# Kernel tuning notes

Hardware: AMD Instinct MI355X
Metric: run time of the kernel (lower is better)

Reference implementation:

```python
"""One inference step (prompt group + sample group, shared weights) of a 1-layer hybrid decoder.

Layer: x1 = x + W_o( sum_b sigmoid(G_b(h)) * P_b(branch_b(h)) ),  h = RMSNorm(x)
        branches on h, all from ONE combined input projection W_in:
          NSA  : native sparse attention, 8 q heads / 2 kv heads, three branches (compressed blocks,
                 top-16 gathered 64-token blocks, 512-token sliding window), each with its own K/V,
                 combined by per-head sigmoid gates; QK-norm + shared T5 relative bias
          GLA  : gated linear attention, 4 heads, d_k 64, d_v 128, low-rank (16) forget gate, chunked
          XATT : 4-head cross attention into 256 memory tokens (QK-norm, no positional bias)
        y = x1 + ConvFFN(RMSNorm(x1))  (gelu(causal depthwise conv3(x W_g)) * (x W_u)) W_down

Inputs: x_prompt (BATCH,SEQ,D), x_sample (DEC_BATCH,DEC_SEQ,D),
  cache_kv (N_PHYS,PAGE_SIZE,4,2,64) paged rows [k_cmp raw, v_cmp, k_sel normed, v_sel],
  cache_win (DEC_BATCH,min(WINDOW,PAST_LEN),2,2,64) [k_win normed, v_win],
  state_gla (DEC_BATCH,4,64,128), state_conv (DEC_BATCH,2,D_FF),
  cache_mem (DEC_BATCH,256,2,4,128) [k normed, v], page_table (DEC_BATCH,N_PAGES) int32,
  mem_prompt (BATCH,256,D), then weights.
Returns (y_prompt (BATCH,SEQ,D), y_sample (DEC_BATCH,DEC_SEQ,D),
  kv_rows_prompt (BATCH,SEQ,4,2,64), win_prompt (BATCH,min(WINDOW,SEQ),2,2,64),
  gla_prompt (BATCH,4,64,128), conv_prompt (BATCH,2,D_FF), mem_kv_prompt (BATCH,256,2,4,128),
  kv_rows_sample (DEC_BATCH,DEC_SEQ,4,2,64), win_sample (DEC_BATCH,min(WINDOW,PAST_LEN+DEC_SEQ),2,2,64),
  gla_sample (DEC_BATCH,4,64,128), conv_sample (DEC_BATCH,2,D_FF)).
"""
import math
import jax
import jax.numpy as jnp
from jax import lax
import numpy as np

D_MODEL = 1024
BATCH = 2
SEQ = 8192
DEC_BATCH = 32
DEC_SEQ = 1
PAST_LEN = 8192
PAGE_SIZE = 128

N_MEM = 256
NSA_HEADS = 8
NSA_KV_HEADS = 2
NSA_GROUP = NSA_HEADS // NSA_KV_HEADS
HEAD_DIM = 64
CMP_BLOCK = 32
CMP_STRIDE = 16
SEL_BLOCK = 64
SEL_TOP = 16
WINDOW = 512
Q_BLOCK = 128
N_KV_SLOTS = 4
FORCE_BONUS = 1e4
GLA_HEADS = 4
GLA_DK = 64
GLA_DV = 128
GLA_GATE_RANK = 16
GLA_GATE_TAU = 16.0
GLA_CHUNK = 64
X_HEADS = 4
X_HEAD_DIM = 128
N_BUCKETS = 32
MAX_DISTANCE = 128
D_FF = 2816
CONV_W = 3
N_BRANCH = 3
EPS = 1e-6
NEG_INF = -1e30
TINY = 1e-30

NSA_QW = NSA_HEADS * HEAD_DIM
NSA_KVW = 6 * NSA_KV_HEADS * HEAD_DIM
NSA_GW = 3 * NSA_HEADS
GLA_KW = GLA_HEADS * GLA_DK
GLA_VW = GLA_HEADS * GLA_DV
X_W = X_HEADS * X_HEAD_DIM
IN_SIZES = (NSA_QW, NSA_KVW, NSA_GW, GLA_KW, GLA_KW, GLA_VW, GLA_GATE_RANK, GLA_VW, X_W, N_BRANCH * D_MODEL)
D_IN = sum(IN_SIZES)


def _rmsnorm(x, g):
    xf = x.astype(jnp.float32)
    y = xf * lax.rsqrt(jnp.mean(xf * xf, axis=-1, keepdims=True) + EPS)
    return (y * g.astype(jnp.float32)).astype(x.dtype)


def _t5_bucket(rel):
    n = jnp.maximum(rel, 0)
    max_exact = N_BUCKETS // 2
    nf = jnp.maximum(n, 1).astype(jnp.float32)
    large = max_exact + (jnp.log(nf / max_exact) / math.log(MAX_DISTANCE / max_exact)
                         * (N_BUCKETS - max_exact)).astype(jnp.int32)
    return jnp.where(n < max_exact, n, jnp.minimum(large, N_BUCKETS - 1))


def _masked_softmax(s, mask, axis):
    s = jnp.where(mask, s, NEG_INF)
    m = jnp.max(s, axis=axis, keepdims=True)
    p = jnp.where(mask, jnp.exp(s - m), 0.0)
    return p / jnp.maximum(jnp.sum(p, axis=axis, keepdims=True), TINY)


def _compress(rows, pe, w1, w2):
    b, length, nkv, dh = rows.shape
    n_chunks = length // CMP_STRIDE
    n_cmp = (length - CMP_BLOCK) // CMP_STRIDE + 1
    chunks = rows[:, :n_chunks * CMP_STRIDE].reshape(b, n_chunks, CMP_STRIDE, nkv, dh)
    hid = None
    for r in range(CMP_BLOCK // CMP_STRIDE):
        sl = slice(r * CMP_STRIDE, (r + 1) * CMP_STRIDE)
        part = jnp.einsum('bcjkd,jde->bcke', chunks + pe[sl][None, None, :, None, :], w1[sl])[:, r:r + n_cmp]
        hid = part if hid is None else hid + part
    return jax.nn.gelu(hid) @ w2


def _cmp_sel_overlap(n_cmp, n_sel):
    cs = (jnp.arange(n_cmp) * CMP_STRIDE)[:, None]
    ss = (jnp.arange(n_sel) * SEL_BLOCK)[None, :]
    return ((cs < ss + SEL_BLOCK) & (cs + CMP_BLOCK > ss)).astype(jnp.float32)


def _nsa_attend(q, gates, k_cmp, v_cmp, k_sel, v_sel, k_win, v_win, q0, pw0, rel_bias):
    b, tq = q.shape[:2]
    length = k_sel.shape[1]
    lw = k_win.shape[1]
    n_cmp = k_cmp.shape[1]
    n_sel = -(-length // SEL_BLOCK)
    top = min(SEL_TOP, n_sel)
    qb = min(Q_BLOCK, tq)
    nqb = -(-tq // qb)
    tp = nqb * qb
    f32 = jnp.float32
    scale = HEAD_DIM ** -0.5

    def blocks(a):
        a = jnp.pad(a, [(0, 0), (0, tp - tq)] + [(0, 0)] * (a.ndim - 2))
        return jnp.moveaxis(a.reshape((b, nqb, qb) + a.shape[2:]), 1, 0)

    q_blk = blocks(q.reshape(b, tq, NSA_KV_HEADS, NSA_GROUP, HEAD_DIM))
    g_blk = blocks(gates.reshape(b, tq, NSA_KV_HEADS, NSA_GROUP, 3))
    pad_sel = n_sel * SEL_BLOCK - length
    ks_blk = jnp.pad(k_sel, ((0, 0), (0, pad_sel), (0, 0), (0, 0))).reshape(b, n_sel, SEL_BLOCK, NSA_KV_HEADS, HEAD_DIM)
    vs_blk = jnp.pad(v_sel, ((0, 0), (0, pad_sel), (0, 0), (0, 0))).reshape(b, n_sel, SEL_BLOCK, NSA_KV_HEADS, HEAD_DIM)
    kw_pad = jnp.pad(k_win, ((0, 0), (WINDOW, qb), (0, 0), (0, 0)))
    vw_pad = jnp.pad(v_win, ((0, 0), (WINDOW, qb), (0, 0), (0, 0)))
    kc = k_cmp.astype(f32)
    vc = v_cmp.astype(f32)
    cmp_end = jnp.arange(n_cmp) * CMP_STRIDE + (CMP_BLOCK - 1)
    sel_id = jnp.arange(n_sel)
    overlap = _cmp_sel_overlap(n_cmp, n_sel)
    bias_hg = rel_bias.astype(f32).reshape(N_BUCKETS, NSA_KV_HEADS, NSA_GROUP)
    bias_kg = jnp.transpose(bias_hg, (1, 0, 2))
    b_ix = jnp.arange(b)[:, None, None, None]
    k_ix = jnp.arange(NSA_KV_HEADS)[None, None, :, None]
    win_len = WINDOW + qb

    def one_block(args):
        n, qn, gn = args
        qs = q0 + n * qb
        tpos = qs + jnp.arange(qb)
        qf = qn.astype(f32) * scale
        s_c = jnp.einsum('bqkgd,bckd->bqkgc', qf, kc)
        bias_c = bias_hg[_t5_bucket(tpos[:, None] - cmp_end[None, :])]
        s_c = s_c + jnp.transpose(bias_c, (0, 2, 3, 1))[None]
        mask_c = (cmp_end[None, :] <= tpos[:, None])[None, :, None, None, :]
        p_c = _masked_softmax(s_c, mask_c, -1)
        o_c = jnp.einsum('bqkgc,bckd->bqkgd', p_c, vc)
        imp = jnp.einsum('bqkgc,cj->bqkj', p_c, overlap)
        tblk = (tpos // SEL_BLOCK)[:, None]
        valid = sel_id[None, :] * SEL_BLOCK <= tpos[:, None]
        forced = (sel_id[None, :] == 0) | (sel_id[None, :] == tblk) | (sel_id[None, :] == tblk - 1)
        score = jnp.where(valid[None, :, None, :],
                          imp + jnp.where(forced, FORCE_BONUS, 0.0)[None, :, None, :], NEG_INF)
        _, idx = lax.top_k(score, top)
        k_g = ks_blk[b_ix, idx, :, k_ix, :].astype(f32)
        v_g = vs_blk[b_ix, idx, :, k_ix, :].astype(f32)
        pos = idx[..., None] * SEL_BLOCK + jnp.arange(SEL_BLOCK)
        rel = tpos[None, :, None, None, None] - pos
        s_s = jnp.einsum('bqkgd,bqktsd->bqkgts', qf, k_g)
        bias_s = bias_kg[k_ix[..., None], _t5_bucket(rel)]
        s_s = s_s + jnp.moveaxis(bias_s, -1, 3)
        mask_s = ((rel >= 0) & (pos < length))[:, :, :, None]
        p_s = _masked_softmax(s_s, mask_s, (-2, -1))
        o_s = jnp.einsum('bqkgts,bqktsd->bqkgd', p_s, v_g)
        start = qs - pw0
        k_w = lax.dynamic_slice_in_dim(kw_pad, start, win_len, axis=1).astype(f32)
        v_w = lax.dynamic_slice_in_dim(vw_pad, start, win_len, axis=1).astype(f32)
        wpos = qs - WINDOW + jnp.arange(win_len)
        rel_w = tpos[:, None] - wpos[None, :]
        s_w = jnp.einsum('bqkgd,bskd->bqkgs', qf, k_w)
        s_w = s_w + jnp.transpose(bias_hg[_t5_bucket(rel_w)], (0, 2, 3, 1))[None]
        mask_w = ((rel_w >= 0) & (rel_w < WINDOW) & (wpos[None, :] >= pw0)
                  & (wpos[None, :] < pw0 + lw))[None, :, None, None, :]
        p_w = _masked_softmax(s_w, mask_w, -1)
        o_w = jnp.einsum('bqkgs,bskd->bqkgd', p_w, v_w)
        gf = gn.astype(f32)
        o = gf[..., 0:1] * o_c + gf[..., 1:2] * o_s + gf[..., 2:3] * o_w
        return o.astype(q.dtype)

    out = lax.map(one_block, (jnp.arange(nqb), q_blk, g_blk))
    return jnp.moveaxis(out, 0, 1).reshape(b, tp, NSA_HEADS, HEAD_DIM)[:, :tq]


def _gla(q, k, v, log_a, s0):
    b, t, nh, _ = q.shape
    dv = v.shape[-1]
    c = min(GLA_CHUNK, t)
    nc = -(-t // c)
    tp = nc * c

    def prep(a):
        a = jnp.pad(a.astype(jnp.float32), ((0, 0), (0, tp - t), (0, 0), (0, 0)))
        return jnp.transpose(a.reshape(b, nc, c, nh, a.shape[-1]), (1, 0, 3, 2, 4))

    causal = jnp.tril(jnp.ones((c, c), dtype=bool))[None, None, :, :, None]

    def step(s, inp):
        qc, kc, vc, ac = inp
        cb = jnp.cumsum(ac, axis=2)
        diff = cb[:, :, :, None, :] - cb[:, :, None, :, :]
        decay = jnp.exp(jnp.where(causal, diff, -jnp.inf))
        att = jnp.einsum('bhtd,bhsd,bhtsd->bhts', qc, kc, decay)
        o = jnp.einsum('bhtd,bhde->bhte', qc * jnp.exp(cb), s) + jnp.einsum('bhts,bhse->bhte', att, vc)
        last = cb[:, :, -1, :]
        s = jnp.exp(last)[..., None] * s + jnp.einsum('bhsd,bhse->bhde', kc * jnp.exp(last[:, :, None, :] - cb), vc)
        return s, o

    s_new, o = lax.scan(step, s0.astype(jnp.float32), (prep(q), prep(k), prep(v), prep(log_a)))
    o = jnp.transpose(o, (1, 0, 3, 2, 4)).reshape(b, tp, nh, dv)[:, :t]
    return o, s_new


def _conv_ffn(h, conv_past, w_up, conv_w, conv_b, w_down):
    t = h.shape[1]
    u, g = jnp.split(h @ w_up, 2, axis=-1)
    g_ext = jnp.concatenate([conv_past.astype(g.dtype), g], axis=1)
    gc = conv_b + sum(conv_w[j] * g_ext[:, j:j + t] for j in range(CONV_W))
    out = (jax.nn.gelu(gc) * u) @ w_down
    return out, g_ext[:, g_ext.shape[1] - (CONV_W - 1):]


def _memory_kv(mem, g_mem, w_mem_kv, g_x_k):
    b, m, _ = mem.shape
    kv = (_rmsnorm(mem, g_mem) @ w_mem_kv).reshape(b, m, 2, X_HEADS, X_HEAD_DIM)
    return jnp.stack([_rmsnorm(kv[:, :, 0], g_x_k), kv[:, :, 1]], axis=2)


def _layer(x, past_rows, win_past, gla_s0, conv_past, mem_kv, q0, p):
    b, t, _ = x.shape
    f32 = jnp.float32
    h = _rmsnorm(x, p['g_mix'])
    splits = [int(s) for s in np.cumsum(IN_SIZES)[:-1]]
    (nsa_q, nsa_kv, nsa_g, gla_q, gla_k, gla_v, gla_lr, gla_r, x_q, merge_g) = jnp.split(h @ p['w_in'], splits, axis=-1)

    g_k = p['g_nsa_k']
    q = _rmsnorm(nsa_q.reshape(b, t, NSA_HEADS, HEAD_DIM), p['g_nsa_q'])
    kv = nsa_kv.reshape(b, t, 6, NSA_KV_HEADS, HEAD_DIM)
    new_rows = jnp.stack([kv[:, :, 0], kv[:, :, 1], _rmsnorm(kv[:, :, 2], g_k[1]), kv[:, :, 3]], axis=2)
    new_win = jnp.stack([_rmsnorm(kv[:, :, 4], g_k[2]), kv[:, :, 5]], axis=2)
    rows = jnp.concatenate([past_rows.astype(x.dtype), new_rows], axis=1)
    win_all = jnp.concatenate([win_past.astype(x.dtype), new_win], axis=1)
    k_cmp = _rmsnorm(_compress(rows[:, :, 0], p['cmp_k_pe'], p['cmp_k_w1'], p['cmp_k_w2']), g_k[0])
    v_cmp = _compress(rows[:, :, 1], p['cmp_v_pe'], p['cmp_v_w1'], p['cmp_v_w2'])
    nsa_gates = jax.nn.sigmoid(nsa_g.reshape(b, t, NSA_HEADS, 3))
    o_nsa = _nsa_attend(q, nsa_gates, k_cmp, v_cmp, rows[:, :, 2], rows[:, :, 3],
                        win_all[:, :, 0], win_all[:, :, 1], q0, q0 - win_past.shape[1], p['rel_bias'])
    new_win_state = win_all[:, win_all.shape[1] - min(WINDOW, q0 + t):]

    gq = gla_q.reshape(b, t, GLA_HEADS, GLA_DK) * (GLA_DK ** -0.5)
    gk = gla_k.reshape(b, t, GLA_HEADS, GLA_DK)
    gv = gla_v.reshape(b, t, GLA_HEADS, GLA_DV)
    log_a = jax.nn.log_sigmoid((gla_lr @ p['w_gla_gate'] + p['b_gla_gate']).astype(f32)) / GLA_GATE_TAU
    o_gla, s_new = _gla(gq, gk, gv, log_a.reshape(b, t, GLA_HEADS, GLA_DK), gla_s0)
    o_gla = _rmsnorm(o_gla.astype(x.dtype), p['g_gla_o']).reshape(b, t, GLA_VW) * jax.nn.silu(gla_r)

    xq = _rmsnorm(x_q.reshape(b, t, X_HEADS, X_HEAD_DIM), p['g_x_q'])
    s_x = jnp.einsum('bthd,bmhd->bhtm', xq.astype(f32) * (X_HEAD_DIM ** -0.5), mem_kv[:, :, 0].astype(f32))
    o_x = jnp.einsum('bhtm,bmhd->bthd', jax.nn.softmax(s_x, axis=-1), mem_kv[:, :, 1].astype(f32))
    o_x = o_x.astype(x.dtype).reshape(b, t, X_W)

    mg = jax.nn.sigmoid(merge_g.reshape(b, t, N_BRANCH, D_MODEL))
    merged = (mg[:, :, 0] * (o_nsa.reshape(b, t, NSA_QW) @ p['w_nsa_out'])
              + mg[:, :, 1] * (o_gla @ p['w_gla_out'])
              + mg[:, :, 2] * (o_x @ p['w_x_out']))
    x1 = x + merged @ p['w_o']

    ffn, conv_state = _conv_ffn(_rmsnorm(x1, p['g_ffn']), conv_past, p['w_up'], p['conv_w'], p['conv_b'], p['w_down'])
    y = x1 + ffn
    return y, new_rows, new_win_state, s_new.astype(gla_s0.dtype), conv_state


def setup_inputs(seed: int = 0) -> dict:
    key = jax.random.key(seed)
    keys = iter(jax.random.split(key, 48))
    f32 = jnp.float32

    def nrm(shape, scale):
        return jax.random.normal(next(keys), shape, f32) * scale

    def gain(shape):
        return 1.0 + 0.05 * jax.random.normal(next(keys), shape, f32)

    n_pages = PAST_LEN // PAGE_SIZE
    n_used = DEC_BATCH * n_pages
    n_phys = n_used + max(1, n_used // 4)
    win_buf = min(WINDOW, PAST_LEN)
    d = D_MODEL
    x_prompt = nrm((BATCH, SEQ, d), 1.0)
    x_sample = nrm((DEC_BATCH, DEC_SEQ, d), 1.0)
    cache_kv = nrm((n_phys, PAGE_SIZE, N_KV_SLOTS, NSA_KV_HEADS, HEAD_DIM), 1.0)
    cache_win = nrm((DEC_BATCH, win_buf, 2, NSA_KV_HEADS, HEAD_DIM), 1.0)
    state_gla = nrm((DEC_BATCH, GLA_HEADS, GLA_DK, GLA_DV), 1.0)
    state_conv = nrm((DEC_BATCH, CONV_W - 1, D_FF), 1.0)
    cache_mem = nrm((DEC_BATCH, N_MEM, 2, X_HEADS, X_HEAD_DIM), 1.0)
    page_table = jax.random.permutation(next(keys), n_phys)[:n_used].reshape(DEC_BATCH, n_pages).astype(jnp.int32)
    mem_prompt = nrm((BATCH, N_MEM, d), 1.0)
    return {
        'x_prompt': x_prompt, 'x_sample': x_sample, 'cache_kv': cache_kv, 'cache_win': cache_win,
        'state_gla': state_gla, 'state_conv': state_conv, 'cache_mem': cache_mem,
        'page_table': page_table, 'mem_prompt': mem_prompt,
        'g_mix': gain((d,)),
        'w_in': nrm((d, D_IN), d ** -0.5),
        'g_nsa_q': gain((HEAD_DIM,)),
        'g_nsa_k': gain((3, HEAD_DIM)),
        'cmp_k_pe': nrm((CMP_BLOCK, HEAD_DIM), 0.1),
        'cmp_k_w1': nrm((CMP_BLOCK, HEAD_DIM, HEAD_DIM), (CMP_BLOCK * HEAD_DIM) ** -0.5),
        'cmp_k_w2': nrm((HEAD_DIM, HEAD_DIM), HEAD_DIM ** -0.5),
        'cmp_v_pe': nrm((CMP_BLOCK, HEAD_DIM), 0.1),
        'cmp_v_w1': nrm((CMP_BLOCK, HEAD_DIM, HEAD_DIM), (CMP_BLOCK * HEAD_DIM) ** -0.5),
        'cmp_v_w2': nrm((HEAD_DIM, HEAD_DIM), HEAD_DIM ** -0.5),
        'rel_bias': nrm((N_BUCKETS, NSA_HEADS), 0.5),
        'w_gla_gate': nrm((GLA_GATE_RANK, GLA_KW), GLA_GATE_RANK ** -0.5),
        'b_gla_gate': nrm((GLA_KW,), 0.1),
        'g_gla_o': gain((GLA_DV,)),
        'g_mem': gain((d,)),
        'w_mem_kv': nrm((d, 2 * X_W), d ** -0.5),
        'g_x_q': gain((X_HEAD_DIM,)),
        'g_x_k': gain((X_HEAD_DIM,)),
        'w_nsa_out': nrm((NSA_QW, d), NSA_QW ** -0.5),
        'w_gla_out': nrm((GLA_VW, d), GLA_VW ** -0.5),
        'w_x_out': nrm((X_W, d), X_W ** -0.5),
        'w_o': nrm((d, d), d ** -0.5),
        'g_ffn': gain((d,)),
        'w_up': nrm((d, 2 * D_FF), d ** -0.5),
        'conv_w': nrm((CONV_W, D_FF), CONV_W ** -0.5),
        'conv_b': nrm((D_FF,), 0.02),
        'w_down': nrm((D_FF, d), D_FF ** -0.5),
    }


def reference(x_prompt, x_sample, cache_kv, cache_win, state_gla, state_conv, cache_mem, page_table, mem_prompt,
              g_mix, w_in, g_nsa_q, g_nsa_k, cmp_k_pe, cmp_k_w1, cmp_k_w2, cmp_v_pe, cmp_v_w1, cmp_v_w2,
              rel_bias, w_gla_gate, b_gla_gate, g_gla_o, g_mem, w_mem_kv, g_x_q, g_x_k,
              w_nsa_out, w_gla_out, w_x_out, w_o, g_ffn, w_up, conv_w, conv_b, w_down):
    p = dict(g_mix=g_mix, w_in=w_in, g_nsa_q=g_nsa_q, g_nsa_k=g_nsa_k,
             cmp_k_pe=cmp_k_pe, cmp_k_w1=cmp_k_w1, cmp_k_w2=cmp_k_w2,
             cmp_v_pe=cmp_v_pe, cmp_v_w1=cmp_v_w1, cmp_v_w2=cmp_v_w2,
             rel_bias=rel_bias, w_gla_gate=w_gla_gate, b_gla_gate=b_gla_gate, g_gla_o=g_gla_o,
             g_x_q=g_x_q, w_nsa_out=w_nsa_out, w_gla_out=w_gla_out, w_x_out=w_x_out, w_o=w_o,
             g_ffn=g_ffn, w_up=w_up, conv_w=conv_w, conv_b=conv_b, w_down=w_down)
    dt = x_prompt.dtype
    bp = x_prompt.shape[0]
    db = x_sample.shape[0]

    mem_kv_p = _memory_kv(mem_prompt, g_mem, w_mem_kv, g_x_k)
    y_p, rows_p, win_p, gla_p, conv_p = _layer(
        x_prompt,
        jnp.zeros((bp, 0, N_KV_SLOTS, NSA_KV_HEADS, HEAD_DIM), dt),
        jnp.zeros((bp, 0, 2, NSA_KV_HEADS, HEAD_DIM), dt),
        jnp.zeros((bp, GLA_HEADS, GLA_DK, GLA_DV), dt),
        jnp.zeros((bp, CONV_W - 1, D_FF), dt),
        mem_kv_p, 0, p)

    n_pages = page_table.shape[1]
    past_len = n_pages * cache_kv.shape[1]
    past_rows = cache_kv[page_table].reshape((db, past_len) + cache_kv.shape[2:])
    y_s, rows_s, win_s, gla_s, conv_s = _layer(
        x_sample, past_rows, cache_win, state_gla, state_conv, cache_mem, past_len, p)

    return (y_p, y_s, rows_p, win_p, gla_p, conv_p, mem_kv_p, rows_s, win_s, gla_s, conv_s)
```

## Files before the change

kernel.hip:

```cpp
#include <hip/hip_runtime.h>
#include <hip/hip_cooperative_groups.h>
#include <cstdio>
#include <cstdint>
namespace cg = cooperative_groups;
#ifndef MK_N_LAUNCHES
#define MK_N_LAUNCHES 1
#endif
namespace pg8 {
#define PG8_LAS __attribute__((address_space(3)))
typedef unsigned short bf16_t;
typedef short bf16x8 __attribute__((ext_vector_type(8)));
typedef float f32x4 __attribute__((ext_vector_type(4)));
typedef unsigned u32x4 __attribute__((ext_vector_type(4)));
constexpr int BM = 256, BK = 64, HALF = 128, HTB = HALF * BK * 2  , STAGE_BYTES = 8 * HTB, NXCD = 8, WGM = 8;

__host__ __device__ __forceinline__ int lds_byte(int r, int c) { const int st = (r >> 4) * 2 + (c >> 5), rr = r & 15, cc = c & 31, ob = rr * 64 + cc * 2; return st * 1024 + (ob ^ (((ob >> 9) & 1) << 5)); }
__host__ __device__ __forceinline__ void stage_rc(int b, int& R, int& C) { const int st = b / 1024, sb = b % 1024, swz = sb ^ (((sb >> 9) & 1) << 5); R = (st >> 1) * 16 + swz / 64; C = (st & 1) * 32 + (swz % 64) / 2; }
__host__ __device__ __forceinline__ int perm32(int rho) { const int n = rho >> 4, i = rho & 15; return 8 * (i >> 2) + 4 * n + (i & 3); }

struct Unit { int pm, pn; };
struct Gemm { const bf16_t* A; const bf16_t* Bt; int M, N, K; int rstep = 256; };

struct StaticOrder {
    int nM, nN, nwg, G, c;
    __host__ __device__ void init(int M, int N, int G_, int c_) { nM = M / BM; nN = N / BM; nwg = nM * nN; G = G_; c = c_; }
    __host__ __device__ bool next(int i, Unit& u) const {
        const long L = (long)i * G + c; if (L >= nwg) return false;
        int wgid = (int)L; { const int q = nwg / NXCD, r = nwg % NXCD, xcd = wgid % NXCD, off = wgid / NXCD; wgid = (xcd < r ? xcd * (q + 1) : r * (q + 1) + (xcd - r) * q) + off; }
        const int nig = WGM * nN, gid = wgid / nig, fm = gid * WGM, gsz = (nM - fm) < WGM ? (nM - fm) : WGM;
        u.pm = fm + ((wgid % nig) % gsz); u.pn = (wgid % nig) / gsz; return true;
    }
    __device__ __forceinline__ void a_ready(const Unit&) const {}
    __device__ __forceinline__ void done(const Unit&) const {}
};

__device__ __forceinline__ unsigned cvt_pk_bf16(float lo, float hi) { unsigned r; asm volatile("v_cvt_pk_bf16_f32 %0, %1, %2" : "=v"(r) : "v"(lo), "v"(hi)); return r; }
__device__ __forceinline__ float bflo(unsigned w) { return __uint_as_float(w << 16); }
__device__ __forceinline__ float bfhi(unsigned w) { return __uint_as_float(w & 0xffff0000u); }
__device__ __forceinline__ float sigm(float x) { return 1.0f / (1.0f + __expf(-x)); }
struct EpiStore {
    static constexpr bool PERM = true, AFTER_DRAIN = false;
    bf16_t* O; int ldc; const float* ssq;
    __device__ __forceinline__ void operator()(const f32x4 (&acc)[2][2][4][2], const Unit& u, int wr, int wc, int fr, int fq) const {
        const int row0 = u.pm * BM + wr * 64 + fr, col0 = u.pn * BM + wc * 32 + 8 * fq;
#pragma unroll
        for (int ai = 0; ai < 2; ++ai)
#pragma unroll
            for (int m = 0; m < 4; ++m) { const int row = row0 + ai * HALF + m * 16; bf16_t* rowp = O + (size_t)row * ldc + col0;
                const float sc = ssq ? rsqrtf(ssq[row] * (1.0f / 1024.0f) + 1e-6f) : 1.0f;
#pragma unroll
                for (int bj = 0; bj < 2; ++bj) { const f32x4 v0 = acc[ai][bj][m][0] * sc, v1 = acc[ai][bj][m][1] * sc;
                    u32x4 w; w.x = cvt_pk_bf16(v0[0], v0[1]); w.y = cvt_pk_bf16(v0[2], v0[3]); w.z = cvt_pk_bf16(v1[0], v1[1]); w.w = cvt_pk_bf16(v1[2], v1[3]);
                    *(u32x4*)(rowp + bj * HALF) = w; } }
    }
};
template <int ACCUM> struct EpiMerge {
    static constexpr bool PERM = true, AFTER_DRAIN = false;
    const bf16_t* gate; int ldg; bf16_t* O; int ldc;
    __device__ __forceinline__ void operator()(const f32x4 (&acc)[2][2][4][2], const Unit& u, int wr, int wc, int fr, int fq) const {
        const int row0 = u.pm * BM + wr * 64 + fr, col0 = u.pn * BM + wc * 32 + 8 * fq;
#pragma unroll
        for (int ai = 0; ai < 2; ++ai)
#pragma unroll
            for (int m = 0; m < 4; ++m) { const int row = row0 + ai * HALF + m * 16; bf16_t* rowp = O + (size_t)row * ldc + col0; const bf16_t* gp = gate + (size_t)row * ldg + col0;
#pragma unroll
                for (int bj = 0; bj < 2; ++bj) {
                    const u32x4 g = *(const u32x4*)(gp + bj * HALF);
                    f32x4 v0 = acc[ai][bj][m][0], v1 = acc[ai][bj][m][1];
                    v0[0] *= sigm(bflo(g.x)); v0[1] *= sigm(bfhi(g.x)); v0[2] *= sigm(bflo(g.y)); v0[3] *= sigm(bfhi(g.y));
                    v1[0] *= sigm(bflo(g.z)); v1[1] *= sigm(bfhi(g.z)); v1[2] *= sigm(bflo(g.w)); v1[3] *= sigm(bfhi(g.w));
                    if (ACCUM) { const u32x4 o = *(const u32x4*)(rowp + bj * HALF);
                        v0[0] += bflo(o.x); v0[1] += bfhi(o.x); v0[2] += bflo(o.y); v0[3] += bfhi(o.y);
                        v1[0] += bflo(o.z); v1[1] += bfhi(o.z); v1[2] += bflo(o.w); v1[3] += bfhi(o.w); }
                    u32x4 w; w.x = cvt_pk_bf16(v0[0], v0[1]); w.y = cvt_pk_bf16(v0[2], v0[3]); w.z = cvt_pk_bf16(v1[0], v1[1]); w.w = cvt_pk_bf16(v1[2], v1[3]);
                    *(u32x4*)(rowp + bj * HALF) = w; } }
    }
};
struct MergeOrder {
    StaticOrder S0;
    __host__ __device__ void init(int G_, int c_) { S0.init(16384, 1024, G_, c_); }
    __host__ __device__ bool next(int i, Unit& u) const { Unit b; if (!S0.next(i / 3, b)) return false; const int br = i % 3; u.pm = 65 * br + b.pm; u.pn = 4 * br + b.pn; return true; }
    __device__ __forceinline__ void a_ready(const Unit&) const {}
    __device__ __forceinline__ void done(const Unit&) const {}
};
struct EpiMergeAll {
    static constexpr bool PERM = true, AFTER_DRAIN = false;
    const bf16_t* gate; int ldg; bf16_t* O; int ldc;
    __device__ __forceinline__ void operator()(const f32x4 (&acc)[2][2][4][2], const Unit& u, int wr, int wc, int fr, int fq) const {
        const int br = u.pn >> 2; Unit r; r.pm = u.pm - 65 * br; r.pn = u.pn & 3;
        if (br == 0) { EpiMerge<0> E{gate, ldg, O, ldc}; E(acc, r, wr, wc, fr, fq); }
        else { EpiMerge<1> E{gate + br * 1024, ldg, O, ldc}; E(acc, r, wr, wc, fr, fq); }
    }
};
struct EpiWo {
    static constexpr bool PERM = true, AFTER_DRAIN = false;
    const float* xp; const float* xs; bf16_t* X1B; float* ssq;
    __device__ __forceinline__ void operator()(const f32x4 (&acc)[2][2][4][2], const Unit& u, int wr, int wc, int fr, int fq) const {
        const int row0 = u.pm * BM + wr * 64 + fr, col0 = u.pn * BM + wc * 32 + 8 * fq;
#pragma unroll
        for (int ai = 0; ai < 2; ++ai)
#pragma unroll
            for (int m = 0; m < 4; ++m) { const int row = row0 + ai * HALF + m * 16;
                const float* xr = row < 16384 ? xp + (size_t)row * 1024 : (row < 16416 ? xs + (size_t)(row - 16384) * 1024 : nullptr);
                float ss = 0.f;
#pragma unroll
                for (int bj = 0; bj < 2; ++bj) { const int col = col0 + bj * HALF;
                    f32x4 x0 = (f32x4){0.f, 0.f, 0.f, 0.f}, x1 = x0;
                    if (xr) { x0 = *(const f32x4*)(xr + col); x1 = *(const f32x4*)(xr + col + 4); }
                    const f32x4 v0 = acc[ai][bj][m][0] + x0, v1 = acc[ai][bj][m][1] + x1;
                    u32x4 w; w.x = cvt_pk_bf16(v0[0], v0[1]); w.y = cvt_pk_bf16(v0[2], v0[3]); w.z = cvt_pk_bf16(v1[0], v1[1]); w.w = cvt_pk_bf16(v1[2], v1[3]);
                    *(u32x4*)(X1B + (size_t)row * 1024 + col) = w;
                    ss += (v0[0] * v0[0] + v0[1] * v0[1]) + (v0[2] * v0[2] + v0[3] * v0[3]) + (v1[0] * v1[0] + v1[1] * v1[1]) + (v1[2] * v1[2] + v1[3] * v1[3]); }
                ss += __shfl_xor(ss, 16); ss += __shfl_xor(ss, 32);
                if (fq == 0) atomicAdd(ssq + row, ss); }
    }
};
struct EpiDown {
    static constexpr bool PERM = true, AFTER_DRAIN = false;
    const bf16_t* X1B; float* yp;
    __device__ __forceinline__ void operator()(const f32x4 (&acc)[2][2][4][2], const Unit& u, int wr, int wc, int fr, int fq) const {
        const int row0 = u.pm * BM + wr * 64 + fr, col0 = u.pn * BM + wc * 32 + 8 * fq;
#pragma unroll
        for (int ai = 0; ai < 2; ++ai)
#pragma unroll
            for (int m = 0; m < 4; ++m) { const int row = row0 + ai * HALF + m * 16;
#pragma unroll
                for (int bj = 0; bj < 2; ++bj) { const int col = col0 + bj * HALF; const u32x4 x = *(const u32x4*)(X1B + (size_t)row * 1024 + col);
                    const f32x4 x0 = (f32x4){bflo(x.x), bfhi(x.x), bflo(x.y), bfhi(x.y)}, x1 = (f32x4){bflo(x.z), bfhi(x.z), bflo(x.w), bfhi(x.w)};
                    *(f32x4*)(yp + (size_t)row * 1024 + col) = acc[ai][bj][m][0] + x0; *(f32x4*)(yp + (size_t)row * 1024 + col + 4) = acc[ai][bj][m][1] + x1; } }
    }
};

__device__ __forceinline__ float gelu_tanh_e(float x) { const float u = 0.7978845608028654f * (x + 0.044715f * x * x * x); const float ex = __expf(2.0f * u); return 0.5f * x * (2.0f - 2.0f / (ex + 1.0f)); }
typedef unsigned u32x2_e __attribute__((ext_vector_type(2)));
struct EpiUpConv {
    static constexpr bool PERM = true, AFTER_DRAIN = false;
    bf16_t* ACT; const float* ssq; const float* cw; const float* cb; float* convp; PG8_LAS u32x4* xbuf;
    __device__ __forceinline__ void operator()(const f32x4 (&acc)[2][2][4][2], const Unit& u, int wr, int wc, int fr, int fq) const {
        constexpr int DFF_ = 2816, T_ = 8192, NTOK_ = 16384;
        const int base = 254 * u.pm, c0 = 128 * u.pn + 32 * wc + 8 * fq, lane = fq * 16 + fr;
        u32x4 gp[2][4]; float rs[2][4];
#pragma unroll
        for (int ai = 0; ai < 2; ++ai)
#pragma unroll
            for (int m = 0; m < 4; ++m) { const int t = base + ai * HALF + wr * 64 + m * 16 + fr;
                const float rsv = t < NTOK_ ? rsqrtf(ssq[t] * (1.0f / 1024.0f) + 1e-6f) : 0.f; rs[ai][m] = rsv;
                const f32x4 g0 = acc[ai][1][m][0] * rsv, g1 = acc[ai][1][m][1] * rsv;
                gp[ai][m].x = cvt_pk_bf16(g0[0], g0[1]); gp[ai][m].y = cvt_pk_bf16(g0[2], g0[3]); gp[ai][m].z = cvt_pk_bf16(g1[0], g1[1]); gp[ai][m].w = cvt_pk_bf16(g1[2], g1[3]); }
        if (fr >= 14) {
#pragma unroll
            for (int ai = 0; ai < 2; ++ai) xbuf[((ai * 2 + wr) * 2 + (fr - 14)) * 16 + 4 * wc + fq] = gp[ai][3]; }
        asm volatile("s_waitcnt lgkmcnt(0)" ::: "memory"); __builtin_amdgcn_s_barrier(); asm volatile("" ::: "memory");
#define ROR1(v) ((unsigned)__builtin_amdgcn_update_dpp(0, (int)(v), 0x121, 0xf, 0xf, false))
#define ROR2(v) ((unsigned)__builtin_amdgcn_update_dpp(0, (int)(v), 0x122, 0xf, 0xf, false))
#pragma unroll
        for (int hf = 0; hf < 2; ++hf) {
            const int ch = c0 + 4 * hf;
            const f32x4 w0 = *(const f32x4*)(cw + ch), w1 = *(const f32x4*)(cw + DFF_ + ch), w2 = *(const f32x4*)(cw + 2 * DFF_ + ch), bb = *(const f32x4*)(cb + ch);
#pragma unroll
            for (int ai = 0; ai < 2; ++ai)
#pragma unroll
                for (int m = 0; m < 4; ++m) { const int lr = ai * HALF + wr * 64 + m * 16 + fr, t = base + lr, tt = t & (T_ - 1), grp = ai * 2 + wr;
                    const unsigned cx = hf ? gp[ai][m].z : gp[ai][m].x, cy = hf ? gp[ai][m].w : gp[ai][m].y;
                    const unsigned sAx = ROR1(cx), sAy = ROR1(cy), sBx = ROR2(cx), sBy = ROR2(cy);
                    unsigned pAx = 0u, pAy = 0u, pBx = 0u, pBy = 0u;
                    if (m > 0) { const unsigned px = hf ? gp[ai][m > 0 ? m - 1 : 0].z : gp[ai][m > 0 ? m - 1 : 0].x, py = hf ? gp[ai][m > 0 ? m - 1 : 0].w : gp[ai][m > 0 ? m - 1 : 0].y;
// ... 179 lines not shown
constexpr size_t WS_VWINT = al_(WS_KWIN + (size_t)4 * T * 64 * 2);
constexpr size_t WS_GATES = al_(WS_VWINT + (size_t)4 * T * 64 * 2);
constexpr size_t WS_NEWKV = al_(WS_GATES + (size_t)NTOK * 24 * 4);
constexpr size_t WS_KCMP = al_(WS_NEWKV + (size_t)SB * 4 * 2 * 64 * 4);
constexpr size_t WS_VCMPT = al_(WS_KCMP + (size_t)4 * 512 * 64 * 2);
constexpr size_t WS_KCMPS = al_(WS_VCMPT + (size_t)4 * 512 * 64 * 2);
constexpr size_t WS_VCMPS = al_(WS_KCMPS + (size_t)SB * 2 * 512 * 64 * 4);
constexpr size_t WS_QTG = al_(WS_VCMPS + (size_t)SB * 2 * 512 * 64 * 4);
constexpr size_t WS_KTG = al_(WS_QTG + (size_t)NTOKP * 256 * 2);
constexpr size_t WS_VTG = al_(WS_KTG + (size_t)NTOKP * 256 * 2);
constexpr size_t WS_UP = al_(WS_VTG + (size_t)256 * 4 * 128 * 64 * 2);
constexpr size_t WS_DEC = al_(WS_UP + (size_t)256 * 4 * 128 * 64 * 4);
constexpr size_t WS_SC = al_(WS_DEC + (size_t)256 * 4 * 64 * 4);
constexpr size_t WS_XQ = al_(WS_SC + (size_t)256 * 4 * 128 * 64 * 2);
constexpr size_t WS_KMEM = al_(WS_XQ + (size_t)NTOK * 512 * 2);
constexpr size_t WS_VMEMT = al_(WS_KMEM + (size_t)8 * 256 * 128 * 2);
constexpr size_t WS_ONSA = al_(WS_VMEMT + (size_t)8 * 256 * 128 * 2);
constexpr size_t WS_OGLA = al_(WS_ONSA + (size_t)MPAD * 512 * 2);
constexpr size_t WS_OX = al_(WS_OGLA + (size_t)MPAD * 512 * 2);
constexpr size_t WS_MERGED = al_(WS_OX + (size_t)MPAD * 512 * 2);
constexpr size_t WS_X1 = al_(WS_MERGED + (size_t)MPAD * 1024 * 2);
constexpr size_t WS_X1B = al_(WS_X1 + (size_t)MPAD * 1024 * 4);
constexpr size_t WS_UG = al_(WS_X1B + (size_t)MPAD * 1024 * 2);
constexpr size_t WS_ACT = al_(WS_UG + (size_t)MPAD * DUP * 2);
constexpr size_t WS_MS = al_(WS_ACT + (size_t)MPAD * DFF * 2);
constexpr size_t WS_X1S = al_(WS_MS + (size_t)SB * 1024 * 4);
constexpr size_t WS_ONS = al_(WS_X1S + (size_t)SB * 1024 * 4);
constexpr size_t WS_PARK = al_(WS_ONS + (size_t)SB * 512 * 4);
constexpr size_t WS_CTL = al_(WS_PARK + (size_t)2048 * 4096);
constexpr size_t CTL_BYTES = 16384;
constexpr size_t WS_END = al_(WS_CTL + CTL_BYTES);
constexpr int RING_BYTES = 131072, LDS_BYTES = 155648;

struct Args { const float* in[N_IN]; float* out; unsigned char* ws; int ph_lo, ph_hi, sub, pad; };

__device__ __forceinline__ unsigned f2bf(float f) { unsigned u = __float_as_uint(f); return (u + 0x7fffu + ((u >> 16) & 1u)) >> 16; }
__device__ __forceinline__ unsigned pk2(float lo, float hi) { return pg8::cvt_pk_bf16(lo, hi); }
__device__ __forceinline__ float bf2f(unsigned short u) { return __uint_as_float((unsigned)u << 16); }
__device__ __forceinline__ float bflo(unsigned w) { return __uint_as_float(w << 16); }
__device__ __forceinline__ float bfhi(unsigned w) { return __uint_as_float(w & 0xffff0000u); }
__device__ __forceinline__ void unpack8(const u32x4 w, float (&f)[8]) { f[0] = bflo(w.x); f[1] = bfhi(w.x); f[2] = bflo(w.y); f[3] = bfhi(w.y); f[4] = bflo(w.z); f[5] = bfhi(w.z); f[6] = bflo(w.w); f[7] = bfhi(w.w); }
__device__ __forceinline__ u32x4 pack8(const float (&f)[8]) { u32x4 w; w.x = pk2(f[0], f[1]); w.y = pk2(f[2], f[3]); w.z = pk2(f[4], f[5]); w.w = pk2(f[6], f[7]); return w; }
__device__ __forceinline__ bf16x8 as_frag(u32x4 w) { return __builtin_bit_cast(bf16x8, w); }
__device__ __forceinline__ bf16x8 frag_pk(f32x4 a, f32x4 b) { u32x4 w; w.x = pk2(a[0], a[1]); w.y = pk2(a[2], a[3]); w.z = pk2(b[0], b[1]); w.w = pk2(b[2], b[3]); return as_frag(w); }
__device__ __forceinline__ bf16x8 ldfrag(const bf16* p) { return as_frag(*(const u32x4*)p); }
__device__ __forceinline__ bf16x8 ldfrag2(const bf16* p0, const bf16* p1) { const u32x2 a = *(const u32x2*)p0, b = *(const u32x2*)p1; u32x4 w; w.x = a.x; w.y = a.y; w.z = b.x; w.w = b.y; return as_frag(w); }
__device__ __forceinline__ bf16x8 ldfrag_f32(const float* p) { const f32x4 a = *(const f32x4*)p, b = *(const f32x4*)(p + 4); return frag_pk(a, b); }
#define MFMA16(a, b, c) __builtin_amdgcn_mfma_f32_16x16x32_bf16((a), (b), (c), 0, 0, 0)
__device__ __forceinline__ float sigmoidf_(float x) { return 1.0f / (1.0f + __expf(-x)); }
__device__ __forceinline__ float gelu_tanh(float x) { const float u = 0.7978845608028654f * (x + 0.044715f * x * x * x); const float e = __expf(2.0f * u); return 0.5f * x * (2.0f - 2.0f / (e + 1.0f)); }
__device__ __forceinline__ float wave_sum(float v) {
#pragma unroll
    for (int o = 1; o < 64; o <<= 1) v += __shfl_xor(v, o);
    return v;
}
__device__ __forceinline__ float wave_max(float v) {
#pragma unroll
    for (int o = 1; o < 64; o <<= 1) v = fmaxf(v, __shfl_xor(v, o));
    return v;
}
__device__ __forceinline__ float absmax_arr(const float* g, int n, int lane) { float m = 0.f; for (int i = lane; i < n; i += 64) m = fmaxf(m, fabsf(g[i])); return wave_max(m); }
__device__ __forceinline__ int t5_bucket(int n) {
    if (n < 16) return n;
    if (n >= 128) return 31;
    const int v = 16 + (int)(__logf((float)n * 0.0625f) / 2.0794415416798357f * 16.0f);
    return v < 31 ? v : 31;
}

#define XB_TMO      128
#define XB_XCNT(j)  (256  + 64 * (j))
#define XB_XSUB(j)  (1280 + 64 * (j))
#define XB_XGEN(j)  (2304 + 64 * (j))
#define XB_TOP      3328
#define XB_TOPGEN   3392
#define XCD_BAR_WORDS 3456
#define XB_SPIN_CAP (1u << 18)

__device__ __forceinline__ unsigned xb_ld(unsigned* p)              { return __hip_atomic_load(p, __ATOMIC_RELAXED, __HIP_MEMORY_SCOPE_AGENT); }
__device__ __forceinline__ unsigned xb_add(unsigned* p, unsigned v) { return __hip_atomic_fetch_add(p, v, __ATOMIC_RELAXED, __HIP_MEMORY_SCOPE_AGENT); }
__device__ __forceinline__ unsigned xb_xcc_id() { return (unsigned)__builtin_amdgcn_s_getreg((3 << 11) | 20) & 0xFu; }
#define XB_SPIN(cond, bar) do { unsigned _sp = 0; while (cond) { __builtin_amdgcn_s_sleep(1); \
    if ((++_sp & 255u) == 0u) { if (xb_ld(&(bar)[XB_TMO])) break; if (_sp > XB_SPIN_CAP) { atomicAdd(&(bar)[XB_TMO], 1u); break; } } } } while (0)

// ... 23 lines not shown

__device__ __forceinline__ void xcd_barrier(const XcdBarrier& b) {
    asm volatile("s_waitcnt vmcnt(0)" ::: "memory");
    __syncthreads();
    if (threadIdx.x == 0) {
        unsigned* bar = b.bar;
        __builtin_amdgcn_s_waitcnt(0);
        unsigned nloc = b.st[0], nx = b.st[1];
        if (nloc == 0u) { xcd_barrier_complete(bar, b.x, nloc, nx); b.st[0] = nloc; b.st[1] = nx; }
        const unsigned old = xb_add(&bar[XB_XSUB(b.x)], 1u);
        const unsigned gen = old / nloc;
        if (old + 1u == (gen + 1u) * nloc) {
            __builtin_amdgcn_fence(__ATOMIC_RELEASE, "agent");
            asm volatile("s_waitcnt vmcnt(0)" ::: "memory");
            const unsigned og = xb_add(&bar[XB_TOP], 1u);
            const unsigned tg = og / nx;
            if (og + 1u == (tg + 1u) * nx) xb_add(&bar[XB_TOPGEN], 1u);
            else XB_SPIN(xb_ld(&bar[XB_TOPGEN]) == tg, bar);
            __builtin_amdgcn_fence(__ATOMIC_ACQUIRE, "agent");
            xb_add(&bar[XB_XGEN(b.x)], 1u);
            asm volatile("s_waitcnt vmcnt(0)" ::: "memory");
        } else {
            XB_SPIN(xb_ld(&bar[XB_XGEN(b.x)]) == gen, bar);
            __builtin_amdgcn_fence(__ATOMIC_ACQUIRE, "agent");
            asm volatile("s_waitcnt vmcnt(0)" ::: "memory");
        }
    }
    __syncthreads();
}

struct Frame {
    LAS unsigned char* lds;
    int wave, G, bid, gw, NGW;
    const float* const* in; float* out; unsigned char* ws;
};
#define WSP(T_, off) ((T_*)(F.ws + (off)))
__device__ __forceinline__ int lane_id_() { unsigned z = 0u; asm volatile("" : "+v"(z)); return (int)__builtin_amdgcn_mbcnt_hi(~0u, __builtin_amdgcn_mbcnt_lo(~0u, z)); }
#define LANE_ lane_id_()
#define TID_ (F.wave * 64 + lane_id_())

__device__ __host__ __forceinline__ int upmap(int n) { return n < 2816 ? (n >> 7) * 256 + (n & 127) : ((n - 2816) >> 7) * 256 + 128 + ((n - 2816) & 127); }
template <bool UPMAP = false>
__device__ __forceinline__ void transpose_item(const float* W, int K, int N, bf16* WT, const float* kscale, LAS float* scr, int item, int nblk, int lane) {
    const int kb = item / nblk, nb = item % nblk, k0 = 64 * kb, n0 = 32 * nb, n0d = UPMAP ? upmap(n0) : n0;
#pragma unroll
    for (int i = 0; i < 8; ++i) { const int kk = 8 * i + (lane >> 3); const int n = n0 + 4 * (lane & 7);
        f32x4 v = n < N ? *(const f32x4*)(W + (size_t)(k0 + kk) * N + n) : (f32x4){0.f, 0.f, 0.f, 0.f}; if (kscale) v = v * kscale[k0 + kk];
        LAS float* d = scr + kk * 33 + 4 * (lane & 7); d[0] = v[0]; d[1] = v[1]; d[2] = v[2]; d[3] = v[3]; }
    asm volatile("s_waitcnt lgkmcnt(0)" ::: "memory");
    const int c = lane & 7;
#pragma unroll
    for (int j = 0; j < 4; ++j) { const int n = (lane >> 3) + 8 * j; const LAS float* s = scr + (8 * c) * 33 + n;
        u32x4 o; o.x = pk2(s[0 * 33], s[1 * 33]); o.y = pk2(s[2 * 33], s[3 * 33]); o.z = pk2(s[4 * 33], s[5 * 33]); o.w = pk2(s[6 * 33], s[7 * 33]);
        *(u32x4*)(WT + (size_t)(n0d + n) * K + k0 + 8 * c) = o; }
    asm volatile("s_waitcnt lgkmcnt(0)" ::: "memory");
}
__device__ __forceinline__ void rms_row_to_bf16(const float* xrow, const float* g, bf16* orow, int lane) {
    unsigned long long* o8 = (unsigned long long*)orow + lane;
    if (!xrow) {
#pragma unroll
        for (int j = 0; j < 4; ++j) o8[64 * j] = 0ull;
        return; }
    const f32x4* xr = (const f32x4*)xrow + lane; const f32x4* gr = (const f32x4*)g + lane;
    f32x4 v[4]; float s = 0.f;
#pragma unroll
    for (int j = 0; j < 4; ++j) { v[j] = xr[64 * j]; s += (v[j].x * v[j].x + v[j].y * v[j].y) + (v[j].z * v[j].z + v[j].w * v[j].w); }
    const float rs = rsqrtf(wave_sum(s) * (1.f / 1024.f) + EPS);
#pragma unroll
    for (int j = 0; j < 4; ++j) { const f32x4 gg = gr[64 * j]; const f32x4 y = v[j] * rs * gg;
        o8[64 * j] = (unsigned long long)pk2(y.x, y.y) | ((unsigned long long)pk2(y.z, y.w) << 32); }
}
__device__ __forceinline__ void p0_prologue(Frame& F) {
    LAS float* scr = (LAS float*)(F.lds + F.wave * 16384);
    const int gw = F.gw, NGW = F.NGW;
    constexpr int IT_IN = 16 * 208, IT_MEM = 16 * 32, IT_BR = 8 * 32, IT_O = 16 * 32, IT_UP = 16 * 176, IT_DOWN = 44 * 32, IT_W1 = 32 * 2, IT_W2 = 1 * 2;
    constexpr int NITEMS = IT_IN + IT_MEM + 3 * IT_BR + IT_O + IT_UP + IT_DOWN + 2 * IT_W1 + 2 * IT_W2;
    const int ipw = (NITEMS + NGW - 1) / NGW;
    for (int it = gw * ipw; it < NITEMS && it < (gw + 1) * ipw; ++it) {
        int r = it;
        if (r < IT_UP) { transpose_item<true>(F.in[I_WUP], 1024, DUP, WSP(bf16, WS_WTUP), F.in[I_GFFN], scr, r, 176, LANE_); continue; } r -= IT_UP;
        if (r < IT_IN) { transpose_item(F.in[I_WIN], 1024, DIN, WSP(bf16, WS_WTIN), nullptr, scr, r, 208, LANE_); continue; } r -= IT_IN;
        if (r < IT_DOWN) { transpose_item(F.in[I_WDOWN], DFF, 1024, WSP(bf16, WS_WTDOWN), nullptr, scr, r, 32, LANE_); continue; } r -= IT_DOWN;
        if (r < IT_MEM) { transpose_item(F.in[I_WMEM], 1024, 1024, WSP(bf16, WS_WTMEM), nullptr, scr, r, 32, LANE_); continue; } r -= IT_MEM;
        if (r < IT_O) { transpose_item(F.in[I_WO], 1024, 1024, WSP(bf16, WS_WTO), nullptr, scr, r, 32, LANE_); continue; } r -= IT_O;
        if (r < IT_BR) { transpose_item(F.in[I_WNSA], 512, 1024, WSP(bf16, WS_WTNSA), nullptr, scr, r, 32, LANE_); continue; } r -= IT_BR;
        if (r < IT_BR) { transpose_item(F.in[I_WGLA], 512, 1024, WSP(bf16, WS_WTGLA), nullptr, scr, r, 32, LANE_); continue; } r -= IT_BR;
        if (r < IT_BR) { transpose_item(F.in[I_WX], 512, 1024, WSP(bf16, WS_WTX), nullptr, scr, r, 32, LANE_); continue; } r -= IT_BR;
        if (r < IT_W1) { transpose_item(F.in[I_CKW1], 2048, 64, WSP(bf16, WS_W1T), nullptr, scr, r, 2, LANE_); continue; } r -= IT_W1;
        if (r < IT_W1) { transpose_item(F.in[I_CVW1], 2048, 64, WSP(bf16, WS_W1T) + 64 * 2048, nullptr, scr, r, 2, LANE_); continue; } r -= IT_W1;
        if (r < IT_W2) { transpose_item(F.in[I_CKW2], 64, 64, WSP(bf16, WS_W2T), nullptr, scr, r, 2, LANE_); continue; } r -= IT_W2;
        transpose_item(F.in[I_CVW2], 64, 64, WSP(bf16, WS_W2T) + 64 * 64, nullptr, scr, r, 2, LANE_);
    }
    for (int m = gw; m < MPAD + 512; m += NGW) {
        if (m < MPAD) { const float* xr = m < NTOKP ? F.in[I_XP] + (size_t)m * 1024 : (m < NTOK ? F.in[I_XS] + (size_t)(m - NTOKP) * 1024 : nullptr);
            rms_row_to_bf16(xr, F.in[I_GMIX], WSP(bf16, WS_XN) + (size_t)m * 1024, LANE_); }
        else { const int mm = m - MPAD; rms_row_to_bf16(F.in[I_MEMP] + (size_t)mm * 1024, F.in[I_GMEM], WSP(bf16, WS_MN) + (size_t)mm * 1024, LANE_); }
    }
    { float* ssq = WSP(float, WS_SSQ); for (int i = F.bid * NTHR + TID_; i < MPAD; i += F.G * NTHR) ssq[i] = 0.f; }
    { float* ms = WSP(float, WS_MS); float* x1s = WSP(float, WS_X1S); const float* xs = F.in[I_XS];
      for (int i = F.bid * NTHR + TID_; i < SB * 1024; i += F.G * NTHR) { ms[i] = 0.f; x1s[i] = xs[i]; }
      float* ons = WSP(float, WS_ONS); for (int i = F.bid * NTHR + TID_; i < SB * 512; i += F.G * NTHR) ons[i] = 0.f; }
    { const f32x4* src = (const f32x4*)F.in[I_CWIN]; f32x4* dst = (f32x4*)(F.out + O_WINS);
      for (int i = F.bid * NTHR + TID_; i < SB * 511 * 64; i += F.G * NTHR) { const int b = i / (511 * 64), r = i % (511 * 64); dst[(size_t)b * 512 * 64 + r] = src[(size_t)b * 512 * 64 + 64 + r]; } }
}

struct TokRaw { u32x4 q, kva, kvb, xq; unsigned short g; };
__device__ __forceinline__ TokRaw p2_token_load(Frame& F, int tok) {
    const int lane = LANE_; const bf16* pr = WSP(bf16, WS_PROJ) + (size_t)tok * DINP; TokRaw r;
    r.q = *(const u32x4*)(pr + C_Q + 8 * lane); r.kva = *(const u32x4*)(pr + C_KV + 8 * lane); r.kvb = *(const u32x4*)(pr + C_KV + 512 + 8 * lane);
    r.xq = *(const u32x4*)(pr + C_XQ + 8 * lane); r.g = pr[C_G + (lane < 24 ? lane : 0)]; return r; }
struct VtAcc { unsigned s[8][4]; unsigned w[8][4]; };
template <int J>
__device__ __forceinline__ void p2_token(Frame& F, int tok, const TokRaw& raw, VtAcc& va) {
    const int lane = LANE_;
    const bool prompt = tok < NTOKP; const int b = tok >> 13, t = tok & (T - 1), sb = tok - NTOKP;
    float f[8];
    { unpack8(raw.q, f); float ss = 0.f;
#pragma unroll
      for (int i = 0; i < 8; ++i) ss += f[i] * f[i];
      ss += __shfl_xor(ss, 1); ss += __shfl_xor(ss, 2); ss += __shfl_xor(ss, 4);
      const float rs = rsqrtf(ss * (1.f / 64.f) + EPS) * QSCALE; const float* g = F.in[I_GNQ] + 8 * (lane & 7);
#pragma unroll
      for (int i = 0; i < 8; ++i) f[i] *= rs * g[i];
      *(u32x4*)(WSP(bf16, WS_QN) + (size_t)tok * 512 + 8 * lane) = pack8(f); }
    { unpack8(raw.kva, f); float ss = 0.f;
#pragma unroll
      for (int i = 0; i < 8; ++i) ss += f[i] * f[i];
      ss += __shfl_xor(ss, 1); ss += __shfl_xor(ss, 2); ss += __shfl_xor(ss, 4);
      const int grp = lane >> 3, slot = grp >> 1, kv = grp & 1, d0 = 8 * (lane & 7);
      if (slot == 2) { const float rs = rsqrtf(ss * (1.f / 64.f) + EPS); const float* g = F.in[I_GNK] + 64 + d0;
#pragma unroll
          for (int i = 0; i < 8; ++i) f[i] *= rs * g[i]; }
      float* orow = prompt ? F.out + O_KVP + (size_t)tok * 512 + 8 * lane : F.out + O_KVS + (size_t)sb * 512 + 8 * lane;
      *(f32x4*)orow = (f32x4){f[0], f[1], f[2], f[3]}; *(f32x4*)(orow + 4) = (f32x4){f[4], f[5], f[6], f[7]};
      if (prompt) {
          if (slot == 2) *(u32x4*)(WSP(bf16, WS_KSEL) + ((size_t)(b * 2 + kv) * T + t) * 64 + d0) = pack8(f);
          if (J < 0) { if (slot == 3) { bf16* vt = WSP(bf16, WS_VSELT) + (((size_t)(b * 2 + kv) * 128 + (t >> 6)) * 64 + d0) * 64 + (t & 63);
#pragma unroll
              for (int i = 0; i < 8; ++i) vt[i * 64] = (bf16)f2bf(f[i]); } }
          else {
#pragma unroll
              for (int i = 0; i < 8; ++i) { const unsigned hv = f2bf(f[i]); if ((J & 1) == 0) va.s[i][(J >> 1) & 3] = hv; else va.s[i][(J >> 1) & 3] |= hv << 16; }
              if (J == 7 && slot == 3) { bf16* vt = WSP(bf16, WS_VSELT) + (((size_t)(b * 2 + kv) * 128 + (t >> 6)) * 64 + d0) * 64 + ((t & 63) - 7);
#pragma unroll
                  for (int i = 0; i < 8; ++i) *(u32x4*)(vt + i * 64) = (u32x4){va.s[i][0], va.s[i][1], va.s[i][2], va.s[i][3]}; } }
      } else if (slot >= 2) { float* nk = WSP(float, WS_NEWKV) + ((size_t)(sb * 4 + (slot - 2)) * 2 + kv) * 64 + d0;
#pragma unroll
          for (int i = 0; i < 8; ++i) nk[i] = f[i]; }
    }
    { unpack8(raw.kvb, f); float ss = 0.f;
#pragma unroll
      for (int i = 0; i < 8; ++i) ss += f[i] * f[i];
      ss += __shfl_xor(ss, 1); ss += __shfl_xor(ss, 2); ss += __shfl_xor(ss, 4);
      const int grp = lane >> 3, slot = 4 + (grp >> 1), kv = grp & 1, d0 = 8 * (lane & 7);
      if (lane < 32) {
          if (slot == 4) { const float rs = rsqrtf(ss * (1.f / 64.f) + EPS); const float* g = F.in[I_GNK] + 128 + d0;
#pragma unroll
              for (int i = 0; i < 8; ++i) f[i] *= rs * g[i]; }
          if (prompt) {
              if (slot == 4) *(u32x4*)(WSP(bf16, WS_KWIN) + ((size_t)(b * 2 + kv) * T + t) * 64 + d0) = pack8(f);
              else if (J < 0) { bf16* vt = WSP(bf16, WS_VWINT) + (((size_t)(b * 2 + kv) * 128 + (t >> 6)) * 64 + d0) * 64 + (t & 63);
#pragma unroll
                  for (int i = 0; i < 8; ++i) vt[i * 64] = (bf16)f2bf(f[i]); }
              else {
#pragma unroll
                  for (int i = 0; i < 8; ++i) { const unsigned hv = f2bf(f[i]); if ((J & 1) == 0) va.w[i][(J >> 1) & 3] = hv; else va.w[i][(J >> 1) & 3] |= hv << 16; }
                  if (J == 7) { bf16* vt = WSP(bf16, WS_VWINT) + (((size_t)(b * 2 + kv) * 128 + (t >> 6)) * 64 + d0) * 64 + ((t & 63) - 7);
#pragma unroll
                      for (int i = 0; i < 8; ++i) *(u32x4*)(vt + i * 64) = (u32x4){va.w[i][0], va.w[i][1], va.w[i][2], va.w[i][3]}; } }
              if (t >= T - 512) { float* orow = F.out + O_WINP + ((size_t)b * 512 + (t - (T - 512))) * 256 + 8 * lane;
                  *(f32x4*)orow = (f32x4){f[0], f[1], f[2], f[3]}; *(f32x4*)(orow + 4) = (f32x4){f[4], f[5], f[6], f[7]}; }
          } else {
              float* nk = WSP(float, WS_NEWKV) + ((size_t)(sb * 4 + (slot - 2)) * 2 + kv) * 64 + d0;
#pragma unroll
              for (int i = 0; i < 8; ++i) nk[i] = f[i];
              float* orow = F.out + O_WINS + ((size_t)sb * 512 + 511) * 256 + 8 * lane;
              *(f32x4*)orow = (f32x4){f[0], f[1], f[2], f[3]}; *(f32x4*)(orow + 4) = (f32x4){f[4], f[5], f[6], f[7]};
          }
      }
    }
    if (lane < 24) WSP(float, WS_GATES)[(size_t)tok * 24 + lane] = sigmoidf_(bf2f(raw.g));
    { unpack8(raw.xq, f); float ss = 0.f;
#pragma unroll
      for (int i = 0; i < 8; ++i) ss += f[i] * f[i];
      ss += __shfl_xor(ss, 1); ss += __shfl_xor(ss, 2); ss += __shfl_xor(ss, 4); ss += __shfl_xor(ss, 8);
      const float rs = rsqrtf(ss * (1.f / 128.f) + EPS) * XSCALE; const float* g = F.in[I_GXQ] + 8 * (lane & 15);
#pragma unroll
      for (int i = 0; i < 8; ++i) f[i] *= rs * g[i];
      *(u32x4*)(WSP(bf16, WS_XQ) + (size_t)tok * 512 + 8 * lane) = pack8(f); }
}
__device__ __forceinline__ void p2_memrow(Frame& F, int row) {
    const int lane = LANE_, b = row >> 8, m = row & 255, head = lane >> 4, d0 = 8 * (lane & 15);
    const bf16* pr = WSP(bf16, WS_MEMPROJ) + (size_t)row * 1024; float f[8];
    { unpack8(*(const u32x4*)(pr + 8 * lane), f); float ss = 0.f;
#pragma unroll
      for (int i = 0; i < 8; ++i) ss += f[i] * f[i];
      ss += __shfl_xor(ss, 1); ss += __shfl_xor(ss, 2); ss += __shfl_xor(ss, 4); ss += __shfl_xor(ss, 8);
      const float rs = rsqrtf(ss * (1.f / 128.f) + EPS); const float* g = F.in[I_GXK] + d0;
#pragma unroll
      for (int i = 0; i < 8; ++i) f[i] *= rs * g[i];
      float* orow = F.out + O_MEMP + ((size_t)row * 2 + 0) * 512 + 8 * lane;
      *(f32x4*)orow = (f32x4){f[0], f[1], f[2], f[3]}; *(f32x4*)(orow + 4) = (f32x4){f[4], f[5], f[6], f[7]};
      *(u32x4*)(WSP(bf16, WS_KMEM) + ((size_t)(b * 4 + head) * 256 + m) * 128 + d0) = pack8(f); }
    { unpack8(*(const u32x4*)(pr + 512 + 8 * lane), f);
      float* orow = F.out + O_MEMP + ((size_t)row * 2 + 1) * 512 + 8 * lane;
      *(f32x4*)orow = (f32x4){f[0], f[1], f[2], f[3]}; *(f32x4*)(orow + 4) = (f32x4){f[4], f[5], f[6], f[7]};
      bf16* vt = WSP(bf16, WS_VMEMT) + ((size_t)(b * 4 + head) * 128 + d0) * 256 + m;
#pragma unroll
      for (int i = 0; i < 8; ++i) vt[i * 256] = (bf16)f2bf(f[i]); }
}

constexpr int CMP_TASKS_S = SB * 2 * 2, CMP_TASKS_P = NB * 2 * 2;
__device__ __forceinline__ int cmp_tile_off16(int row, int c16) { return row * 128 + ((c16 ^ (row & 7)) << 4); }
__device__ __forceinline__ void p2_compress(Frame& F, int task) {
    const int lane = LANE_, r = lane & 15, q = lane >> 4, w = F.wave, tid_ = w * 64 + lane;
    const bool smp = task < CMP_TASKS_S; const int x = smp ? task : task - CMP_TASKS_S;
    const int b = x >> 2, iq = x & 3, kv = (w >> 1) & 1, slot = w & 1, i0 = 128 * iq + 64 * (w >> 2);
    const bf16* W1t = WSP(bf16, WS_W1T) + (size_t)slot * 64 * 2048;
    const bf16* W2t = WSP(bf16, WS_W2T) + (size_t)slot * 64 * 64;
    const int* pt = (const int*)F.in[I_PT] + b * 64;
    const float* ckv = F.in[I_CKV]; const float* pe = F.in[slot ? I_CVPE : I_CKPE];
    const bf16* proj = WSP(bf16, WS_PROJ);
    LAS unsigned char* wb = F.lds;
    const int srow = tid_ >> 3, sc16 = tid_ & 7, soff = cmp_tile_off16(srow, sc16);
    int kb0[2]; kb0[0] = r * 128 + (((0 + q) ^ (r & 7)) << 4); kb0[1] = r * 128 + (((4 + q) ^ (r & 7)) << 4);
    f32x4 acc[4][4];
#pragma unroll
    for (int nt = 0; nt < 4; ++nt)
#pragma unroll
        for (int it = 0; it < 4; ++it) acc[nt][it] = (f32x4){0.f, 0.f, 0.f, 0.f};
    const bf16* wsrc = WSP(bf16, WS_W1T) + (size_t)srow * 2048 + sc16 * 8;
    u32x4 rw = *(const u32x4*)wsrc, rw1 = *(const u32x4*)(wsrc + 64 * 2048);
    LAS unsigned char* xt = F.lds + 32768 + w * 8192;
    u32x4 xr[16];
    const int xrow = smp ? (lane >> 4) : (lane >> 3), xch = smp ? (lane & 15) : (lane & 7);
#define CMP_LOAD_ROWS(KP) do { if (smp) { _Pragma("unroll") for (int i = 0; i < 16; ++i) { const int ib = i0 + 4 * i + xrow; int tok = 16 * ib + (KP); tok = tok < T ? tok : T - 1; \
            const int page = pt[tok >> 7]; xr[i] = *(const u32x4*)(ckv + (((size_t)page * 128 + (tok & 127)) * 4 + slot) * 128 + kv * 64 + 4 * xch); } } \
        else { _Pragma("unroll") for (int i = 0; i < 8; ++i) { const int ib = i0 + 8 * i + xrow; int tok = 16 * ib + (KP); tok = tok < T ? tok : T - 1; \
            xr[i] = *(const u32x4*)(proj + ((size_t)b * T + tok) * DINP + C_KV + slot * 128 + kv * 64 + 8 * xch); } } } while (0)
    CMP_LOAD_ROWS(0);
    __syncthreads();
#pragma unroll 1
    for (int kp = 0; kp < 32; ++kp) {
        if (smp) { const f32x4 p4 = *(const f32x4*)(pe + 64 * kp + 4 * xch);
#pragma unroll
            for (int i = 0; i < 16; ++i) { const f32x4 v = __builtin_bit_cast(f32x4, xr[i]) + p4; u32x2 wv; wv.x = pk2(v[0], v[1]); wv.y = pk2(v[2], v[3]);
                const int row = 4 * i + xrow; *(LAS u32x2*)(xt + cmp_tile_off16(row, xch >> 1) + 8 * (xch & 1)) = wv; } }
        else { const f32x4 p0 = *(const f32x4*)(pe + 64 * kp + 8 * xch), p1 = *(const f32x4*)(pe + 64 * kp + 8 * xch + 4);
#pragma unroll
            for (int i = 0; i < 8; ++i) { float f8[8]; unpack8(xr[i], f8);
                u32x4 wv; wv.x = pk2(f8[0] + p0[0], f8[1] + p0[1]); wv.y = pk2(f8[2] + p0[2], f8[3] + p0[3]); wv.z = pk2(f8[4] + p1[0], f8[5] + p1[1]); wv.w = pk2(f8[6] + p1[2], f8[7] + p1[3]);
                const int row = 8 * i + xrow; *(LAS u32x4*)(xt + cmp_tile_off16(row, xch)) = wv; } }
        if (kp + 1 < 32) CMP_LOAD_ROWS(kp + 1);
        *(LAS u32x4*)(wb + (kp & 1) * 16384 + soff) = rw; *(LAS u32x4*)(wb + (kp & 1) * 16384 + 8192 + soff) = rw1;
        __syncthreads();
        if (kp + 1 < 32) { rw = *(const u32x4*)(wsrc + 64 * (kp + 1)); rw1 = *(const u32x4*)(wsrc + 64 * 2048 + 64 * (kp + 1)); }
        LAS const unsigned char* wt = wb + (kp & 1) * 16384 + slot * 8192;
#pragma unroll
        for (int ks2 = 0; ks2 < 2; ++ks2) {
            bf16x8 xf[4];
#pragma unroll
            for (int it = 0; it < 4; ++it) xf[it] = as_frag(*(LAS const u32x4*)(xt + kb0[ks2] + it * 2048));
#pragma unroll
            for (int nt = 0; nt < 4; ++nt) { const bf16x8 a = as_frag(*(LAS const u32x4*)(wt + kb0[ks2] + nt * 2048));
#pragma unroll
                for (int it = 0; it < 4; ++it) acc[nt][it] = MFMA16(a, xf[it], acc[nt][it]); } }
        asm volatile("s_waitcnt lgkmcnt(0)" ::: "memory");
    }
#undef CMP_LOAD_ROWS
    const float* gk0 = F.in[I_GNK];
#pragma unroll
    for (int it = 0; it < 4; ++it) {
        f32x4 g[4];
#pragma unroll
        for (int nt = 0; nt < 4; ++nt)
#pragma unroll
            for (int i = 0; i < 4; ++i) g[nt][i] = gelu_tanh(acc[nt][it][i]);
        const bf16x8 b0 = frag_pk(g[0], g[1]), b1 = frag_pk(g[2], g[3]);
        f32x4 o[4]; float ss = 0.f;
#pragma unroll
        for (int mt = 0; mt < 4; ++mt) { const bf16* wr = W2t + (size_t)(16 * mt + r) * 64 + 4 * q;
            o[mt] = MFMA16(ldfrag2(wr, wr + 16), b0, ((f32x4){0.f, 0.f, 0.f, 0.f}));
            o[mt] = MFMA16(ldfrag2(wr + 32, wr + 48), b1, o[mt]);
            ss += (o[mt][0] * o[mt][0] + o[mt][1] * o[mt][1]) + (o[mt][2] * o[mt][2] + o[mt][3] * o[mt][3]); }
        ss += __shfl_xor(ss, 16); ss += __shfl_xor(ss, 32);
        if (slot == 0) { const float rs = rsqrtf(ss * (1.f / 64.f) + EPS);
#pragma unroll
            for (int mt = 0; mt < 4; ++mt) { const f32x4 gg = *(const f32x4*)(gk0 + 16 * mt + 4 * q); o[mt] = o[mt] * rs * gg; } }
        const int i = i0 + 16 * it + r;
        if (smp) { float* dst = WSP(float, slot ? WS_VCMPS : WS_KCMPS) + ((size_t)(b * 2 + kv) * 512 + i) * 64 + 4 * q;
#pragma unroll
            for (int mt = 0; mt < 4; ++mt) *(f32x4*)(dst + 16 * mt) = o[mt]; }
        else if (slot == 0) { bf16* dst = WSP(bf16, WS_KCMP) + ((size_t)(b * 2 + kv) * 512 + i) * 64 + 4 * q;
#pragma unroll
            for (int mt = 0; mt < 4; ++mt) { u32x2 wv; wv.x = pk2(o[mt][0], o[mt][1]); wv.y = pk2(o[mt][2], o[mt][3]); *(u32x2*)(dst + 16 * mt) = wv; } }
        else { bf16* dst = WSP(bf16, WS_VCMPT) + ((size_t)(b * 2 + kv) * 64 + 4 * q) * 512 + i;
#pragma unroll
            for (int mt = 0; mt < 4; ++mt)
#pragma unroll
                for (int e = 0; e < 4; ++e) dst[(size_t)(16 * mt + e) * 512] = (bf16)f2bf(o[mt][e]); }
    }
}

__device__ __forceinline__ int swz64(int row, int col) { return row * 64 + ((((col >> 3) ^ (row & 7)) << 3) | (col & 7)); }
__device__ __forceinline__ float log_sigmoid_(float z) { return fminf(z, 0.f) - __logf(1.0f + __expf(-fabsf(z))); }
__device__ __forceinline__ void p2_gla_chunk(Frame& F, int bc) {
    const int lane = LANE_, r = lane & 15, q = lane >> 4, h = F.wave >> 1, eh = F.wave & 1;
    LAS bf16* ktT = (LAS bf16*)(F.lds + F.wave * 16384);
    LAS bf16* vT = ktT + 4096;
    const bf16* proj = WSP(bf16, WS_PROJ) + (size_t)bc * 64 * DINP;
    float wg[16];
#pragma unroll
    for (int j = 0; j < 16; ++j) wg[j] = F.in[I_WGG][j * 256 + h * 64 + lane];
    const float bg = F.in[I_BGG][h * 64 + lane];
    bf16* qtg = WSP(bf16, WS_QTG) + (size_t)bc * 64 * 256 + h * 64 + lane;
    bf16* ktg = WSP(bf16, WS_KTG) + (size_t)bc * 64 * 256 + h * 64 + lane;
    LAS float* lrs = (LAS float*)(F.lds + RING_BYTES);
    { const int tid_ = F.wave * 64 + lane; if (tid_ < 128) { float f8[8]; unpack8(*(const u32x4*)(proj + (size_t)(tid_ >> 1) * DINP + C_LR + 8 * (tid_ & 1)), f8);
#pragma unroll
        for (int i = 0; i < 8; ++i) lrs[(tid_ >> 1) * 16 + 8 * (tid_ & 1) + i] = f8[i]; } }
    __syncthreads();
    float cb = 0.f;
    bf16 kr[16], qr[16], vr[16], kn[16], qn[16], vn[16];
#pragma unroll
    for (int i = 0; i < 16; ++i) { const bf16* pr = proj + (size_t)i * DINP; kr[i] = pr[C_GK + h * 64 + lane]; qr[i] = pr[C_GQ + h * 64 + lane]; vr[i] = pr[C_GV + h * 128 + eh * 64 + lane]; }
#pragma unroll 1
    for (int tb = 0; tb < 4; ++tb) {
        const int tn = tb < 3 ? tb + 1 : 3;
#pragma unroll
        for (int i = 0; i < 16; ++i) { const bf16* pr = proj + (size_t)(16 * tn + i) * DINP; kn[i] = pr[C_GK + h * 64 + lane]; qn[i] = pr[C_GQ + h * 64 + lane]; vn[i] = pr[C_GV + h * 128 + eh * 64 + lane]; }
#pragma unroll
        for (int i = 0; i < 16; ++i) { const int t = 16 * tb + i;
            float z = bg;
#pragma unroll
            for (int j4 = 0; j4 < 4; ++j4) { const f32x4 l4 = *(LAS const f32x4*)(lrs + t * 16 + 4 * j4); z += l4[0] * wg[4 * j4] + l4[1] * wg[4 * j4 + 1] + l4[2] * wg[4 * j4 + 2] + l4[3] * wg[4 * j4 + 3]; }
            cb += log_sigmoid_(z) * 0.0625f;
            const float kk = bf2f(kr[i]) * __expf(-cb);
            const float qq = bf2f(qr[i]) * 0.125f * __expf(cb);
            const bf16 kb = (bf16)f2bf(kk);
            if (eh == 0) { qtg[(size_t)t * 256] = (bf16)f2bf(qq); ktg[(size_t)t * 256] = kb; }
            ktT[swz64(lane, t)] = kb;
            const bf16 vv = vr[i];
            vT[swz64(lane, t)] = vv; }
#pragma unroll
        for (int i = 0; i < 16; ++i) { kr[i] = kn[i]; qr[i] = qn[i]; vr[i] = vn[i]; }
    }
    const float dec = __expf(cb);
// ... 2 lines not shown
    {
        bf16* vrow = WSP(bf16, WS_VTG) + ((size_t)(bc * 4 + h) * 128 + eh * 64) * 64;
#pragma unroll
        for (int i = 0; i < 8; ++i) { const int e = 8 * i + (lane >> 3), c8 = lane & 7;
            *(u32x4*)(vrow + (size_t)e * 64 + c8 * 8) = *(const LAS u32x4*)(vT + swz64(e, c8 * 8)); } }
    f32x4 acc[4][4];
#pragma unroll
    for (int et = 0; et < 4; ++et)
#pragma unroll
        for (int dt = 0; dt < 4; ++dt) acc[et][dt] = (f32x4){0.f, 0.f, 0.f, 0.f};
#pragma unroll
    for (int ks = 0; ks < 2; ++ks) {
        bf16x8 bfr[4];
#pragma unroll
        for (int dt = 0; dt < 4; ++dt) bfr[dt] = as_frag(*(const LAS u32x4*)(ktT + swz64(16 * dt + r, 32 * ks + 8 * q)));
#pragma unroll
        for (int et = 0; et < 4; ++et) { const bf16x8 a = as_frag(*(const LAS u32x4*)(vT + swz64(16 * et + r, 32 * ks + 8 * q)));
#pragma unroll
            for (int dt = 0; dt < 4; ++dt) acc[et][dt] = MFMA16(a, bfr[dt], acc[et][dt]); }
    }
    float* up = WSP(float, WS_UP) + ((size_t)(bc * 4 + h) * 128 + eh * 64) * 64;
#pragma unroll
    for (int dt = 0; dt < 4; ++dt) { const float dd = __shfl(dec, 16 * dt + r);
#pragma unroll
        for (int et = 0; et < 4; ++et)
#pragma unroll
            for (int i = 0; i < 4; ++i) up[(size_t)(16 * et + 4 * q + i) * 64 + 16 * dt + r] = acc[et][dt][i] * dd; }
}

__device__ __forceinline__ void p2_gla_sample(Frame& F, int task) {
    const int lane = LANE_, b = task >> 2, h = task & 3, tok = NTOKP + b;
    const bf16* pr = WSP(bf16, WS_PROJ) + (size_t)tok * DINP;
    LAS float* sh = (LAS float*)(F.lds + F.wave * 16384);
    { float z = F.in[I_BGG][h * 64 + lane];
#pragma unroll
      for (int j = 0; j < 16; ++j) z += bf2f(pr[C_LR + j]) * F.in[I_WGG][j * 256 + h * 64 + lane];
      sh[lane] = __expf(log_sigmoid_(z) * 0.0625f); sh[64 + lane] = bf2f(pr[C_GK + h * 64 + lane]); sh[128 + lane] = bf2f(pr[C_GQ + h * 64 + lane]) * 0.125f; }
    asm volatile("s_waitcnt lgkmcnt(0)" ::: "memory");
    const float v0 = bf2f(pr[C_GV + h * 128 + lane]), v1 = bf2f(pr[C_GV + h * 128 + 64 + lane]);
    const float* s0 = F.in[I_SGLA] + (size_t)(b * 4 + h) * 64 * 128; float* s1 = F.out + O_GLAS + (size_t)(b * 4 + h) * 64 * 128;
    float o0 = 0.f, o1 = 0.f;
#pragma unroll 4
    for (int d = 0; d < 64; ++d) { const float a = sh[d], k = sh[64 + d], qq = sh[128 + d];
        const float n0 = a * s0[d * 128 + lane] + k * v0, n1 = a * s0[d * 128 + 64 + lane] + k * v1;
        s1[d * 128 + lane] = n0; s1[d * 128 + 64 + lane] = n1; o0 += qq * n0; o1 += qq * n1; }
    const float rs = rsqrtf(wave_sum(o0 * o0 + o1 * o1) * (1.f / 128.f) + EPS);
    const float r0 = bf2f(pr[C_GR + h * 128 + lane]), r1 = bf2f(pr[C_GR + h * 128 + 64 + lane]);
    bf16* og = WSP(bf16, WS_OGLA) + (size_t)tok * 512 + h * 128;
    og[lane] = (bf16)f2bf(o0 * rs * F.in[I_GGO][lane] * r0 * sigmoidf_(r0));
    og[64 + lane] = (bf16)f2bf(o1 * rs * F.in[I_GGO][64 + lane] * r1 * sigmoidf_(r1));
}

__device__ __forceinline__ void p3_gla_scan(Frame& F, int task) {
    const int lane = LANE_, b = task >> 9, h = (task >> 7) & 3, e = task & 127;
    const float* up = WSP(float, WS_UP); const float* dec = WSP(float, WS_DEC); bf16* sc = WSP(bf16, WS_SC);
    float S = 0.f;
#pragma unroll 1
    for (int c0 = 0; c0 < 128; c0 += 32) {
        float uu[32], dd[32];
#pragma unroll
        for (int i = 0; i < 32; ++i) { const int bc = b * 128 + c0 + i; uu[i] = up[((size_t)(bc * 4 + h) * 128 + e) * 64 + lane]; dd[i] = dec[(size_t)(bc * 4 + h) * 64 + lane]; }
#pragma unroll
        for (int i = 0; i < 32; ++i) { const int bc = b * 128 + c0 + i; sc[((size_t)(bc * 4 + h) * 128 + e) * 64 + lane] = (bf16)f2bf(S); S = dd[i] * S + uu[i]; } }
    F.out[O_GLAP + ((size_t)(b * 4 + h) * 64 + lane) * 128 + e] = S;
}

__device__ __forceinline__ void p4_gla_out(Frame& F, int task) {
    const int lane = LANE_, r = lane & 15, q = lane >> 4, bc = task >> 4, h = (task >> 2) & 3, tt = task & 3;
    const bf16* qtg = WSP(bf16, WS_QTG) + (size_t)bc * 64 * 256 + h * 64;
    const bf16* ktg = WSP(bf16, WS_KTG) + (size_t)bc * 64 * 256 + h * 64;
    const bf16* vtg = WSP(bf16, WS_VTG) + (size_t)(bc * 4 + h) * 128 * 64;
    const bf16* sc = WSP(bf16, WS_SC) + (size_t)(bc * 4 + h) * 128 * 64;
    const bf16* proj = WSP(bf16, WS_PROJ) + (size_t)bc * 64 * DINP;
    bf16* og = WSP(bf16, WS_OGLA) + (size_t)bc * 64 * 512 + h * 128;
    const float* ggo = F.in[I_GGO];
    {
        bf16x8 qf[2];
#pragma unroll
        for (int ks = 0; ks < 2; ++ks) qf[ks] = ldfrag(qtg + (size_t)(16 * tt + r) * 256 + 32 * ks + 8 * q);
        f32x4 sT[4];
#pragma unroll
        for (int st = 0; st < 4; ++st) { sT[st] = (f32x4){0.f, 0.f, 0.f, 0.f};
            if (st <= tt) {
#pragma unroll
                for (int ks = 0; ks < 2; ++ks) sT[st] = MFMA16(ldfrag(ktg + (size_t)(16 * st + r) * 256 + 32 * ks + 8 * q), qf[ks], sT[st]);
                if (st == tt) {
#pragma unroll
                    for (int i = 0; i < 4; ++i) if (4 * q + i > r) sT[st][i] = 0.f; } } }
        const bf16x8 p01 = frag_pk(sT[0], sT[1]), p23 = frag_pk(sT[2], sT[3]);
        f32x4 acc[8]; float ss = 0.f;
#pragma unroll
        for (int et = 0; et < 8; ++et) { acc[et] = (f32x4){0.f, 0.f, 0.f, 0.f};
            const bf16* srow = sc + (size_t)(16 * et + r) * 64 + 8 * q;
            acc[et] = MFMA16(ldfrag(srow), qf[0], acc[et]); acc[et] = MFMA16(ldfrag(srow + 32), qf[1], acc[et]);
            const bf16* vrow = vtg + (size_t)(16 * et + r) * 64 + 4 * q;
            acc[et] = MFMA16(ldfrag2(vrow, vrow + 16), p01, acc[et]);
            if (tt >= 2) acc[et] = MFMA16(ldfrag2(vrow + 32, vrow + 48), p23, acc[et]);
            ss += (acc[et][0] * acc[et][0] + acc[et][1] * acc[et][1]) + (acc[et][2] * acc[et][2] + acc[et][3] * acc[et][3]); }
        ss += __shfl_xor(ss, 16); ss += __shfl_xor(ss, 32);
        const float rs = rsqrtf(ss * (1.f / 128.f) + EPS);
        const bf16* pr = proj + (size_t)(16 * tt + r) * DINP + C_GR + h * 128 + 4 * q;
        bf16* orow = og + (size_t)(16 * tt + r) * 512 + 4 * q;
#pragma unroll
        for (int et = 0; et < 8; ++et) { const u32x2 rw = *(const u32x2*)(pr + 16 * et); const f32x4 gg = *(const f32x4*)(ggo + 16 * et + 4 * q);
            const float r0 = bflo(rw.x), r1 = bfhi(rw.x), r2 = bflo(rw.y), r3 = bfhi(rw.y);
            u32x2 w; w.x = pk2(acc[et][0] * rs * gg[0] * r0 * sigmoidf_(r0), acc[et][1] * rs * gg[1] * r1 * sigmoidf_(r1));
            w.y = pk2(acc[et][2] * rs * gg[2] * r2 * sigmoidf_(r2), acc[et][3] * rs * gg[3] * r3 * sigmoidf_(r3));
            *(u32x2*)(orow + 16 * et) = w; }
    }
}

__device__ __forceinline__ void p3_xatt(Frame& F, int n, float mb) {
    const int lane = LANE_, r = lane & 15, q = lane >> 4, w = F.wave, tid_ = w * 64 + lane;
    const int b = n >> 7, h = (n >> 5) & 3, chunk = n & 31;
    const bf16* km = WSP(bf16, WS_KMEM) + (size_t)(b * 4 + h) * 256 * 128;
    const bf16* vm = WSP(bf16, WS_VMEMT) + (size_t)(b * 4 + h) * 128 * 256;
    LAS unsigned char* kl = F.lds; LAS unsigned char* vl = F.lds + 65536;
    __syncthreads();
    { u32x4 gk[8], gv[8];
#pragma unroll
      for (int i = 0; i < 8; ++i) { gk[i] = *(const u32x4*)(km + (size_t)(i * 512 + tid_) * 8); gv[i] = *(const u32x4*)(vm + (size_t)(i * 512 + tid_) * 8); }
#pragma unroll
      for (int i = 0; i < 8; ++i) { const int id = i * 512 + tid_;
          *(LAS u32x4*)(kl + (id >> 4) * 256 + ((((id & 15) ^ ((id >> 4) & 15))) << 4)) = gk[i];
          *(LAS u32x4*)(vl + (id >> 5) * 512 + ((((id & 31) ^ ((id >> 5) & 15))) << 4)) = gv[i]; } }
    __syncthreads();
    int kb4[4];
#pragma unroll
    for (int ks = 0; ks < 4; ++ks) kb4[ks] = r * 256 + (((4 * ks + q) ^ r) << 4);
#pragma unroll 1
    for (int tile = 0; tile < 2; ++tile) {
        const int tok0 = b * T + chunk * 256 + w * 32 + tile * 16;
        const bf16* xq = WSP(bf16, WS_XQ) + (size_t)(tok0 + r) * 512 + h * 128 + 8 * q;
        bf16x8 qf[4];
#pragma unroll
        for (int ks = 0; ks < 4; ++ks) qf[ks] = ldfrag(xq + 32 * ks);
        f32x4 o[8]; float l = 0.f;
#pragma unroll
        for (int dt = 0; dt < 8; ++dt) o[dt] = (f32x4){0.f, 0.f, 0.f, 0.f};
#pragma unroll 2
        for (int kk = 0; kk < 8; ++kk) {
            f32x4 p[2];
#pragma unroll
            for (int a = 0; a < 2; ++a) { p[a] = (f32x4){0.f, 0.f, 0.f, 0.f};
#pragma unroll
                for (int ks = 0; ks < 4; ++ks) p[a] = MFMA16(as_frag(*(LAS const u32x4*)(kl + kb4[ks] + (2 * kk + a) * 4096)), qf[ks], p[a]);
#pragma unroll
                for (int i = 0; i < 4; ++i) { p[a][i] = __builtin_amdgcn_exp2f(p[a][i] - mb); l += p[a][i]; } }
            const bf16x8 pf = frag_pk(p[0], p[1]);
            const int v0 = r * 512 + (((4 * kk + (q >> 1)) ^ r) << 4) + 8 * (q & 1), v1 = r * 512 + (((4 * kk + 2 + (q >> 1)) ^ r) << 4) + 8 * (q & 1);
#pragma unroll
            for (int dt = 0; dt < 8; ++dt) { const u32x2 x0 = *(LAS const u32x2*)(vl + v0 + dt * 8192), x1 = *(LAS const u32x2*)(vl + v1 + dt * 8192);
                u32x4 wv; wv.x = x0.x; wv.y = x0.y; wv.z = x1.x; wv.w = x1.y; o[dt] = MFMA16(as_frag(wv), pf, o[dt]); }
        }
        l += __shfl_xor(l, 16); l += __shfl_xor(l, 32);
        const float inv = 1.f / l;
        bf16* ox = WSP(bf16, WS_OX) + (size_t)(tok0 + r) * 512 + h * 128 + 4 * q;
#pragma unroll
        for (int dt = 0; dt < 8; ++dt) { u32x2 wv; wv.x = pk2(o[dt][0] * inv, o[dt][1] * inv); wv.y = pk2(o[dt][2] * inv, o[dt][3] * inv); *(u32x2*)(ox + 16 * dt) = wv; }
    }
}
__device__ __forceinline__ void p3_xatt_sample(Frame& F, int task) {
    const int lane = LANE_, w = F.wave, tid_ = w * 64 + lane, b = task >> 2, h = task & 3, tok = NTOKP + b;
    LAS float* qs = (LAS float*)F.lds; LAS float* sc = qs + 128; LAS float* part = qs + 384;
    const float* cm = F.in[I_CMEM] + (size_t)b * 256 * 1024 + h * 128;
    __syncthreads();
    if (tid_ < 128) qs[tid_] = bf2f(WSP(bf16, WS_XQ)[(size_t)tok * 512 + h * 128 + tid_]);
    __syncthreads();
    {
        const int l8 = lane & 7, kq = lane >> 3;
#pragma unroll
        for (int ps = 0; ps < 4; ++ps) { const int key = 32 * w + 8 * ps + kq; const float* kr = cm + (size_t)key * 1024; float s = 0.f;
#pragma unroll
            for (int j = 0; j < 4; ++j) { const int d = (j * 8 + l8) * 4; const f32x4 kv = *(const f32x4*)(kr + d); const f32x4 qv = *(LAS const f32x4*)(qs + d);
                s += (qv[0] * kv[0] + qv[1] * kv[1]) + (qv[2] * kv[2] + qv[3] * kv[3]); }
            s += __shfl_xor(s, 1); s += __shfl_xor(s, 2); s += __shfl_xor(s, 4);
            if (l8 == 0) sc[key] = s; }
    }
    __syncthreads();
    if (w == 0) { float s[4]; float m = -INFINITY;
#pragma unroll
        for (int k = 0; k < 4; ++k) { s[k] = sc[lane + 64 * k]; m = fmaxf(m, s[k]); }
        m = wave_max(m); float l = 0.f;
#pragma unroll
        for (int k = 0; k < 4; ++k) { s[k] = __builtin_amdgcn_exp2f(s[k] - m); l += s[k]; }
        l = wave_sum(l); const float inv = 1.f / l;
#pragma unroll
        for (int k = 0; k < 4; ++k) sc[lane + 64 * k] = s[k] * inv; }
    __syncthreads();
    { float o0 = 0.f, o1 = 0.f; const float* vv = cm + 512 + (size_t)(32 * w) * 1024;
#pragma unroll 8
      for (int mm = 0; mm < 32; ++mm) { const float p = sc[32 * w + mm]; o0 += p * vv[(size_t)mm * 1024 + lane]; o1 += p * vv[(size_t)mm * 1024 + 64 + lane]; }
      part[w * 128 + lane] = o0; part[w * 128 + 64 + lane] = o1; }
    __syncthreads();
    if (tid_ < 128) { float o = 0.f;
#pragma unroll
        for (int w2 = 0; w2 < 8; ++w2) o += part[w2 * 128 + tid_];
        WSP(bf16, WS_OX)[(size_t)tok * 512 + h * 128 + tid_] = (bf16)f2bf(o); }
}

constexpr int NL_Q = 0;
constexpr int NL_U = 16384;
constexpr int NL_OS = 81920;
constexpr int NL_TB = 16384;
constexpr int NL_SEL = 147456;
constexpr int NL_BT = 147968;
constexpr int NL_LINV = 152096;
constexpr int NL_END = 152608;
static_assert(NL_END <= LDS_BYTES, "NSA LDS map");

__device__ __forceinline__ void nsa_tables(Frame& F) {
    LAS float* bt = (LAS float*)(F.lds + NL_BT);
    for (int i = TID_; i < 129 * 8; i += NTHR) bt[i] = F.in[I_RB][t5_bucket(i >> 3) * 8 + (i & 7)] * LOG2E;
    __syncthreads();
}
__device__ __forceinline__ float nsa_bound(Frame& F) {
    const float gq = absmax_arr(F.in[I_GNQ], 64, LANE_), gk = absmax_arr(F.in[I_GNK], 192, LANE_), bm = absmax_arr(F.in[I_RB], 256, LANE_);
    return (8.0f * gq * gk * 1.02f + bm) * LOG2E;
}
__device__ __forceinline__ unsigned fkey(float x) { const unsigned u = __float_as_uint(x); return (u & 0x80000000u) ? ~u : (u | 0x80000000u); }

__device__ __forceinline__ int tile_off16(int row, int c16) { return row * 128 + ((c16 ^ (row & 7)) << 4); }
struct TileAddr { int kb[2]; int vb[2][2]; };
__device__ __forceinline__ TileAddr tile_addr(int r, int q) { TileAddr a;
    for (int ks = 0; ks < 2; ++ks) a.kb[ks] = r * 128 + (((4 * ks + q) ^ (r & 7)) << 4);
    for (int s = 0; s < 2; ++s) for (int pc = 0; pc < 2; ++pc) a.vb[s][pc] = r * 128 + (((4 * s + 2 * pc + (q >> 1)) ^ (r & 7)) << 4) + 8 * (q & 1);
    return a; }
__device__ __forceinline__ bf16x8 tile_kfrag(LAS const unsigned char* kb, const TileAddr& ta, int kt, int ks) { return as_frag(*(LAS const u32x4*)(kb + ta.kb[ks] + kt * 2048)); }
__device__ __forceinline__ bf16x8 tile_vfrag(LAS const unsigned char* vb, const TileAddr& ta, int dt, int s) {
    const u32x2 a = *(LAS const u32x2*)(vb + ta.vb[s][0] + dt * 2048), b = *(LAS const u32x2*)(vb + ta.vb[s][1] + dt * 2048);
    u32x4 w; w.x = a.x; w.y = a.y; w.z = b.x; w.w = b.y; return as_frag(w); }

#define OPAQUE_V(x) asm volatile("" : "+v"(x))
__device__ __forceinline__ void p3_nsa_prompt(Frame& F, int n, float mb, int dbg) {
    int lane0 = LANE_; OPAQUE_V(lane0);
    const int lane = lane0, r = lane & 15, q = lane >> 4, w = F.wave;
    int combo, ti;
    if (F.G == 256) { const int xcd = F.bid & 7, u = (F.bid >> 3) * 2 + (xcd & 1), rnd = n >> 8; combo = xcd >> 1; ti = rnd == 0 ? u : rnd == 1 ? 127 - u : rnd == 2 ? 128 + u : 255 - u; }
    else { const int idx = n & 255; combo = n >> 8; ti = (combo & 1) ? 255 - idx : idx; }
    const int b = combo >> 1, kv = combo & 1, t0 = 32 * ti, bk = b * 2 + kv;
    LAS bf16* Qs = (LAS bf16*)(F.lds + NL_Q); LAS float* U = (LAS float*)(F.lds + NL_U) + w * 2048; LAS unsigned* selm = (LAS unsigned*)(F.lds + NL_SEL);
    LAS const float* bt = (LAS const float*)(F.lds + NL_BT); LAS float* linv = (LAS float*)(F.lds + NL_LINV) + w * 16;
    LAS unsigned char* stA = F.lds + NL_OS;
    LAS unsigned char* stC = F.lds + NL_U;
    LAS unsigned char* stB = F.lds + NL_TB + w * 16384;
    const int tid_ = w * 64 + lane, srow = tid_ >> 3, sc16 = tid_ & 7, soff = tile_off16(srow, sc16);
    const TileAddr ta = tile_addr(r, q);
    __syncthreads();
    { const int tk = TID_ >> 4, ch = TID_ & 15; const bf16* src = WSP(bf16, WS_QN) + (size_t)(b * T + t0 + tk) * 512 + kv * 256 + ch * 16;
      const u32x4 a0 = *(const u32x4*)src, a1 = *(const u32x4*)(src + 8);
      *(LAS u32x4*)(Qs + tk * 256 + ch * 16) = a0; *(LAS u32x4*)(Qs + tk * 256 + ch * 16 + 8) = a1;
      if (TID_ < 128) selm[TID_] = 0u; }
    __syncthreads();
    const int tw = t0 + 4 * w, tr = tw + (r >> 2), h = kv * 4 + (r & 3);
    bf16x8 qf[2];
#pragma unroll
    for (int ks = 0; ks < 2; ++ks) qf[ks] = as_frag(*(LAS const u32x4*)(Qs + (16 * w + r) * 64 + 32 * ks + 8 * q));
    int ncvb = (t0 + 31 - 31) / 16 + 1; ncvb = ncvb < 511 ? ncvb : 511;
    const int nst = (ncvb + 63) >> 6;
    const int tlast = tw + 3; int ncv = tlast >= 31 ? (tlast - 31) / 16 + 1 : 0; ncv = ncv < 511 ? ncv : 511;
    const int nstw = (ncv + 63) >> 6;
    f32x4 oc[4]; float lc = 0.f, carry = 0.f;
#pragma unroll
    for (int dt = 0; dt < 4; ++dt) oc[dt] = (f32x4){0.f, 0.f, 0.f, 0.f};
    {
        const bf16* kc = WSP(bf16, WS_KCMP) + (size_t)bk * 512 * 64 + srow * 64 + sc16 * 8; const bf16* vc = WSP(bf16, WS_VCMPT) + (size_t)bk * 64 * 512 + srow * 512 + sc16 * 8;
        const int nst2 = (nst + 1) >> 1;
        u32x4 rk0 = *(const u32x4*)kc, rv0 = *(const u32x4*)vc, rk1 = *(const u32x4*)(kc + 4096), rv1 = *(const u32x4*)(vc + 64);
#pragma unroll 1
        for (int s2 = 0; s2 < nst2; ++s2) {
            LAS unsigned char* bb = stA + (s2 & 1) * 32768;
            *(LAS u32x4*)(bb + soff) = rk0; *(LAS u32x4*)(bb + 8192 + soff) = rv0; *(LAS u32x4*)(bb + 16384 + soff) = rk1; *(LAS u32x4*)(bb + 24576 + soff) = rv1;
            __syncthreads();
            if (s2 + 1 < nst2) { rk0 = *(const u32x4*)(kc + (size_t)(2 * s2 + 2) * 4096); rv0 = *(const u32x4*)(vc + (2 * s2 + 2) * 64);
                                 rk1 = *(const u32x4*)(kc + (size_t)(2 * s2 + 3) * 4096); rv1 = *(const u32x4*)(vc + (2 * s2 + 3) * 64); }
#pragma unroll
            for (int sub = 0; sub < 2; ++sub) { const int st = 2 * s2 + sub; LAS unsigned char* kb = bb + sub * 16384; LAS unsigned char* vb = kb + 8192;
            if (st < nstw && !(dbg & 1)) {
                f32x4 p[4];
#pragma unroll
                for (int kt = 0; kt < 4; ++kt) { const int tile = 4 * st + kt; p[kt] = (f32x4){0.f, 0.f, 0.f, 0.f};
                    p[kt] = MFMA16(tile_kfrag(kb, ta, kt, 0), qf[0], p[kt]); p[kt] = MFMA16(tile_kfrag(kb, ta, kt, 1), qf[1], p[kt]);
                    float G = 0.f;
#pragma unroll
                    for (int i = 0; i < 4; ++i) { const int c = 16 * tile + 4 * q + i, rel = tr - (16 * c + 31); const bool ok = rel >= 0 && c < 511;
                        const int rc = rel < 0 ? 0 : (rel > 128 ? 128 : rel);
                        const float xv = p[kt][i] + bt[rc * 8 + h] - mb;
                        const float e = __builtin_amdgcn_exp2f(ok ? xv : -1e30f); p[kt][i] = e; G += e; }
                    const float send = (q == 3) ? carry : p[kt][3]; const float prev = __shfl(send, (lane + 48) & 63); carry = p[kt][3];
                    U[r * 128 + 4 * tile + q] = G + prev; lc += G; }
                const bf16x8 pf0 = frag_pk(p[0], p[1]), pf1 = frag_pk(p[2], p[3]);
#pragma unroll
                for (int dt = 0; dt < 4; ++dt) { oc[dt] = MFMA16(tile_vfrag(vb, ta, dt, 0), pf0, oc[dt]); oc[dt] = MFMA16(tile_vfrag(vb, ta, dt, 1), pf1, oc[dt]); }
            } }
        }
    }
    lc += __shfl_xor(lc, 16); lc += __shfl_xor(lc, 32);
    const float lcinv = lc > 0.f ? 1.f / lc : 0.f;
    if (q == 0) linv[r] = lcinv;
    asm volatile("s_waitcnt lgkmcnt(0)" ::: "memory");
    if (!(dbg & 8)) {
        const int tk = lane >> 4, jr = lane & 15, t = tw + tk, tblk = t >> 6, jlim = 16 * nstw;
        const float li0 = linv[4 * tk], li1 = linv[4 * tk + 1], li2 = linv[4 * tk + 2], li3 = linv[4 * tk + 3];
        unsigned key[8];
#pragma unroll
        for (int m = 0; m < 8; ++m) { const int j = jr + 16 * m; float v = 0.f;
            if (j < jlim) v = U[(4 * tk) * 128 + j] * li0 + U[(4 * tk + 1) * 128 + j] * li1 + U[(4 * tk + 2) * 128 + j] * li2 + U[(4 * tk + 3) * 128 + j] * li3;
            const bool forced = (j == 0) || (j == tblk) || (j == tblk - 1);
            const float sc = (j <= tblk) ? v + (forced ? 1e4f : 0.f) : -1e30f;
            key[m] = fkey(sc); }
        unsigned pre = 0u;
#pragma unroll 1
        for (int bit = 31; bit >= 0; --bit) { const unsigned cand = pre | (1u << bit); int cnt = 0;
#pragma unroll
            for (int m = 0; m < 8; ++m) cnt += key[m] >= cand ? 1 : 0;
            cnt += __shfl_xor(cnt, 1); cnt += __shfl_xor(cnt, 2); cnt += __shfl_xor(cnt, 4); cnt += __shfl_xor(cnt, 8);
            if (cnt >= 16) pre = cand; }
        int ngt = 0;
#pragma unroll
        for (int m = 0; m < 8; ++m) ngt += key[m] > pre ? 1 : 0;
        ngt += __shfl_xor(ngt, 1); ngt += __shfl_xor(ngt, 2); ngt += __shfl_xor(ngt, 4); ngt += __shfl_xor(ngt, 8);
        const int need = 16 - ngt; int run = 0; const unsigned kinv = fkey(-1e30f);
#pragma unroll
        for (int m = 0; m < 8; ++m) { const bool tie = key[m] == pre; const unsigned long long bal = __ballot(tie);
            const unsigned grp = (unsigned)(bal >> (16 * tk)) & 0xffffu; const int rank = __popc(grp & ((1u << jr) - 1u));
            const bool sel = (key[m] > pre || (tie && run + rank < need)) && key[m] > kinv;
            run += __popc(grp);
            if (sel) atomicOr((unsigned*)(selm + jr + 16 * m), 1u << (4 * w + tk)); }
    }
    __syncthreads();
    f32x4 ow[4]; float lw = 0.f;
#pragma unroll
    for (int dt = 0; dt < 4; ++dt) ow[dt] = (f32x4){0.f, 0.f, 0.f, 0.f};
    {
        int lc_ = lane0; OPAQUE_V(lc_); const int lane = lc_, r = lane & 15, q = lane >> 4, tr = tw + (r >> 2), h = kv * 4 + (r & 3); const TileAddr ta = tile_addr(r, q);
        const int tid_ = w * 64 + lane, srow = tid_ >> 3, sc16 = tid_ & 7, soff = tile_off16(srow, sc16);
        const int jlob = (t0 - 511 > 0 ? t0 - 511 : 0) >> 6, jhib = (t0 + 31) >> 6, nstc = jhib - jlob + 1;
        const int jlo = (tw - 511 > 0 ? tw - 511 : 0) >> 6, jhi = (tw + 3) >> 6;
        const bf16* kwin = WSP(bf16, WS_KWIN) + (size_t)bk * T * 64 + srow * 64 + sc16 * 8; const bf16* vwin = WSP(bf16, WS_VWINT) + (size_t)bk * 128 * 4096 + srow * 64 + sc16 * 8;
        const int nstc2 = (nstc + 1) >> 1;
        u32x4 rk0 = *(const u32x4*)(kwin + (size_t)jlob * 4096), rv0 = *(const u32x4*)(vwin + (size_t)jlob * 4096), rk1 = *(const u32x4*)(kwin + (size_t)(jlob + 1) * 4096), rv1 = *(const u32x4*)(vwin + (size_t)(jlob + 1) * 4096);
#pragma unroll 1
        for (int s2 = 0; s2 < nstc2; ++s2) { const int j0 = jlob + 2 * s2;
            LAS unsigned char* bb = stC + (s2 & 1) * 32768;
            *(LAS u32x4*)(bb + soff) = rk0; *(LAS u32x4*)(bb + 8192 + soff) = rv0; *(LAS u32x4*)(bb + 16384 + soff) = rk1; *(LAS u32x4*)(bb + 24576 + soff) = rv1;
            __syncthreads();
            if (s2 + 1 < nstc2) { rk0 = *(const u32x4*)(kwin + (size_t)(j0 + 2) * 4096); rv0 = *(const u32x4*)(vwin + (size_t)(j0 + 2) * 4096);
                                  rk1 = *(const u32x4*)(kwin + (size_t)(j0 + 3) * 4096); rv1 = *(const u32x4*)(vwin + (size_t)(j0 + 3) * 4096); }
#pragma unroll
            for (int sub = 0; sub < 2; ++sub) { const int j = j0 + sub; LAS unsigned char* kb = bb + sub * 16384; LAS unsigned char* vb = kb + 8192;
            if (j >= jlo && j <= jhi && !(dbg & 2)) {
                f32x4 p[4];
#pragma unroll
                for (int kt = 0; kt < 4; ++kt) { p[kt] = (f32x4){0.f, 0.f, 0.f, 0.f};
                    p[kt] = MFMA16(tile_kfrag(kb, ta, kt, 0), qf[0], p[kt]); p[kt] = MFMA16(tile_kfrag(kb, ta, kt, 1), qf[1], p[kt]);
#pragma unroll
                    for (int i = 0; i < 4; ++i) { const int rel = tr - (64 * j + 16 * kt + 4 * q + i); const bool ok = rel >= 0 && rel < 512;
                        const int rc = rel < 0 ? 0 : (rel > 128 ? 128 : rel);
                        const float xv = p[kt][i] + bt[rc * 8 + h] - mb;
                        const float e = __builtin_amdgcn_exp2f(ok ? xv : -1e30f); p[kt][i] = e; lw += e; } }
                const bf16x8 pf0 = frag_pk(p[0], p[1]), pf1 = frag_pk(p[2], p[3]);
#pragma unroll
                for (int dt = 0; dt < 4; ++dt) { ow[dt] = MFMA16(tile_vfrag(vb, ta, dt, 0), pf0, ow[dt]); ow[dt] = MFMA16(tile_vfrag(vb, ta, dt, 1), pf1, ow[dt]); }
            } }
        }
        lw += __shfl_xor(lw, 16); lw += __shfl_xor(lw, 32);
    }
    f32x4 ocw[4];
    { const float* gt = WSP(float, WS_GATES) + (size_t)(b * T + tr) * 24 + h * 3;
      const float g0 = gt[0] * lcinv, g2 = gt[2] * (lw > 0.f ? 1.f / lw : 0.f);
#pragma unroll
      for (int dt = 0; dt < 4; ++dt) ocw[dt] = oc[dt] * g0 + ow[dt] * g2; }
    __syncthreads();
    f32x4 osf[4]; float lsf = 0.f;
    {
        int lb_ = lane0; OPAQUE_V(lb_); const int lane = lb_, r = lane & 15, q = lane >> 4, h = kv * 4 + (r & 3); const TileAddr ta = tile_addr(r, q);
        const int half = w >> 2, jw = w & 3;
        f32x4 osa[4][4]; float lsa[4];
#pragma unroll
        for (int x = 0; x < 4; ++x) { lsa[x] = 0.f;
#pragma unroll
            for (int dt = 0; dt < 4; ++dt) osa[x][dt] = (f32x4){0.f, 0.f, 0.f, 0.f}; }
        const int jmax = (t0 + 31) >> 6;
        const int brow = lane >> 3, bc16 = lane & 7, boff = brow * 64 + bc16 * 8, bsoff = tile_off16(brow, bc16); const float bfar = bt[128 * 8 + h];
        const bf16* ksel = WSP(bf16, WS_KSEL) + (size_t)bk * T * 64 + boff; const bf16* vsel = WSP(bf16, WS_VSELT) + (size_t)bk * 128 * 4096 + boff;
        LAS const bf16* Qh = Qs + (64 * half + r) * 64 + 8 * q;
        u32x4 gk[8], gv[8];
        if (jw <= jmax) {
#pragma unroll
            for (int i = 0; i < 8; ++i) { gk[i] = *(const u32x4*)(ksel + (size_t)jw * 4096 + i * 512); gv[i] = *(const u32x4*)(vsel + (size_t)jw * 4096 + i * 512); } }
#pragma unroll 1
        for (int j = jw; j <= jmax; j += 4) {
            const unsigned msel = ((unsigned)__builtin_amdgcn_readfirstlane((int)selm[j]) >> (16 * half)) & 0xffffu;
            const bool act = msel != 0u && !(dbg & 4);
            asm volatile("s_waitcnt lgkmcnt(0)" ::: "memory");
#pragma unroll
            for (int i = 0; i < 8; ++i) { *(LAS u32x4*)(stB + bsoff + i * 1024) = gk[i]; *(LAS u32x4*)(stB + 8192 + bsoff + i * 1024) = gv[i]; }
            if (j + 4 <= jmax) {
#pragma unroll
                for (int i = 0; i < 8; ++i) { gk[i] = *(const u32x4*)(ksel + (size_t)(j + 4) * 4096 + i * 512); gv[i] = *(const u32x4*)(vsel + (size_t)(j + 4) * 4096 + i * 512); } }
            if (!act) continue;
            asm volatile("s_waitcnt lgkmcnt(0)" ::: "memory");
            const bool far = (t0 - (64 * j + 63)) >= 128;
#pragma unroll 1
            for (int x = 0; x < 4; ++x) {
                const unsigned nib = (msel >> (4 * x)) & 15u;
                if (nib) {
                    asm volatile("" ::: "memory");
                    const bool tokv = (nib >> (r >> 2)) & 1u; const int t = t0 + 16 * half + 4 * x + (r >> 2);
                    const bf16x8 qs0 = as_frag(*(LAS const u32x4*)(Qh + x * 1024)), qs1 = as_frag(*(LAS const u32x4*)(Qh + x * 1024 + 32));
                    f32x4 p[4]; float ls = 0.f;
#pragma unroll
                    for (int kt = 0; kt < 4; ++kt) { p[kt] = (f32x4){0.f, 0.f, 0.f, 0.f};
                        p[kt] = MFMA16(tile_kfrag(stB, ta, kt, 0), qs0, p[kt]); p[kt] = MFMA16(tile_kfrag(stB, ta, kt, 1), qs1, p[kt]); }
                    if (dbg & 32) { ls = p[0][0]; } else
                    if (far) {
                        const float cb_ = bfar - mb;
#pragma unroll
                        for (int kt = 0; kt < 4; ++kt)
#pragma unroll
                            for (int i = 0; i < 4; ++i) { const float e = __builtin_amdgcn_exp2f(tokv ? p[kt][i] + cb_ : -1e30f); p[kt][i] = e; ls += e; }
                    } else {
#pragma unroll
                        for (int kt = 0; kt < 4; ++kt)
#pragma unroll
                            for (int i = 0; i < 4; ++i) { const int rel = t - (64 * j + 16 * kt + 4 * q + i); const bool ok = tokv && rel >= 0;
                                const int rc = rel < 0 ? 0 : (rel > 128 ? 128 : rel);
                                const float xv = p[kt][i] + bt[rc * 8 + h] - mb;
                                const float e = __builtin_amdgcn_exp2f(ok ? xv : -1e30f); p[kt][i] = e; ls += e; }
                    }
                    lsa[0] += ls;
                    const bf16x8 pf0 = frag_pk(p[0], p[1]), pf1 = frag_pk(p[2], p[3]);
#pragma unroll
                    for (int dt = 0; dt < 4; ++dt) if (!(dbg & 64)) { osa[0][dt] = MFMA16(tile_vfrag(stB + 8192, ta, dt, 0), pf0, osa[0][dt]); osa[0][dt] = MFMA16(tile_vfrag(stB + 8192, ta, dt, 1), pf1, osa[0][dt]); }
                }
                { const float l0 = lsa[0]; lsa[0] = lsa[1]; lsa[1] = lsa[2]; lsa[2] = lsa[3]; lsa[3] = l0;
#pragma unroll
                  for (int dt = 0; dt < 4; ++dt) { const f32x4 o0 = osa[0][dt]; osa[0][dt] = osa[1][dt]; osa[1][dt] = osa[2][dt]; osa[2][dt] = osa[3][dt]; osa[3][dt] = o0; } }
            }
        }
#pragma unroll
        for (int dt = 0; dt < 4; ++dt) osf[dt] = (f32x4){0.f, 0.f, 0.f, 0.f};
#pragma unroll
        for (int x = 0; x <= 4; ++x) {
            __syncthreads();
            if (x > 0 && jw == x - 1) {
#pragma unroll
                for (int w2 = 0; w2 < 4; ++w2) { LAS const float* rp = (LAS const float*)(F.lds + NL_U + ((x - 1) & 1) * 32768) + (4 * half + w2) * 1024 + lane * 16;
#pragma unroll
                    for (int dt = 0; dt < 4; ++dt) osf[dt] += *(LAS const f32x4*)(rp + 4 * dt);
                    lsf += ((LAS const float*)(F.lds + NL_Q + ((x - 1) & 1) * 2048))[(4 * half + w2) * 64 + lane]; } }
            if (x < 4) { LAS float* Rb = (LAS float*)(F.lds + NL_U + (x & 1) * 32768); LAS float* RLb = (LAS float*)(F.lds + NL_Q + (x & 1) * 2048);
#pragma unroll
                for (int dt = 0; dt < 4; ++dt) *(LAS f32x4*)(Rb + w * 1024 + lane * 16 + 4 * dt) = osa[x][dt];
                RLb[w * 64 + lane] = lsa[x]; }
        }
        lsf += __shfl_xor(lsf, 16); lsf += __shfl_xor(lsf, 32);
    }
    {
        int lf_ = lane0; OPAQUE_V(lf_); const int r = lf_ & 15, q = lf_ >> 4, tr = tw + (r >> 2), h = kv * 4 + (r & 3);
        const int tok = b * T + tr; const float g1 = WSP(float, WS_GATES)[(size_t)tok * 24 + h * 3 + 1] * (lsf > 0.f ? 1.f / lsf : 0.f);
        bf16* on = WSP(bf16, WS_ONSA) + (size_t)tok * 512 + h * 64 + 4 * q;
#pragma unroll
        for (int dt = 0; dt < 4; ++dt) { const f32x4 o = ocw[dt] + osf[dt] * g1;
            u32x2 wv; wv.x = pk2(o[0], o[1]); wv.y = pk2(o[2], o[3]); *(u32x2*)(on + 16 * dt) = wv; }
    }
}

constexpr int SL_Q = 0;
constexpr int SL_S = 1024;
constexpr int SL_O = 17408;
// ... 23 lines not shown
    if (F.wave < 4) { LAS float* row = sc + F.wave * 1024; float m = -INFINITY;
        for (int n = LANE_; n < nkp; n += 64) m = fmaxf(m, row[n]);
        m = wave_max(m); float l = 0.f;
        for (int n = LANE_; n < nkp; n += 64) { const float e = __builtin_amdgcn_exp2f(row[n] - m); row[n] = e; l += e; }
        l = wave_sum(l); const float inv = 1.f / l;
        for (int n = LANE_; n < nkp; n += 64) row[n] *= inv; }
    __syncthreads();
    {
        const int d = LANE_; float o0 = 0.f, o1 = 0.f, o2 = 0.f, o3 = 0.f;
        for (int n0 = F.wave; n0 < nkp; n0 += 128) {
            float v[16];
#pragma unroll
            for (int u = 0; u < 16; ++u) { const int n = n0 + 8 * u; v[u] = n < nk ? vptr(n)[d] : 0.f; }
#pragma unroll
            for (int u = 0; u < 16; ++u) { const int n = n0 + 8 * u; if (n < nkp) { o0 += sc[n] * v[u]; o1 += sc[1024 + n] * v[u]; o2 += sc[2048 + n] * v[u]; o3 += sc[3072 + n] * v[u]; } }
        }
        part[(F.wave * 4 + 0) * 64 + d] = o0; part[(F.wave * 4 + 1) * 64 + d] = o1; part[(F.wave * 4 + 2) * 64 + d] = o2; part[(F.wave * 4 + 3) * 64 + d] = o3; }
    __syncthreads();
    if (TID_ < 256) { float a = 0.f;
#pragma unroll
        for (int w8 = 0; w8 < 8; ++w8) a += part[w8 * 256 + TID_];
        odst[TID_] = a; }
    __syncthreads();
}
__device__ __forceinline__ void p3_nsa_sample(Frame& F, int task, int part) {
    const int b = task >> 1, kv = task & 1, tok = NTOKP + b, bk = b * 2 + kv;
    LAS float* qs = (LAS float*)(F.lds + SL_Q); LAS float* sc = (LAS float*)(F.lds + SL_S); LAS float* ob = (LAS float*)(F.lds + SL_O);
    LAS float* imp = (LAS float*)(F.lds + SL_IMP); LAS int* sidx = (LAS int*)(F.lds + SL_IDX);
    __syncthreads();
    if (TID_ < 256) qs[TID_] = bf2f(WSP(bf16, WS_QN)[(size_t)tok * 512 + kv * 256 + TID_]);
    __syncthreads();
    const float* kcs = WSP(float, WS_KCMPS) + (size_t)bk * 512 * 64; const float* vcs = WSP(float, WS_VCMPS) + (size_t)bk * 512 * 64;
    const float* nkv = WSP(float, WS_NEWKV) + (size_t)b * 4 * 2 * 64 + kv * 64;
    const float* ckv = F.in[I_CKV]; const int* pt = (const int*)F.in[I_PT] + b * 64; const float* cwin = F.in[I_CWIN] + (size_t)b * 512 * 256;
    if (part == 0) {
    sample_segment(F, 511, kv, [&](int n) { return kcs + (size_t)n * 64; }, [&](int n) { return vcs + (size_t)n * 64; }, [&](int n) { return T - (16 * n + 31); }, ob);
    if (TID_ < 129) { const int j = TID_; float v = 0.f;
        for (int c = 4 * j - 1; c <= 4 * j + 3; ++c) if (c >= 0 && c < 511) v += (sc[c] + sc[1024 + c]) + (sc[2048 + c] + sc[3072 + c]);
        imp[j] = v; }
    __syncthreads();
    if (F.wave == 0) { const int lane = LANE_; unsigned key[3];
#pragma unroll
        for (int m = 0; m < 3; ++m) { const int j = lane + 64 * m; float s = -1e30f;
            if (j < 129) { const bool forced = (j == 0) || (j == 128) || (j == 127); s = imp[j] + (forced ? 1e4f : 0.f); }
            key[m] = (j < 129) ? fkey(s) : 0u; }
        unsigned pre = 0u;
#pragma unroll 1
        for (int bit = 31; bit >= 0; --bit) { const unsigned cand = pre | (1u << bit); int cnt = 0;
#pragma unroll
            for (int m = 0; m < 3; ++m) cnt += __popcll(__ballot(key[m] >= cand));
            if (cnt >= 16) pre = cand; }
        int ngt = 0;
#pragma unroll
        for (int m = 0; m < 3; ++m) ngt += __popcll(__ballot(key[m] > pre));
        int need = 16 - ngt, cnt = 0;
#pragma unroll
        for (int m = 0; m < 3; ++m) { const bool gt = key[m] > pre, tie = key[m] == pre; const unsigned long long tb = __ballot(tie);
            const int trank = __popcll(tb & ((1ull << lane) - 1ull)); const bool sel = gt || (tie && trank < need);
            need -= __popcll(tb); need = need < 0 ? 0 : need;
            const unsigned long long sb = __ballot(sel); const int pos = cnt + __popcll(sb & ((1ull << lane) - 1ull));
            if (sel && pos < 16) sidx[pos] = lane + 64 * m; cnt += __popcll(sb); } }
    __syncthreads();
    sample_segment(F, 1024, kv,
        [&](int n) -> const float* { const int pos = 64 * sidx[n >> 6] + (n & 63); if (pos > T) return nullptr; if (pos == T) return nkv;
                                     return ckv + (((size_t)pt[pos >> 7] * 128 + (pos & 127)) * 4 + 2) * 128 + kv * 64; },
        [&](int n) -> const float* { const int pos = 64 * sidx[n >> 6] + (n & 63); if (pos >= T) return nkv + 128;
                                     return ckv + (((size_t)pt[pos >> 7] * 128 + (pos & 127)) * 4 + 3) * 128 + kv * 64; },
        [&](int n) { return T - (64 * sidx[n >> 6] + (n & 63)); }, ob + 256);
    } else {
    sample_segment(F, 512, kv,
        [&](int n) -> const float* { return n < 511 ? cwin + (size_t)(n + 1) * 256 + kv * 64 : nkv + 256; },
        [&](int n) -> const float* { return n < 511 ? cwin + (size_t)(n + 1) * 256 + 128 + kv * 64 : nkv + 384; },
        [&](int n) { return 511 - n; }, ob + 512);
    }
    if (TID_ < 256) { const int g = TID_ >> 6, d = TID_ & 63, h = kv * 4 + g; const float* gt = WSP(float, WS_GATES) + (size_t)tok * 24 + h * 3;
        const float v = part == 0 ? gt[0] * ob[TID_] + gt[1] * ob[256 + TID_] : gt[2] * ob[512 + TID_];
        atomicAdd(WSP(float, WS_ONS) + (size_t)b * 512 + h * 64 + d, v); }
}

template <bool A_F32>
__device__ __forceinline__ void skinny_mma(f32x4 (&acc)[2], float (&ssq)[2], const void* A, int lda, const bf16* Bt, int K, int n0, int k0, int nks, int r, int q) {
    acc[0] = (f32x4){0.f, 0.f, 0.f, 0.f}; acc[1] = acc[0]; ssq[0] = 0.f; ssq[1] = 0.f;
#pragma unroll 4
    for (int ks = 0; ks < nks; ++ks) { const int k = k0 + 32 * ks + 8 * q;
        const bf16x8 a = ldfrag(Bt + (size_t)(n0 + r) * K + k);
#pragma unroll
        for (int mt = 0; mt < 2; ++mt) { bf16x8 bfr;
            if (A_F32) { const float* p = (const float*)A + (size_t)(16 * mt + r) * lda + k; const f32x4 x0 = *(const f32x4*)p, x1 = *(const f32x4*)(p + 4);
                ssq[mt] += (x0[0] * x0[0] + x0[1] * x0[1]) + (x0[2] * x0[2] + x0[3] * x0[3]) + (x1[0] * x1[0] + x1[1] * x1[1]) + (x1[2] * x1[2] + x1[3] * x1[3]); bfr = frag_pk(x0, x1); }
            else bfr = ldfrag((const bf16*)A + (size_t)(16 * mt + r) * lda + k);
            acc[mt] = MFMA16(a, bfr, acc[mt]); } }
}
__device__ __forceinline__ void s5_merge(Frame& F, int t) {
    const int lane = LANE_, r = lane & 15, q = lane >> 4, br = t >> 7, nt = (t >> 1) & 63, kc = t & 1;
    const bf16* A = (br == 0 ? WSP(bf16, WS_ONSA) : br == 1 ? WSP(bf16, WS_OGLA) : WSP(bf16, WS_OX)) + (size_t)NTOKP * 512;
    const bf16* Bt = br == 0 ? WSP(bf16, WS_WTNSA) : br == 1 ? WSP(bf16, WS_WTGLA) : WSP(bf16, WS_WTX);
    f32x4 acc[2]; float ssq[2];
    if (br == 0) skinny_mma<true>(acc, ssq, WSP(float, WS_ONS), 512, Bt, 512, 16 * nt, 256 * kc, 8, r, q);
    else skinny_mma<false>(acc, ssq, A, 512, Bt, 512, 16 * nt, 256 * kc, 8, r, q);
    float* ms = WSP(float, WS_MS); const bf16* gate = WSP(bf16, WS_PROJ) + (size_t)NTOKP * DINP + C_MG + br * 1024;
#pragma unroll
    for (int mt = 0; mt < 2; ++mt) { const int m = 16 * mt + r; const u32x2 g = *(const u32x2*)(gate + (size_t)m * DINP + 16 * nt + 4 * q);
        float* d = ms + (size_t)m * 1024 + 16 * nt + 4 * q;
        atomicAdd(d + 0, acc[mt][0] * sigmoidf_(bflo(g.x))); atomicAdd(d + 1, acc[mt][1] * sigmoidf_(bfhi(g.x)));
        atomicAdd(d + 2, acc[mt][2] * sigmoidf_(bflo(g.y))); atomicAdd(d + 3, acc[mt][3] * sigmoidf_(bfhi(g.y))); }
}
__device__ __forceinline__ void s6_wo(Frame& F, int t) {
    const int lane = LANE_, r = lane & 15, q = lane >> 4, nt = t >> 2, kc = t & 3;
    f32x4 acc[2]; float ssq[2]; skinny_mma<true>(acc, ssq, WSP(float, WS_MS), 1024, WSP(bf16, WS_WTO), 1024, 16 * nt, 256 * kc, 8, r, q);
    float* x1s = WSP(float, WS_X1S);
#pragma unroll
    for (int mt = 0; mt < 2; ++mt) { float* d = x1s + (size_t)(16 * mt + r) * 1024 + 16 * nt + 4 * q;
#pragma unroll
        for (int i = 0; i < 4; ++i) atomicAdd(d + i, acc[mt][i]); }
}
__device__ __forceinline__ void s7_up(Frame& F, int t) {
    const int lane = LANE_, r = lane & 15, q = lane >> 4, c0 = 16 * t + 4 * q;
    f32x4 au[2], ag[2]; float ssq[2], ssq2[2];
    skinny_mma<true>(au, ssq, WSP(float, WS_X1S), 1024, WSP(bf16, WS_WTUP), 1024, upmap(16 * t), 0, 32, r, q);
    skinny_mma<true>(ag, ssq2, WSP(float, WS_X1S), 1024, WSP(bf16, WS_WTUP), 1024, upmap(DFF + 16 * t), 0, 32, r, q);
    const float* cw = F.in[I_CONVW]; const float* cb = F.in[I_CONVB]; const float* sconv = F.in[I_SCONV];
    const f32x4 w0 = *(const f32x4*)(cw + c0), w1 = *(const f32x4*)(cw + DFF + c0), w2 = *(const f32x4*)(cw + 2 * DFF + c0), bb = *(const f32x4*)(cb + c0);
#pragma unroll
    for (int mt = 0; mt < 2; ++mt) { const int sb = 16 * mt + r; float s = ssq[mt]; s += __shfl_xor(s, 16); s += __shfl_xor(s, 32); const float rs = rsqrtf(s * (1.f / 1024.f) + EPS);
        const f32x4 g2 = ag[mt] * rs, uu = au[mt] * rs;
        const f32x4 g0 = *(const f32x4*)(sconv + ((size_t)sb * 2 + 0) * DFF + c0), g1 = *(const f32x4*)(sconv + ((size_t)sb * 2 + 1) * DFF + c0);
        float* o = F.out + O_CONVS + (size_t)sb * 2 * DFF + c0; *(f32x4*)o = g1; *(f32x4*)(o + DFF) = g2;
        float a[4];
#pragma unroll
        for (int i = 0; i < 4; ++i) a[i] = gelu_tanh(bb[i] + w0[i] * g0[i] + w1[i] * g1[i] + w2[i] * g2[i]) * uu[i];
        u32x2 w; w.x = pk2(a[0], a[1]); w.y = pk2(a[2], a[3]);
        *(u32x2*)(WSP(bf16, WS_ACT) + (size_t)(NTOKP + sb) * DFF + c0) = w; }
}
__device__ __forceinline__ void s9_down(Frame& F, int t) {
    const int lane = LANE_, r = lane & 15, q = lane >> 4, nt = t / 11, kc = t % 11;
    f32x4 acc[2]; float ssq[2]; skinny_mma<false>(acc, ssq, WSP(bf16, WS_ACT) + (size_t)NTOKP * DFF, DFF, WSP(bf16, WS_WTDOWN), DFF, 16 * nt, 256 * kc, 8, r, q);
    float* ys = F.out + O_YS;
#pragma unroll
    for (int mt = 0; mt < 2; ++mt) { float* d = ys + (size_t)(16 * mt + r) * 1024 + 16 * nt + 4 * q;
#pragma unroll
        for (int i = 0; i < 4; ++i) atomicAdd(d + i, acc[mt][i]); }
}

constexpr int N_PHASES = 9;
__global__ void __launch_bounds__(NTHR, 2) mega_fwd(Args args) {
    extern __shared__ __attribute__((aligned(16))) unsigned char lds_raw[];
    cg::grid_group grid = cg::this_grid();
    Frame F;
    F.lds = (LAS unsigned char*)lds_raw;
    F.wave = __builtin_amdgcn_readfirstlane((int)(threadIdx.x >> 6));
    F.G = gridDim.x; F.bid = blockIdx.x; F.gw = F.bid * NWAVES + F.wave; F.NGW = F.G * NWAVES;
    F.in = args.in; F.out = args.out; F.ws = args.ws;
    const int lo = args.ph_lo, hi = args.ph_hi, sub = args.sub;
    volatile LAS unsigned* xst = (volatile LAS unsigned*)(F.lds + 152640);
    if (threadIdx.x < 2) xst[threadIdx.x] = 0u;
    __syncthreads();
    XcdBarrier xbar; xbar.bar = (unsigned*)(args.ws + WS_CTL); xbar.x = 0; xbar.st = xst;
    if (lo == 0 && hi == N_PHASES) xbar = xcd_barrier_post((unsigned*)(args.ws + WS_CTL), xst);
#define SUB(i) ((sub >> (i)) & 1)
#ifndef PROBE_REP
#define PROBE_REP -1
#endif
#define IN(k) (lo <= (k) && (k) < hi)
#define REP(k) for (int rep_ = 0; rep_ < ((k) == PROBE_REP ? 2 : 1); ++rep_)
#define SEAM(k) do { if (IN(k) && IN((k) + 1)) { xcd_barrier(xbar); } { unsigned char* w_ = F.ws; asm volatile("" : "+s"(w_)); F.ws = w_; float* o_ = F.out; asm volatile("" : "+s"(o_)); F.out = o_; } } while (0)
    typedef pg8::StaticOrder SO;
    if (lo < 0) grid.sync();
    int p2_gla_sample_task = -1;
    constexpr int KSPLIT = 9;

    REP(0) if (IN(0)) { p0_prologue(F); }
    SEAM(0);
    if (IN(1)) {
        { pg8::Gemm g{WSP(bf16, WS_XN), WSP(bf16, WS_WTIN), MPAD, DINP, 1024}; SO S; S.init(MPAD, DINP, F.G, F.bid);
          pg8::EpiStore E{WSP(bf16, WS_PROJ), DINP, nullptr};
          pg8::gemm_phase<pg8::EpiStore, SO, true, true>(F.lds, g, S, E, F.wave); }
        __syncthreads();
        { pg8::Gemm g{WSP(bf16, WS_MN), WSP(bf16, WS_WTMEM), 512, 1024, 1024}; SO S; S.init(512, 1024, F.G, F.G - 1 - F.bid);
          pg8::EpiStore E{WSP(bf16, WS_MEMPROJ), 1024, nullptr};
          pg8::gemm_phase<pg8::EpiStore, SO, true, true>(F.lds, g, S, E, F.wave); }
    }
    SEAM(1);
    if (IN(2)) {
        if (F.G == 256) {
            const int bid = F.bid;
            { const bool cblk = bid < 136; const int pidx = cblk ? -1 : ((bid - 136) << 3) + F.wave;
                if (SUB(0)) { const int tok0 = 8 * F.gw; VtAcc va; TokRaw raw = p2_token_load(F, tok0), nxt;
#define P2_TOK8(J) nxt = p2_token_load(F, tok0 + ((J) < 7 ? (J) + 1 : 7)); p2_token<J>(F, tok0 + (J), raw, va); raw = nxt;
                    P2_TOK8(0) P2_TOK8(1) P2_TOK8(2) P2_TOK8(3) P2_TOK8(4) P2_TOK8(5) P2_TOK8(6) P2_TOK8(7)
#undef P2_TOK8
                    if (!cblk && pidx >= 512 && pidx < 512 + SB) { const int tok = NTOKP + pidx - 512; p2_token<-1>(F, tok, p2_token_load(F, tok), va); }
                    if (!cblk && pidx < 512) p2_memrow(F, pidx); }
                if (!cblk && SUB(3) && pidx >= 832) p2_gla_sample_task = pidx - 832; }
            if (SUB(1) && bid < CMP_TASKS_S + CMP_TASKS_P) p2_compress(F, bid);
            if (SUB(2) && bid >= 136) { for (int bc = bid - 136; bc < 256; bc += 120) { __syncthreads(); p2_gla_chunk(F, bc); } }
            __syncthreads();
            if (p2_gla_sample_task >= 0) p2_gla_sample(F, p2_gla_sample_task);
        } else {
            if (SUB(0)) { VtAcc va; for (int tok = F.gw; tok < NTOK; tok += F.NGW) p2_token<-1>(F, tok, p2_token_load(F, tok), va);
            for (int row = F.gw; row < 512; row += F.NGW) p2_memrow(F, row); }
            if (SUB(1)) for (int t = F.bid; t < CMP_TASKS_S + CMP_TASKS_P; t += F.G) p2_compress(F, t);
            if (SUB(2)) for (int bc = F.bid; bc < 256; bc += F.G) { __syncthreads(); p2_gla_chunk(F, bc); }
            __syncthreads();
            if (SUB(3)) for (int t = F.gw; t < SB * 4; t += F.NGW) p2_gla_sample(F, t);
        }
    }
    SEAM(2);
    REP(3) if (IN(3)) {
        nsa_tables(F);
        const float mb = nsa_bound(F);
        if (SUB(4)) for (int n = F.bid; n < 1024; n += F.G) p3_nsa_prompt(F, n, mb, (sub >> 8) & 255);
        __syncthreads();
        if (SUB(7)) for (int t = F.gw; t < 1024; t += F.NGW) p3_gla_scan(F, t);
    }
    SEAM(3);
    if (IN(4)) {
        nsa_tables(F);
        if (!SUB(5)) {} else if (F.G == 256) { if (F.bid >= 192) p3_nsa_sample(F, 255 - F.bid, 0); else if (F.bid >= 128) p3_nsa_sample(F, 191 - F.bid, 1); }
        else for (int t = F.bid; t < SB * 4; t += F.G) p3_nsa_sample(F, t >> 1, t & 1);
        __syncthreads();
        { const float gq = absmax_arr(F.in[I_GXQ], 128, LANE_), gk = absmax_arr(F.in[I_GXK], 128, LANE_);
          const float mbx = 11.313708498984761f * gq * gk * 1.02f * LOG2E;
          if (SUB(6)) for (int t = F.bid; t < 256; t += F.G) p3_xatt(F, t, mbx); }
        __syncthreads();
        if (!SUB(0)) {} else if (F.G == 256) { if (F.bid >= 64 && F.bid < 192) p3_xatt_sample(F, F.bid - 64); } else for (int t = F.bid; t < SB * 4; t += F.G) p3_xatt_sample(F, t);
        __syncthreads();
        if (!SUB(1)) {} else if (F.G == 256) {
            if (F.bid < 128) { for (int k = 0; k < 3; ++k) p4_gla_out(F, k * 1024 + F.gw); }
            else if (F.bid < 192) { const int wi = ((F.bid - 128) << 3) + F.wave; for (int k = 0; k < 2; ++k) p4_gla_out(F, 3072 + k * 512 + wi); }
        } else for (int t = F.gw; t < 4096; t += F.NGW) p4_gla_out(F, t);
    }
    SEAM(4);
    if (IN(5)) {
        const bf16* gate = WSP(bf16, WS_PROJ) + C_MG;
        for (int t = F.gw; t < 384; t += F.NGW) s5_merge(F, t);
        static_assert(WS_OGLA - WS_ONSA == (size_t)MPAD * 512 * 2 && WS_OX - WS_OGLA == (size_t)MPAD * 512 * 2 && WS_WTGLA - WS_WTNSA == (size_t)1024 * 512 * 2 && WS_WTX - WS_WTGLA == (size_t)1024 * 512 * 2 && MPAD == 65 * 256, "branch operands contiguous");
        { pg8::Gemm g{WSP(bf16, WS_ONSA), WSP(bf16, WS_WTNSA), 3 * MPAD, 3 * 1024, 512}; pg8::MergeOrder S; S.init(F.G, F.bid);
          pg8::EpiMergeAll E{gate, DINP, WSP(bf16, WS_MERGED), 1024};
          pg8::gemm_phase<pg8::EpiMergeAll, pg8::MergeOrder, true, true>(F.lds, g, S, E, F.wave); }
    }
    SEAM(5);
    if (IN(6)) {
        for (int t = F.gw; t < 256; t += F.NGW) s6_wo(F, t);
        pg8::Gemm g{WSP(bf16, WS_MERGED), WSP(bf16, WS_WTO), NTOKP, 1024, 1024}; SO S; S.init(NTOKP, 1024, F.G, F.bid);
        pg8::EpiWo E{F.in[I_XP], F.in[I_XS], WSP(bf16, WS_X1B), WSP(float, WS_SSQ)};
        pg8::gemm_phase<pg8::EpiWo, SO, true, true>(F.lds, g, S, E, F.wave);
    }
    SEAM(6);
    if (IN(7)) {
        { const float* x1s = WSP(float, WS_X1S); float* ys = F.out + O_YS; for (int i = F.bid * NTHR + TID_; i < SB * 1024; i += F.G * NTHR) ys[i] = x1s[i]; }
        for (int t = F.gw; t < 176; t += F.NGW) s7_up(F, t);
        pg8::Gemm g{WSP(bf16, WS_X1B), WSP(bf16, WS_WTUP), 65 * 256, DUP, 1024, 254}; SO S; S.init(65 * 256, DUP, F.G, F.bid);
        pg8::EpiUpConv E{WSP(bf16, WS_ACT), WSP(float, WS_SSQ), F.in[I_CONVW], F.in[I_CONVB], F.out + O_CONVP, (LAS pg8::u32x4*)(F.lds + RING_BYTES)};
        pg8::gemm_phase<pg8::EpiUpConv, SO, true, true>(F.lds, g, S, E, F.wave);
    }
    SEAM(7);
    if (IN(8)) {
        for (int t = F.gw; t < 704; t += F.NGW) s9_down(F, t);
        pg8::Gemm g{WSP(bf16, WS_ACT), WSP(bf16, WS_WTDOWN), NTOKP, 1024, DFF}; SO S; S.init(NTOKP, 1024, F.G, F.bid);
        pg8::EpiDown E{WSP(bf16, WS_X1B), F.out + O_Y};
        pg8::gemm_phase<pg8::EpiDown, SO, true, true>(F.lds, g, S, E, F.wave);
    }
#undef IN
#undef SEAM
}

extern "C" void kernel_launch(void* const* d_in, const int* in_sizes, int n_in, void* d_out, int out_size, void* d_ws, size_t ws_size, hipStream_t stream) {
    static int grid = 0;
    if (grid == 0) {
        if (n_in != N_IN || (size_t)out_size != O_END || ws_size < WS_END) {
            fprintf(stderr, "kernel_launch: built for %d inputs, %zu outputs, >= %zu bytes of workspace; got %d, %d, %zu\n", (int)N_IN, (size_t)O_END, (size_t)WS_END, n_in, out_size, ws_size); grid = -1; return; }
        int dev = 0, cus = 0, per_cu = 0;
        if (hipGetDevice(&dev) != hipSuccess || hipDeviceGetAttribute(&cus, hipDeviceAttributeMultiprocessorCount, dev) != hipSuccess) { grid = -1; return; }
        if (hipFuncSetAttribute((const void*)mega_fwd, hipFuncAttributeMaxDynamicSharedMemorySize, LDS_BYTES) != hipSuccess) { fprintf(stderr, "kernel_launch: hipFuncSetAttribute failed\n"); grid = -1; return; }
        if (hipOccupancyMaxActiveBlocksPerMultiprocessor(&per_cu, (const void*)mega_fwd, NTHR, LDS_BYTES) != hipSuccess || per_cu < 1) { fprintf(stderr, "kernel_launch: occupancy query gave %d\n", per_cu); per_cu = 1; }
        (void)hipGetLastError();
        grid = cus * (per_cu < 1 ? 1 : 1);
    }
    if (grid < 0) return;
    Args a{};
    for (int i = 0; i < N_IN; ++i) a.in[i] = (const float*)d_in[i];
    a.out = (float*)d_out; a.ws = (unsigned char*)d_ws;
#if MK_N_LAUNCHES == 1
    a.ph_lo = 0; a.ph_hi = N_PHASES; a.sub = 0xff;
    (void)hipMemsetAsync((unsigned char*)d_ws + WS_CTL, 0, CTL_BYTES, stream);
    void* kargs[] = {&a};
    hipError_t e = hipLaunchCooperativeKernel((const void*)mega_fwd, dim3(grid), dim3(NTHR), kargs, LDS_BYTES, stream);
    if (e != hipSuccess) fprintf(stderr, "kernel_launch: cooperative launch failed: %s (grid %d)\n", hipGetErrorString(e), grid);
#ifdef PROBE_EXTRA
    a.ph_lo = PROBE_EXTRA; a.ph_hi = PROBE_EXTRA + 1;
#ifdef PROBE_SUB
    a.sub = PROBE_SUB;
#endif
    hipLaunchKernelGGL(mega_fwd, dim3(grid), dim3(NTHR), LDS_BYTES, stream, a);
#endif
#else
    a.sub = 0xff;
    for (int p = 0; p < N_PHASES; ++p) { a.ph_lo = p; a.ph_hi = p + 1; hipLaunchKernelGGL(mega_fwd, dim3(grid), dim3(NTHR), LDS_BYTES, stream, a); }
#endif
}
```

Baseline: 1.652 ms.

## Retune megakernel: global address space, nontemporal IO, pipelined transposes, rebalanced phase work

```diff
diff --git a/kernel.hip b/kernel.hip
--- a/kernel.hip
+++ b/kernel.hip
@@ -37,7 +37,7 @@
 __device__ __forceinline__ unsigned cvt_pk_bf16(float lo, float hi) { unsigned r; asm volatile("v_cvt_pk_bf16_f32 %0, %1, %2" : "=v"(r) : "v"(lo), "v"(hi)); return r; }
 __device__ __forceinline__ float bflo(unsigned w) { return __uint_as_float(w << 16); }
 __device__ __forceinline__ float bfhi(unsigned w) { return __uint_as_float(w & 0xffff0000u); }
-__device__ __forceinline__ float sigm(float x) { return 1.0f / (1.0f + __expf(-x)); }
+__device__ __forceinline__ float sigm(float x) { return __builtin_amdgcn_rcpf(1.0f + __expf(-x)); }
 struct EpiStore {
     static constexpr bool PERM = true, AFTER_DRAIN = false;
     bf16_t* O; int ldc; const float* ssq;
@@ -60,20 +60,31 @@
     __device__ __forceinline__ void operator()(const f32x4 (&acc)[2][2][4][2], const Unit& u, int wr, int wc, int fr, int fq) const {
         const int row0 = u.pm * BM + wr * 64 + fr, col0 = u.pn * BM + wc * 32 + 8 * fq;
 #pragma unroll
-        for (int ai = 0; ai < 2; ++ai)
-#pragma unroll
-            for (int m = 0; m < 4; ++m) { const int row = row0 + ai * HALF + m * 16; bf16_t* rowp = O + (size_t)row * ldc + col0; const bf16_t* gp = gate + (size_t)row * ldg + col0;
+        for (int ai = 0; ai < 2; ++ai) {
+            u32x4 g[4][2], o[4][2];
+#pragma unroll
+            for (int m = 0; m < 4; ++m)
+#pragma unroll
+                for (int bj = 0; bj < 2; ++bj) g[m][bj] = __builtin_nontemporal_load((const u32x4*)(gate + (size_t)(row0 + ai * HALF + m * 16) * ldg + col0 + bj * HALF));
+            if (ACCUM) {
+#pragma unroll
+                for (int m = 0; m < 4; ++m)
+#pragma unroll
+                    for (int bj = 0; bj < 2; ++bj) o[m][bj] = *(const u32x4*)(O + (size_t)(row0 + ai * HALF + m * 16) * ldc + col0 + bj * HALF); }
+#pragma unroll
+            for (int m = 0; m < 4; ++m) { const int row = row0 + ai * HALF + m * 16; bf16_t* rowp = O + (size_t)row * ldc + col0;
 #pragma unroll
                 for (int bj = 0; bj < 2; ++bj) {
-                    const u32x4 g = *(const u32x4*)(gp + bj * HALF);
+                    const u32x4 gg = g[m][bj];
                     f32x4 v0 = acc[ai][bj][m][0], v1 = acc[ai][bj][m][1];
-                    v0[0] *= sigm(bflo(g.x)); v0[1] *= sigm(bfhi(g.x)); v0[2] *= sigm(bflo(g.y)); v0[3] *= sigm(bfhi(g.y));
-                    v1[0] *= sigm(bflo(g.z)); v1[1] *= sigm(bfhi(g.z)); v1[2] *= sigm(bflo(g.w)); v1[3] *= sigm(bfhi(g.w));
-                    if (ACCUM) { const u32x4 o = *(const u32x4*)(rowp + bj * HALF);
-                        v0[0] += bflo(o.x); v0[1] += bfhi(o.x); v0[2] += bflo(o.y); v0[3] += bfhi(o.y);
-                        v1[0] += bflo(o.z); v1[1] += bfhi(o.z); v1[2] += bflo(o.w); v1[3] += bfhi(o.w); }
+                    v0[0] *= sigm(bflo(gg.x)); v0[1] *= sigm(bfhi(gg.x)); v0[2] *= sigm(bflo(gg.y)); v0[3] *= sigm(bfhi(gg.y));
+                    v1[0] *= sigm(bflo(gg.z)); v1[1] *= sigm(bfhi(gg.z)); v1[2] *= sigm(bflo(gg.w)); v1[3] *= sigm(bfhi(gg.w));
+                    if (ACCUM) { const u32x4 oo = o[m][bj];
+                        v0[0] += bflo(oo.x); v0[1] += bfhi(oo.x); v0[2] += bflo(oo.y); v0[3] += bfhi(oo.y);
+                        v1[0] += bflo(oo.z); v1[1] += bfhi(oo.z); v1[2] += bflo(oo.w); v1[3] += bfhi(oo.w); }
                     u32x4 w; w.x = cvt_pk_bf16(v0[0], v0[1]); w.y = cvt_pk_bf16(v0[2], v0[3]); w.z = cvt_pk_bf16(v1[0], v1[1]); w.w = cvt_pk_bf16(v1[2], v1[3]);
                     *(u32x4*)(rowp + bj * HALF) = w; } }
+        }
     }
 };
 struct MergeOrder {
@@ -106,7 +117,7 @@
 #pragma unroll
                 for (int bj = 0; bj < 2; ++bj) { const int col = col0 + bj * HALF;
                     f32x4 x0 = (f32x4){0.f, 0.f, 0.f, 0.f}, x1 = x0;
-                    if (xr) { x0 = *(const f32x4*)(xr + col); x1 = *(const f32x4*)(xr + col + 4); }
+                    if (xr) { x0 = __builtin_nontemporal_load((const f32x4*)(xr + col)); x1 = __builtin_nontemporal_load((const f32x4*)(xr + col + 4)); }
                     const f32x4 v0 = acc[ai][bj][m][0] + x0, v1 = acc[ai][bj][m][1] + x1;
                     u32x4 w; w.x = cvt_pk_bf16(v0[0], v0[1]); w.y = cvt_pk_bf16(v0[2], v0[3]); w.z = cvt_pk_bf16(v1[0], v1[1]); w.w = cvt_pk_bf16(v1[2], v1[3]);
                     *(u32x4*)(X1B + (size_t)row * 1024 + col) = w;
@@ -127,11 +138,11 @@
 #pragma unroll
                 for (int bj = 0; bj < 2; ++bj) { const int col = col0 + bj * HALF; const u32x4 x = *(const u32x4*)(X1B + (size_t)row * 1024 + col);
                     const f32x4 x0 = (f32x4){bflo(x.x), bfhi(x.x), bflo(x.y), bfhi(x.y)}, x1 = (f32x4){bflo(x.z), bfhi(x.z), bflo(x.w), bfhi(x.w)};
-                    *(f32x4*)(yp + (size_t)row * 1024 + col) = acc[ai][bj][m][0] + x0; *(f32x4*)(yp + (size_t)row * 1024 + col + 4) = acc[ai][bj][m][1] + x1; } }
+                    __builtin_nontemporal_store(acc[ai][bj][m][0] + x0, (f32x4*)(yp + (size_t)row * 1024 + col)); __builtin_nontemporal_store(acc[ai][bj][m][1] + x1, (f32x4*)(yp + (size_t)row * 1024 + col + 4)); } }
     }
 };
 
-__device__ __forceinline__ float gelu_tanh_e(float x) { const float u = 0.7978845608028654f * (x + 0.044715f * x * x * x); const float ex = __expf(2.0f * u); return 0.5f * x * (2.0f - 2.0f / (ex + 1.0f)); }
+__device__ __forceinline__ float gelu_tanh_e(float x) { const float u = 0.7978845608028654f * (x + 0.044715f * x * x * x); const float ex = __expf(2.0f * u); return x * (1.0f - __builtin_amdgcn_rcpf(ex + 1.0f)); }
 typedef unsigned u32x2_e __attribute__((ext_vector_type(2)));
 struct EpiUpConv {
     static constexpr bool PERM = true, AFTER_DRAIN = false;
@@ -377,7 +388,10 @@
 constexpr size_t WS_END = al_(WS_CTL + CTL_BYTES);
 constexpr int RING_BYTES = 131072, LDS_BYTES = 155648;
 
-struct Args { const float* in[N_IN]; float* out; unsigned char* ws; int ph_lo, ph_hi, sub, pad; };
+#define GAS __attribute__((address_space(1)))
+struct Args { GAS const float* in[N_IN]; GAS float* out; GAS unsigned char* ws; int ph_lo, ph_hi, sub, pad; };
+struct ArgsHost { const float* in[N_IN]; float* out; unsigned char* ws; int ph_lo, ph_hi, sub, pad; };
+static_assert(sizeof(Args) == sizeof(ArgsHost), "argument block layout");
 
 __device__ __forceinline__ unsigned f2bf(float f) { unsigned u = __float_as_uint(f); return (u + 0x7fffu + ((u >> 16) & 1u)) >> 16; }
 __device__ __forceinline__ unsigned pk2(float lo, float hi) { return pg8::cvt_pk_bf16(lo, hi); }
@@ -392,8 +406,8 @@
 __device__ __forceinline__ bf16x8 ldfrag2(const bf16* p0, const bf16* p1) { const u32x2 a = *(const u32x2*)p0, b = *(const u32x2*)p1; u32x4 w; w.x = a.x; w.y = a.y; w.z = b.x; w.w = b.y; return as_frag(w); }
 __device__ __forceinline__ bf16x8 ldfrag_f32(const float* p) { const f32x4 a = *(const f32x4*)p, b = *(const f32x4*)(p + 4); return frag_pk(a, b); }
 #define MFMA16(a, b, c) __builtin_amdgcn_mfma_f32_16x16x32_bf16((a), (b), (c), 0, 0, 0)
-__device__ __forceinline__ float sigmoidf_(float x) { return 1.0f / (1.0f + __expf(-x)); }
-__device__ __forceinline__ float gelu_tanh(float x) { const float u = 0.7978845608028654f * (x + 0.044715f * x * x * x); const float e = __expf(2.0f * u); return 0.5f * x * (2.0f - 2.0f / (e + 1.0f)); }
+__device__ __forceinline__ float sigmoidf_(float x) { return __builtin_amdgcn_rcpf(1.0f + __expf(-x)); }
+__device__ __forceinline__ float gelu_tanh(float x) { const float u = 0.7978845608028654f * (x + 0.044715f * x * x * x); const float e = __expf(2.0f * u); return x * (1.0f - __builtin_amdgcn_rcpf(e + 1.0f)); }
 __device__ __forceinline__ float wave_sum(float v) {
 #pragma unroll
     for (int o = 1; o < 64; o <<= 1) v += __shfl_xor(v, o);
@@ -483,76 +497,101 @@
 struct Frame {
     LAS unsigned char* lds;
     int wave, G, bid, gw, NGW;
-    const float* const* in; float* out; unsigned char* ws;
+    GAS const float* const* in; GAS float* out; GAS unsigned char* ws;
 };
-#define WSP(T_, off) ((T_*)(F.ws + (off)))
+#define WSP(T_, off) ((T_*)(GAS T_*)(F.ws + (off)))
+#define FIN(i) ((const float*)F.in[i])
+#define FOUT ((float*)F.out)
 __device__ __forceinline__ int lane_id_() { unsigned z = 0u; asm volatile("" : "+v"(z)); return (int)__builtin_amdgcn_mbcnt_hi(~0u, __builtin_amdgcn_mbcnt_lo(~0u, z)); }
 #define LANE_ lane_id_()
 #define TID_ (F.wave * 64 + lane_id_())
 
 __device__ __host__ __forceinline__ int upmap(int n) { return n < 2816 ? (n >> 7) * 256 + (n & 127) : ((n - 2816) >> 7) * 256 + 128 + ((n - 2816) & 127); }
-template <bool UPMAP = false>
-__device__ __forceinline__ void transpose_item(const float* W, int K, int N, bf16* WT, const float* kscale, LAS float* scr, int item, int nblk, int lane) {
-    const int kb = item / nblk, nb = item % nblk, k0 = 64 * kb, n0 = 32 * nb, n0d = UPMAP ? upmap(n0) : n0;
-#pragma unroll
-    for (int i = 0; i < 8; ++i) { const int kk = 8 * i + (lane >> 3); const int n = n0 + 4 * (lane & 7);
-        f32x4 v = n < N ? *(const f32x4*)(W + (size_t)(k0 + kk) * N + n) : (f32x4){0.f, 0.f, 0.f, 0.f}; if (kscale) v = v * kscale[k0 + kk];
-        LAS float* d = scr + kk * 33 + 4 * (lane & 7); d[0] = v[0]; d[1] = v[1]; d[2] = v[2]; d[3] = v[3]; }
+struct TrItem { const float* W; bf16* WT; const float* kscale; int K, N, k0, n0, n0d; };
+__device__ __forceinline__ TrItem tr_desc(Frame& F, int it) {
+    constexpr int IT_IN = 16 * 208, IT_MEM = 16 * 32, IT_BR = 8 * 32, IT_O = 16 * 32, IT_UP = 16 * 176, IT_DOWN = 44 * 32, IT_W1 = 32 * 2, IT_W2 = 1 * 2;
+    TrItem d; d.kscale = nullptr; int r = it, nblk = 32; bool up = false;
+    if (r < IT_UP) { d.W = FIN(I_WUP); d.K = 1024; d.N = DUP; d.WT = WSP(bf16, WS_WTUP); d.kscale = FIN(I_GFFN); nblk = 176; up = true; }
+    else if ((r -= IT_UP) < IT_IN) { d.W = FIN(I_WIN); d.K = 1024; d.N = DIN; d.WT = WSP(bf16, WS_WTIN); nblk = 208; }
+    else if ((r -= IT_IN) < IT_DOWN) { d.W = FIN(I_WDOWN); d.K = DFF; d.N = 1024; d.WT = WSP(bf16, WS_WTDOWN); }
+    else if ((r -= IT_DOWN) < IT_MEM) { d.W = FIN(I_WMEM); d.K = 1024; d.N = 1024; d.WT = WSP(bf16, WS_WTMEM); }
+    else if ((r -= IT_MEM) < IT_O) { d.W = FIN(I_WO); d.K = 1024; d.N = 1024; d.WT = WSP(bf16, WS_WTO); }
+    else if ((r -= IT_O) < IT_BR) { d.W = FIN(I_WNSA); d.K = 512; d.N = 1024; d.WT = WSP(bf16, WS_WTNSA); }
+    else if ((r -= IT_BR) < IT_BR) { d.W = FIN(I_WGLA); d.K = 512; d.N = 1024; d.WT = WSP(bf16, WS_WTGLA); }
+    else if ((r -= IT_BR) < IT_BR) { d.W = FIN(I_WX); d.K = 512; d.N = 1024; d.WT = WSP(bf16, WS_WTX); }
+    else if ((r -= IT_BR) < IT_W1) { d.W = FIN(I_CKW1); d.K = 2048; d.N = 64; d.WT = WSP(bf16, WS_W1T); nblk = 2; }
+    else if ((r -= IT_W1) < IT_W1) { d.W = FIN(I_CVW1); d.K = 2048; d.N = 64; d.WT = WSP(bf16, WS_W1T) + 64 * 2048; nblk = 2; }
+    else if ((r -= IT_W1) < IT_W2) { d.W = FIN(I_CKW2); d.K = 64; d.N = 64; d.WT = WSP(bf16, WS_W2T); nblk = 2; }
+    else { r -= IT_W2; d.W = FIN(I_CVW2); d.K = 64; d.N = 64; d.WT = WSP(bf16, WS_W2T) + 64 * 64; nblk = 2; }
+    const int kb = r / nblk, nb = r % nblk; d.k0 = 64 * kb; d.n0 = 32 * nb; d.n0d = up ? upmap(d.n0) : d.n0; return d; }
+struct TrRegs { f32x4 v[8]; float ks[8]; };
+__device__ __forceinline__ void tr_load(const TrItem& d, TrRegs& t, int lane) {
+#pragma unroll
+    for (int i = 0; i < 8; ++i) { const int kk = 8 * i + (lane >> 3); const int n = d.n0 + 4 * (lane & 7);
+        t.v[i] = n < d.N ? __builtin_nontemporal_load((const f32x4*)(d.W + (size_t)(d.k0 + kk) * d.N + n)) : (f32x4){0.f, 0.f, 0.f, 0.f}; t.ks[i] = d.kscale ? d.kscale[d.k0 + kk] : 1.f; } }
+__device__ __forceinline__ void tr_store(const TrItem& d, const TrRegs& t, LAS float* scr, int lane) {
+#pragma unroll
+    for (int i = 0; i < 8; ++i) { const int kk = 8 * i + (lane >> 3); const f32x4 v = t.v[i] * t.ks[i];
+        LAS float* p = scr + kk * 33 + 4 * (lane & 7); p[0] = v[0]; p[1] = v[1]; p[2] = v[2]; p[3] = v[3]; }
     asm volatile("s_waitcnt lgkmcnt(0)" ::: "memory");
     const int c = lane & 7;
 #pragma unroll
     for (int j = 0; j < 4; ++j) { const int n = (lane >> 3) + 8 * j; const LAS float* s = scr + (8 * c) * 33 + n;
         u32x4 o; o.x = pk2(s[0 * 33], s[1 * 33]); o.y = pk2(s[2 * 33], s[3 * 33]); o.z = pk2(s[4 * 33], s[5 * 33]); o.w = pk2(s[6 * 33], s[7 * 33]);
-        *(u32x4*)(WT + (size_t)(n0d + n) * K + k0 + 8 * c) = o; }
+        *(u32x4*)(d.WT + (size_t)(d.n0d + n) * d.K + d.k0 + 8 * c) = o; }
     asm volatile("s_waitcnt lgkmcnt(0)" ::: "memory");
 }
-__device__ __forceinline__ void rms_row_to_bf16(const float* xrow, const float* g, bf16* orow, int lane) {
-    unsigned long long* o8 = (unsigned long long*)orow + lane;
-    if (!xrow) {
-#pragma unroll
-        for (int j = 0; j < 4; ++j) o8[64 * j] = 0ull;
-        return; }
-    const f32x4* xr = (const f32x4*)xrow + lane; const f32x4* gr = (const f32x4*)g + lane;
-    f32x4 v[4]; float s = 0.f;
-#pragma unroll
-    for (int j = 0; j < 4; ++j) { v[j] = xr[64 * j]; s += (v[j].x * v[j].x + v[j].y * v[j].y) + (v[j].z * v[j].z + v[j].w * v[j].w); }
-    const float rs = rsqrtf(wave_sum(s) * (1.f / 1024.f) + EPS);
-#pragma unroll
-    for (int j = 0; j < 4; ++j) { const f32x4 gg = gr[64 * j]; const f32x4 y = v[j] * rs * gg;
-        o8[64 * j] = (unsigned long long)pk2(y.x, y.y) | ((unsigned long long)pk2(y.z, y.w) << 32); }
-}
+template <int SET>
+__device__ __forceinline__ void tr_items(Frame& F, LAS float* scr, int wv, int nwv) {
+    constexpr int IT_IN = 16 * 208, IT_MEM = 16 * 32, IT_BR = 8 * 32, IT_O = 16 * 32, IT_UP = 16 * 176, IT_DOWN = 44 * 32, IT_W1 = 32 * 2, IT_W2 = 1 * 2;
+    constexpr int NITEMS = IT_IN + IT_MEM + 3 * IT_BR + IT_O + IT_UP + IT_DOWN + 2 * IT_W1 + 2 * IT_W2;
+    constexpr int N = SET == 0 ? NITEMS - IT_UP - IT_DOWN : (SET == 1 ? IT_UP + IT_DOWN : NITEMS);
+#define TR_ID(k) (SET == 0 ? ((k) < IT_IN ? IT_UP + (k) : IT_UP + IT_DOWN + (k)) : (SET == 1 ? ((k) < IT_UP ? (k) : IT_IN + (k)) : (k)))
+    const int ipw = (N + nwv - 1) / nwv, it0 = wv * ipw, it1 = min(N, (wv + 1) * ipw);
+    if (it0 < it1) { TrItem dc = tr_desc(F, TR_ID(it0)); TrRegs tc; tr_load(dc, tc, LANE_);
+#pragma unroll 1
+        for (int it = it0; it < it1; ++it) { TrItem dn = dc; TrRegs tn = tc; const bool more = it + 1 < it1;
+            if (more) { dn = tr_desc(F, TR_ID(it + 1)); tr_load(dn, tn, LANE_); }
+            tr_store(dc, tc, scr, LANE_); dc = dn; tc = tn; } }
+#undef TR_ID
+}
+struct RowSrc { const float* x; const float* g; bf16* o; };
+__device__ __forceinline__ RowSrc row_src(Frame& F, int m) { RowSrc s;
+    if (m < MPAD) { s.x = m < NTOKP ? FIN(I_XP) + (size_t)m * 1024 : (m < NTOK ? FIN(I_XS) + (size_t)(m - NTOKP) * 1024 : nullptr); s.g = FIN(I_GMIX); s.o = WSP(bf16, WS_XN) + (size_t)m * 1024; }
+    else { const int mm = m - MPAD; s.x = FIN(I_MEMP) + (size_t)mm * 1024; s.g = FIN(I_GMEM); s.o = WSP(bf16, WS_MN) + (size_t)mm * 1024; }
+    return s; }
+struct RowRegs { f32x4 v[4]; };
+__device__ __forceinline__ void row_load(const RowSrc& s, RowRegs& r, int lane) {
+#pragma unroll
+    for (int j = 0; j < 4; ++j) r.v[j] = s.x ? __builtin_nontemporal_load((const f32x4*)s.x + lane + 64 * j) : (f32x4){0.f, 0.f, 0.f, 0.f}; }
+__device__ __forceinline__ void row_finish(const RowSrc& s, const RowRegs& r, int lane) {
+    unsigned long long* o8 = (unsigned long long*)s.o + lane; const f32x4* gr = (const f32x4*)s.g + lane; float ss = 0.f;
+#pragma unroll
+    for (int j = 0; j < 4; ++j) ss += (r.v[j].x * r.v[j].x + r.v[j].y * r.v[j].y) + (r.v[j].z * r.v[j].z + r.v[j].w * r.v[j].w);
+    const float rs = rsqrtf(wave_sum(ss) * (1.f / 1024.f) + EPS);
+#pragma unroll
+    for (int j = 0; j < 4; ++j) { const f32x4 gg = gr[64 * j]; const f32x4 y = r.v[j] * rs * gg;
+        o8[64 * j] = (unsigned long long)pk2(y.x, y.y) | ((unsigned long long)pk2(y.z, y.w) << 32); } }
 __device__ __forceinline__ void p0_prologue(Frame& F) {
     LAS float* scr = (LAS float*)(F.lds + F.wave * 16384);
     const int gw = F.gw, NGW = F.NGW;
-    constexpr int IT_IN = 16 * 208, IT_MEM = 16 * 32, IT_BR = 8 * 32, IT_O = 16 * 32, IT_UP = 16 * 176, IT_DOWN = 44 * 32, IT_W1 = 32 * 2, IT_W2 = 1 * 2;
-    constexpr int NITEMS = IT_IN + IT_MEM + 3 * IT_BR + IT_O + IT_UP + IT_DOWN + 2 * IT_W1 + 2 * IT_W2;
-    const int ipw = (NITEMS + NGW - 1) / NGW;
-    for (int it = gw * ipw; it < NITEMS && it < (gw + 1) * ipw; ++it) {
-        int r = it;
-        if (r < IT_UP) { transpose_item<true>(F.in[I_WUP], 1024, DUP, WSP(bf16, WS_WTUP), F.in[I_GFFN], scr, r, 176, LANE_); continue; } r -= IT_UP;
-        if (r < IT_IN) { transpose_item(F.in[I_WIN], 1024, DIN, WSP(bf16, WS_WTIN), nullptr, scr, r, 208, LANE_); continue; } r -= IT_IN;
-        if (r < IT_DOWN) { transpose_item(F.in[I_WDOWN], DFF, 1024, WSP(bf16, WS_WTDOWN), nullptr, scr, r, 32, LANE_); continue; } r -= IT_DOWN;
-        if (r < IT_MEM) { transpose_item(F.in[I_WMEM], 1024, 1024, WSP(bf16, WS_WTMEM), nullptr, scr, r, 32, LANE_); continue; } r -= IT_MEM;
-        if (r < IT_O) { transpose_item(F.in[I_WO], 1024, 1024, WSP(bf16, WS_WTO), nullptr, scr, r, 32, LANE_); continue; } r -= IT_O;
-        if (r < IT_BR) { transpose_item(F.in[I_WNSA], 512, 1024, WSP(bf16, WS_WTNSA), nullptr, scr, r, 32, LANE_); continue; } r -= IT_BR;
-        if (r < IT_BR) { transpose_item(F.in[I_WGLA], 512, 1024, WSP(bf16, WS_WTGLA), nullptr, scr, r, 32, LANE_); continue; } r -= IT_BR;
-        if (r < IT_BR) { transpose_item(F.in[I_WX], 512, 1024, WSP(bf16, WS_WTX), nullptr, scr, r, 32, LANE_); continue; } r -= IT_BR;
-        if (r < IT_W1) { transpose_item(F.in[I_CKW1], 2048, 64, WSP(bf16, WS_W1T), nullptr, scr, r, 2, LANE_); continue; } r -= IT_W1;
-        if (r < IT_W1) { transpose_item(F.in[I_CVW1], 2048, 64, WSP(bf16, WS_W1T) + 64 * 2048, nullptr, scr, r, 2, LANE_); continue; } r -= IT_W1;
-        if (r < IT_W2) { transpose_item(F.in[I_CKW2], 64, 64, WSP(bf16, WS_W2T), nullptr, scr, r, 2, LANE_); continue; } r -= IT_W2;
-        transpose_item(F.in[I_CVW2], 64, 64, WSP(bf16, WS_W2T) + 64 * 64, nullptr, scr, r, 2, LANE_);
-    }
-    for (int m = gw; m < MPAD + 512; m += NGW) {
-        if (m < MPAD) { const float* xr = m < NTOKP ? F.in[I_XP] + (size_t)m * 1024 : (m < NTOK ? F.in[I_XS] + (size_t)(m - NTOKP) * 1024 : nullptr);
-            rms_row_to_bf16(xr, F.in[I_GMIX], WSP(bf16, WS_XN) + (size_t)m * 1024, LANE_); }
-        else { const int mm = m - MPAD; rms_row_to_bf16(F.in[I_MEMP] + (size_t)mm * 1024, F.in[I_GMEM], WSP(bf16, WS_MN) + (size_t)mm * 1024, LANE_); }
-    }
+    if (F.G == 256) tr_items<0>(F, scr, gw, NGW); else tr_items<2>(F, scr, gw, NGW);
+    if (gw < MPAD + 512) { RowSrc sc = row_src(F, gw); RowRegs rc; row_load(sc, rc, LANE_);
+#pragma unroll 1
+        for (int m = gw; m < MPAD + 512; m += NGW) { RowSrc sn = sc; RowRegs rn = rc; if (m + NGW < MPAD + 512) { sn = row_src(F, m + NGW); row_load(sn, rn, LANE_); }
+            row_finish(sc, rc, LANE_); sc = sn; rc = rn; } }
     { float* ssq = WSP(float, WS_SSQ); for (int i = F.bid * NTHR + TID_; i < MPAD; i += F.G * NTHR) ssq[i] = 0.f; }
-    { float* ms = WSP(float, WS_MS); float* x1s = WSP(float, WS_X1S); const float* xs = F.in[I_XS];
+    { float* ms = WSP(float, WS_MS); float* x1s = WSP(float, WS_X1S); const float* xs = FIN(I_XS);
       for (int i = F.bid * NTHR + TID_; i < SB * 1024; i += F.G * NTHR) { ms[i] = 0.f; x1s[i] = xs[i]; }
       float* ons = WSP(float, WS_ONS); for (int i = F.bid * NTHR + TID_; i < SB * 512; i += F.G * NTHR) ons[i] = 0.f; }
-    { const f32x4* src = (const f32x4*)F.in[I_CWIN]; f32x4* dst = (f32x4*)(F.out + O_WINS);
-      for (int i = F.bid * NTHR + TID_; i < SB * 511 * 64; i += F.G * NTHR) { const int b = i / (511 * 64), r = i % (511 * 64); dst[(size_t)b * 512 * 64 + r] = src[(size_t)b * 512 * 64 + 64 + r]; } }
+}
+__device__ __forceinline__ void win_copy(Frame& F, int part, int nparts) {
+    const f32x4* src = (const f32x4*)FIN(I_CWIN); f32x4* dst = (f32x4*)(FOUT + O_WINS); constexpr int NW = SB * 511 * 64; const int st = nparts * NTHR;
+    for (int i = part * NTHR + TID_; i < NW; i += 4 * st) { f32x4 v[4]; size_t o[4];
+#pragma unroll
+        for (int u = 0; u < 4; ++u) { const int ii = min(i + u * st, NW - 1); const int b = ii / (511 * 64), r = ii % (511 * 64); o[u] = (size_t)b * 512 * 64 + r; v[u] = __builtin_nontemporal_load(src + o[u] + 64); }
+#pragma unroll
+        for (int u = 0; u < 4; ++u) if (i + u * st < NW) __builtin_nontemporal_store(v[u], dst + o[u]); }
 }
 
 struct TokRaw { u32x4 q, kva, kvb, xq; unsigned short g; };
@@ -561,8 +600,14 @@
     r.q = *(const u32x4*)(pr + C_Q + 8 * lane); r.kva = *(const u32x4*)(pr + C_KV + 8 * lane); r.kvb = *(const u32x4*)(pr + C_KV + 512 + 8 * lane);
     r.xq = *(const u32x4*)(pr + C_XQ + 8 * lane); r.g = pr[C_G + (lane < 24 ? lane : 0)]; return r; }
 struct VtAcc { unsigned s[8][4]; unsigned w[8][4]; };
+struct TokG { float q[8], k1[8], k2[8], xq[8]; };
+__device__ __forceinline__ TokG p2_token_gains(Frame& F) { const int lane = LANE_; TokG g;
+    const float* a = FIN(I_GNQ) + 8 * (lane & 7); const float* k = FIN(I_GNK) + 8 * (lane & 7); const float* x = FIN(I_GXQ) + 8 * (lane & 15);
+#pragma unroll
+    for (int i = 0; i < 8; ++i) { g.q[i] = a[i]; g.k1[i] = k[64 + i]; g.k2[i] = k[128 + i]; g.xq[i] = x[i]; }
+    return g; }
 template <int J>
-__device__ __forceinline__ void p2_token(Frame& F, int tok, const TokRaw& raw, VtAcc& va) {
+__device__ __forceinline__ void p2_token(Frame& F, int tok, const TokRaw& raw, VtAcc& va, const TokG& tg) {
     const int lane = LANE_;
     const bool prompt = tok < NTOKP; const int b = tok >> 13, t = tok & (T - 1), sb = tok - NTOKP;
     float f[8];
@@ -570,20 +615,20 @@
 #pragma unroll
       for (int i = 0; i < 8; ++i) ss += f[i] * f[i];
       ss += __shfl_xor(ss, 1); ss += __shfl_xor(ss, 2); ss += __shfl_xor(ss, 4);
-      const float rs = rsqrtf(ss * (1.f / 64.f) + EPS) * QSCALE; const float* g = F.in[I_GNQ] + 8 * (lane & 7);
-#pragma unroll
-      for (int i = 0; i < 8; ++i) f[i] *= rs * g[i];
+      const float rs = rsqrtf(ss * (1.f / 64.f) + EPS) * QSCALE;
+#pragma unroll
+      for (int i = 0; i < 8; ++i) f[i] *= rs * tg.q[i];
       *(u32x4*)(WSP(bf16, WS_QN) + (size_t)tok * 512 + 8 * lane) = pack8(f); }
     { unpack8(raw.kva, f); float ss = 0.f;
 #pragma unroll
       for (int i = 0; i < 8; ++i) ss += f[i] * f[i];
       ss += __shfl_xor(ss, 1); ss += __shfl_xor(ss, 2); ss += __shfl_xor(ss, 4);
       const int grp = lane >> 3, slot = grp >> 1, kv = grp & 1, d0 = 8 * (lane & 7);
-      if (slot == 2) { const float rs = rsqrtf(ss * (1.f / 64.f) + EPS); const float* g = F.in[I_GNK] + 64 + d0;
-#pragma unroll
-          for (int i = 0; i < 8; ++i) f[i] *= rs * g[i]; }
-      float* orow = prompt ? F.out + O_KVP + (size_t)tok * 512 + 8 * lane : F.out + O_KVS + (size_t)sb * 512 + 8 * lane;
-      *(f32x4*)orow = (f32x4){f[0], f[1], f[2], f[3]}; *(f32x4*)(orow + 4) = (f32x4){f[4], f[5], f[6], f[7]};
+      if (slot == 2) { const float rs = rsqrtf(ss * (1.f / 64.f) + EPS);
+#pragma unroll
+          for (int i = 0; i < 8; ++i) f[i] *= rs * tg.k1[i]; }
+      float* orow = prompt ? FOUT + O_KVP + (size_t)tok * 512 + 8 * lane : FOUT + O_KVS + (size_t)sb * 512 + 8 * lane;
+      __builtin_nontemporal_store((f32x4){f[0], f[1], f[2], f[3]}, (f32x4*)orow); __builtin_nontemporal_store((f32x4){f[4], f[5], f[6], f[7]}, (f32x4*)(orow + 4));
       if (prompt) {
           if (slot == 2) *(u32x4*)(WSP(bf16, WS_KSEL) + ((size_t)(b * 2 + kv) * T + t) * 64 + d0) = pack8(f);
           if (J < 0) { if (slot == 3) { bf16* vt = WSP(bf16, WS_VSELT) + (((size_t)(b * 2 + kv) * 128 + (t >> 6)) * 64 + d0) * 64 + (t & 63);
@@ -605,9 +650,9 @@
       ss += __shfl_xor(ss, 1); ss += __shfl_xor(ss, 2); ss += __shfl_xor(ss, 4);
       const int grp = lane >> 3, slot = 4 + (grp >> 1), kv = grp & 1, d0 = 8 * (lane & 7);
       if (lane < 32) {
-          if (slot == 4) { const float rs = rsqrtf(ss * (1.f / 64.f) + EPS); const float* g = F.in[I_GNK] + 128 + d0;
-#pragma unroll
-              for (int i = 0; i < 8; ++i) f[i] *= rs * g[i]; }
+          if (slot == 4) { const float rs = rsqrtf(ss * (1.f / 64.f) + EPS);
+#pragma unroll
+              for (int i = 0; i < 8; ++i) f[i] *= rs * tg.k2[i]; }
           if (prompt) {
               if (slot == 4) *(u32x4*)(WSP(bf16, WS_KWIN) + ((size_t)(b * 2 + kv) * T + t) * 64 + d0) = pack8(f);
               else if (J < 0) { bf16* vt = WSP(bf16, WS_VWINT) + (((size_t)(b * 2 + kv) * 128 + (t >> 6)) * 64 + d0) * 64 + (t & 63);
@@ -619,13 +664,13 @@
                   if (J == 7) { bf16* vt = WSP(bf16, WS_VWINT) + (((size_t)(b * 2 + kv) * 128 + (t >> 6)) * 64 + d0) * 64 + ((t & 63) - 7);
 #pragma unroll
                       for (int i = 0; i < 8; ++i) *(u32x4*)(vt + i * 64) = (u32x4){va.w[i][0], va.w[i][1], va.w[i][2], va.w[i][3]}; } }
-              if (t >= T - 512) { float* orow = F.out + O_WINP + ((size_t)b * 512 + (t - (T - 512))) * 256 + 8 * lane;
+              if (t >= T - 512) { float* orow = FOUT + O_WINP + ((size_t)b * 512 + (t - (T - 512))) * 256 + 8 * lane;
                   *(f32x4*)orow = (f32x4){f[0], f[1], f[2], f[3]}; *(f32x4*)(orow + 4) = (f32x4){f[4], f[5], f[6], f[7]}; }
           } else {
               float* nk = WSP(float, WS_NEWKV) + ((size_t)(sb * 4 + (slot - 2)) * 2 + kv) * 64 + d0;
 #pragma unroll
               for (int i = 0; i < 8; ++i) nk[i] = f[i];
-              float* orow = F.out + O_WINS + ((size_t)sb * 512 + 511) * 256 + 8 * lane;
+              float* orow = FOUT + O_WINS + ((size_t)sb * 512 + 511) * 256 + 8 * lane;
               *(f32x4*)orow = (f32x4){f[0], f[1], f[2], f[3]}; *(f32x4*)(orow + 4) = (f32x4){f[4], f[5], f[6], f[7]};
           }
       }
@@ -635,9 +680,9 @@
 #pragma unroll
       for (int i = 0; i < 8; ++i) ss += f[i] * f[i];
       ss += __shfl_xor(ss, 1); ss += __shfl_xor(ss, 2); ss += __shfl_xor(ss, 4); ss += __shfl_xor(ss, 8);
-      const float rs = rsqrtf(ss * (1.f / 128.f) + EPS) * XSCALE; const float* g = F.in[I_GXQ] + 8 * (lane & 15);
-#pragma unroll
-      for (int i = 0; i < 8; ++i) f[i] *= rs * g[i];
+      const float rs = rsqrtf(ss * (1.f / 128.f) + EPS) * XSCALE;
+#pragma unroll
+      for (int i = 0; i < 8; ++i) f[i] *= rs * tg.xq[i];
       *(u32x4*)(WSP(bf16, WS_XQ) + (size_t)tok * 512 + 8 * lane) = pack8(f); }
 }
 __device__ __forceinline__ void p2_memrow(Frame& F, int row) {
@@ -647,14 +692,14 @@
 #pragma unroll
       for (int i = 0; i < 8; ++i) ss += f[i] * f[i];
       ss += __shfl_xor(ss, 1); ss += __shfl_xor(ss, 2); ss += __shfl_xor(ss, 4); ss += __shfl_xor(ss, 8);
-      const float rs = rsqrtf(ss * (1.f / 128.f) + EPS); const float* g = F.in[I_GXK] + d0;
+      const float rs = rsqrtf(ss * (1.f / 128.f) + EPS); const float* g = FIN(I_GXK) + d0;
 #pragma unroll
       for (int i = 0; i < 8; ++i) f[i] *= rs * g[i];
-      float* orow = F.out + O_MEMP + ((size_t)row * 2 + 0) * 512 + 8 * lane;
+      float* orow = FOUT + O_MEMP + ((size_t)row * 2 + 0) * 512 + 8 * lane;
       *(f32x4*)orow = (f32x4){f[0], f[1], f[2], f[3]}; *(f32x4*)(orow + 4) = (f32x4){f[4], f[5], f[6], f[7]};
       *(u32x4*)(WSP(bf16, WS_KMEM) + ((size_t)(b * 4 + head) * 256 + m) * 128 + d0) = pack8(f); }
     { unpack8(*(const u32x4*)(pr + 512 + 8 * lane), f);
-      float* orow = F.out + O_MEMP + ((size_t)row * 2 + 1) * 512 + 8 * lane;
+      float* orow = FOUT + O_MEMP + ((size_t)row * 2 + 1) * 512 + 8 * lane;
       *(f32x4*)orow = (f32x4){f[0], f[1], f[2], f[3]}; *(f32x4*)(orow + 4) = (f32x4){f[4], f[5], f[6], f[7]};
       bf16* vt = WSP(bf16, WS_VMEMT) + ((size_t)(b * 4 + head) * 128 + d0) * 256 + m;
 #pragma unroll
@@ -669,8 +714,8 @@
     const int b = x >> 2, iq = x & 3, kv = (w >> 1) & 1, slot = w & 1, i0 = 128 * iq + 64 * (w >> 2);
     const bf16* W1t = WSP(bf16, WS_W1T) + (size_t)slot * 64 * 2048;
     const bf16* W2t = WSP(bf16, WS_W2T) + (size_t)slot * 64 * 64;
-    const int* pt = (const int*)F.in[I_PT] + b * 64;
-    const float* ckv = F.in[I_CKV]; const float* pe = F.in[slot ? I_CVPE : I_CKPE];
+    const int* pt = (const int*)FIN(I_PT) + b * 64;
+    const float* ckv = FIN(I_CKV); const float* pe = FIN(slot ? I_CVPE : I_CKPE);
     const bf16* proj = WSP(bf16, WS_PROJ);
     LAS unsigned char* wb = F.lds;
     const int srow = tid_ >> 3, sc16 = tid_ & 7, soff = cmp_tile_off16(srow, sc16);
@@ -681,45 +726,66 @@
 #pragma unroll
         for (int it = 0; it < 4; ++it) acc[nt][it] = (f32x4){0.f, 0.f, 0.f, 0.f};
     const bf16* wsrc = WSP(bf16, WS_W1T) + (size_t)srow * 2048 + sc16 * 8;
-    u32x4 rw = *(const u32x4*)wsrc, rw1 = *(const u32x4*)(wsrc + 64 * 2048);
-    LAS unsigned char* xt = F.lds + 32768 + w * 8192;
-    u32x4 xr[16];
+    u32x4 rw[2][2];
+#pragma unroll
+    for (int sb = 0; sb < 2; ++sb) { rw[sb][0] = *(const u32x4*)(wsrc + 64 * 16 * sb); rw[sb][1] = *(const u32x4*)(wsrc + 64 * 2048 + 64 * 16 * sb); }
+    LAS unsigned char* xt = F.lds + 65536 + w * 8704;
+    u32x4 xr[17];
     const int xrow = smp ? (lane >> 4) : (lane >> 3), xch = smp ? (lane & 15) : (lane & 7);
-#define CMP_LOAD_ROWS(KP) do { if (smp) { _Pragma("unroll") for (int i = 0; i < 16; ++i) { const int ib = i0 + 4 * i + xrow; int tok = 16 * ib + (KP); tok = tok < T ? tok : T - 1; \
-            const int page = pt[tok >> 7]; xr[i] = *(const u32x4*)(ckv + (((size_t)page * 128 + (tok & 127)) * 4 + slot) * 128 + kv * 64 + 4 * xch); } } \
-        else { _Pragma("unroll") for (int i = 0; i < 8; ++i) { const int ib = i0 + 8 * i + xrow; int tok = 16 * ib + (KP); tok = tok < T ? tok : T - 1; \
+#define CMP_LOAD_ROWS(S) do { if (smp) { _Pragma("unroll") for (int i = 0; i < 17; ++i) { const int ib = i0 + 4 * i + xrow; int tok = 16 * ib + (S); tok = tok < T ? tok : T - 1; \
+            const int page = ptl[tok >> 7]; xr[i] = __builtin_nontemporal_load((const u32x4*)(ckv + (((size_t)page * 128 + (tok & 127)) * 4 + slot) * 128 + kv * 64 + 4 * xch)); } } \
+        else { _Pragma("unroll") for (int i = 0; i < 9; ++i) { const int ib = i0 + 8 * i + xrow; int tok = 16 * ib + (S); tok = tok < T ? tok : T - 1; \
             xr[i] = *(const u32x4*)(proj + ((size_t)b * T + tok) * DINP + C_KV + slot * 128 + kv * 64 + 8 * xch); } } } while (0)
+    LAS int* ptl = (LAS int*)(F.lds + RING_BYTES + 8192);
+    int kb1[2];
+#pragma unroll
+    for (int ks2 = 0; ks2 < 2; ++ks2) kb1[ks2] = (r + 1) * 128 + (((4 * ks2 + q) ^ ((r + 1) & 7)) << 4);
+    f32x4 accb[4];
+#pragma unroll
+    for (int nt = 0; nt < 4; ++nt) accb[nt] = (f32x4){0.f, 0.f, 0.f, 0.f};
+    __syncthreads();
+    if (tid_ < 64) ptl[tid_] = smp ? pt[tid_] : 0;
+    __syncthreads();
     CMP_LOAD_ROWS(0);
-    __syncthreads();
 #pragma unroll 1
-    for (int kp = 0; kp < 32; ++kp) {
-        if (smp) { const f32x4 p4 = *(const f32x4*)(pe + 64 * kp + 4 * xch);
-#pragma unroll
-            for (int i = 0; i < 16; ++i) { const f32x4 v = __builtin_bit_cast(f32x4, xr[i]) + p4; u32x2 wv; wv.x = pk2(v[0], v[1]); wv.y = pk2(v[2], v[3]);
-                const int row = 4 * i + xrow; *(LAS u32x2*)(xt + cmp_tile_off16(row, xch >> 1) + 8 * (xch & 1)) = wv; } }
-        else { const f32x4 p0 = *(const f32x4*)(pe + 64 * kp + 8 * xch), p1 = *(const f32x4*)(pe + 64 * kp + 8 * xch + 4);
-#pragma unroll
-            for (int i = 0; i < 8; ++i) { float f8[8]; unpack8(xr[i], f8);
-                u32x4 wv; wv.x = pk2(f8[0] + p0[0], f8[1] + p0[1]); wv.y = pk2(f8[2] + p0[2], f8[3] + p0[3]); wv.z = pk2(f8[4] + p1[0], f8[5] + p1[1]); wv.w = pk2(f8[6] + p1[2], f8[7] + p1[3]);
-                const int row = 8 * i + xrow; *(LAS u32x4*)(xt + cmp_tile_off16(row, xch)) = wv; } }
-        if (kp + 1 < 32) CMP_LOAD_ROWS(kp + 1);
-        *(LAS u32x4*)(wb + (kp & 1) * 16384 + soff) = rw; *(LAS u32x4*)(wb + (kp & 1) * 16384 + 8192 + soff) = rw1;
+    for (int s = 0; s < 16; ++s) {
+#pragma unroll
+        for (int sb = 0; sb < 2; ++sb) { *(LAS u32x4*)(wb + (s & 1) * 32768 + (sb * 2 + 0) * 8192 + soff) = rw[sb][0]; *(LAS u32x4*)(wb + (s & 1) * 32768 + (sb * 2 + 1) * 8192 + soff) = rw[sb][1]; }
         __syncthreads();
-        if (kp + 1 < 32) { rw = *(const u32x4*)(wsrc + 64 * (kp + 1)); rw1 = *(const u32x4*)(wsrc + 64 * 2048 + 64 * (kp + 1)); }
-        LAS const unsigned char* wt = wb + (kp & 1) * 16384 + slot * 8192;
-#pragma unroll
-        for (int ks2 = 0; ks2 < 2; ++ks2) {
-            bf16x8 xf[4];
-#pragma unroll
-            for (int it = 0; it < 4; ++it) xf[it] = as_frag(*(LAS const u32x4*)(xt + kb0[ks2] + it * 2048));
-#pragma unroll
-            for (int nt = 0; nt < 4; ++nt) { const bf16x8 a = as_frag(*(LAS const u32x4*)(wt + kb0[ks2] + nt * 2048));
-#pragma unroll
-                for (int it = 0; it < 4; ++it) acc[nt][it] = MFMA16(a, xf[it], acc[nt][it]); } }
+        if (s + 1 < 16) {
+#pragma unroll
+            for (int sb = 0; sb < 2; ++sb) { rw[sb][0] = *(const u32x4*)(wsrc + 64 * (s + 1 + 16 * sb)); rw[sb][1] = *(const u32x4*)(wsrc + 64 * 2048 + 64 * (s + 1 + 16 * sb)); } }
+        if (smp) {
+#pragma unroll
+            for (int i = 0; i < 17; ++i) { const f32x4 v = __builtin_bit_cast(f32x4, xr[i]); u32x2 wv; wv.x = pk2(v[0], v[1]); wv.y = pk2(v[2], v[3]);
+                const int row = 4 * i + xrow; if (i < 16 || xrow == 0) *(LAS u32x2*)(xt + cmp_tile_off16(row, xch >> 1) + 8 * (xch & 1)) = wv; } }
+        else {
+#pragma unroll
+            for (int i = 0; i < 9; ++i) { const int row = 8 * i + xrow; if (i < 8 || xrow == 0) *(LAS u32x4*)(xt + cmp_tile_off16(row, xch)) = xr[i]; } }
+        if (s + 1 < 16) CMP_LOAD_ROWS(s + 1);
+#pragma unroll
+        for (int sb = 0; sb < 2; ++sb) { const int kp = s + 16 * sb;
+            LAS const unsigned char* wt = wb + (s & 1) * 32768 + (sb * 2 + slot) * 8192;
+#pragma unroll
+            for (int ks2 = 0; ks2 < 2; ++ks2) {
+                bf16x8 xf[4];
+#pragma unroll
+                for (int it = 0; it < 4; ++it) xf[it] = as_frag(*(LAS const u32x4*)(xt + (sb ? kb1[ks2] : kb0[ks2]) + it * 2048));
+                const bf16x8 pf = ldfrag_f32(pe + 64 * kp + 32 * ks2 + 8 * q);
+#pragma unroll
+                for (int nt = 0; nt < 4; ++nt) { const bf16x8 a = as_frag(*(LAS const u32x4*)(wt + kb0[ks2] + nt * 2048));
+                    accb[nt] = MFMA16(a, pf, accb[nt]);
+#pragma unroll
+                    for (int it = 0; it < 4; ++it) acc[nt][it] = MFMA16(a, xf[it], acc[nt][it]); } }
+        }
         asm volatile("s_waitcnt lgkmcnt(0)" ::: "memory");
     }
+#pragma unroll
+    for (int nt = 0; nt < 4; ++nt)
+#pragma unroll
+        for (int it = 0; it < 4; ++it) acc[nt][it] = acc[nt][it] + accb[nt];
 #undef CMP_LOAD_ROWS
-    const float* gk0 = F.in[I_GNK];
+    const float* gk0 = FIN(I_GNK);
 #pragma unroll
     for (int it = 0; it < 4; ++it) {
         f32x4 g[4];
@@ -762,8 +828,8 @@
     const bf16* proj = WSP(bf16, WS_PROJ) + (size_t)bc * 64 * DINP;
     float wg[16];
 #pragma unroll
-    for (int j = 0; j < 16; ++j) wg[j] = F.in[I_WGG][j * 256 + h * 64 + lane];
-    const float bg = F.in[I_BGG][h * 64 + lane];
+    for (int j = 0; j < 16; ++j) wg[j] = FIN(I_WGG)[j * 256 + h * 64 + lane];
+    const float bg = FIN(I_BGG)[h * 64 + lane];
     bf16* qtg = WSP(bf16, WS_QTG) + (size_t)bc * 64 * 256 + h * 64 + lane;
     bf16* ktg = WSP(bf16, WS_KTG) + (size_t)bc * 64 * 256 + h * 64 + lane;
     LAS float* lrs = (LAS float*)(F.lds + RING_BYTES);
@@ -832,13 +898,13 @@
     const int lane = LANE_, b = task >> 2, h = task & 3, tok = NTOKP + b;
     const bf16* pr = WSP(bf16, WS_PROJ) + (size_t)tok * DINP;
     LAS float* sh = (LAS float*)(F.lds + F.wave * 16384);
-    { float z = F.in[I_BGG][h * 64 + lane];
-#pragma unroll
-      for (int j = 0; j < 16; ++j) z += bf2f(pr[C_LR + j]) * F.in[I_WGG][j * 256 + h * 64 + lane];
+    { float z = FIN(I_BGG)[h * 64 + lane];
+#pragma unroll
+      for (int j = 0; j < 16; ++j) z += bf2f(pr[C_LR + j]) * FIN(I_WGG)[j * 256 + h * 64 + lane];
       sh[lane] = __expf(log_sigmoid_(z) * 0.0625f); sh[64 + lane] = bf2f(pr[C_GK + h * 64 + lane]); sh[128 + lane] = bf2f(pr[C_GQ + h * 64 + lane]) * 0.125f; }
     asm volatile("s_waitcnt lgkmcnt(0)" ::: "memory");
     const float v0 = bf2f(pr[C_GV + h * 128 + lane]), v1 = bf2f(pr[C_GV + h * 128 + 64 + lane]);
-    const float* s0 = F.in[I_SGLA] + (size_t)(b * 4 + h) * 64 * 128; float* s1 = F.out + O_GLAS + (size_t)(b * 4 + h) * 64 * 128;
+    const float* s0 = FIN(I_SGLA) + (size_t)(b * 4 + h) * 64 * 128; float* s1 = FOUT + O_GLAS + (size_t)(b * 4 + h) * 64 * 128;
     float o0 = 0.f, o1 = 0.f;
 #pragma unroll 4
     for (int d = 0; d < 64; ++d) { const float a = sh[d], k = sh[64 + d], qq = sh[128 + d];
@@ -847,8 +913,8 @@
     const float rs = rsqrtf(wave_sum(o0 * o0 + o1 * o1) * (1.f / 128.f) + EPS);
     const float r0 = bf2f(pr[C_GR + h * 128 + lane]), r1 = bf2f(pr[C_GR + h * 128 + 64 + lane]);
     bf16* og = WSP(bf16, WS_OGLA) + (size_t)tok * 512 + h * 128;
-    og[lane] = (bf16)f2bf(o0 * rs * F.in[I_GGO][lane] * r0 * sigmoidf_(r0));
-    og[64 + lane] = (bf16)f2bf(o1 * rs * F.in[I_GGO][64 + lane] * r1 * sigmoidf_(r1));
+    og[lane] = (bf16)f2bf(o0 * rs * FIN(I_GGO)[lane] * r0 * sigmoidf_(r0));
+    og[64 + lane] = (bf16)f2bf(o1 * rs * FIN(I_GGO)[64 + lane] * r1 * sigmoidf_(r1));
 }
 
 __device__ __forceinline__ void p3_gla_scan(Frame& F, int task) {
@@ -862,7 +928,7 @@
         for (int i = 0; i < 32; ++i) { const int bc = b * 128 + c0 + i; uu[i] = up[((size_t)(bc * 4 + h) * 128 + e) * 64 + lane]; dd[i] = dec[(size_t)(bc * 4 + h) * 64 + lane]; }
 #pragma unroll
         for (int i = 0; i < 32; ++i) { const int bc = b * 128 + c0 + i; sc[((size_t)(bc * 4 + h) * 128 + e) * 64 + lane] = (bf16)f2bf(S); S = dd[i] * S + uu[i]; } }
-    F.out[O_GLAP + ((size_t)(b * 4 + h) * 64 + lane) * 128 + e] = S;
+    FOUT[O_GLAP + ((size_t)(b * 4 + h) * 64 + lane) * 128 + e] = S;
 }
 
 __device__ __forceinline__ void p4_gla_out(Frame& F, int task) {
@@ -873,36 +939,38 @@
     const bf16* sc = WSP(bf16, WS_SC) + (size_t)(bc * 4 + h) * 128 * 64;
     const bf16* proj = WSP(bf16, WS_PROJ) + (size_t)bc * 64 * DINP;
     bf16* og = WSP(bf16, WS_OGLA) + (size_t)bc * 64 * 512 + h * 128;
-    const float* ggo = F.in[I_GGO];
+    const float* ggo = FIN(I_GGO);
     {
-        bf16x8 qf[2];
+        bf16x8 qf[2], kf[4][2], sf[8][2], vf[8][2];
 #pragma unroll
         for (int ks = 0; ks < 2; ++ks) qf[ks] = ldfrag(qtg + (size_t)(16 * tt + r) * 256 + 32 * ks + 8 * q);
+#pragma unroll
+        for (int st = 0; st < 4; ++st)
+#pragma unroll
+            for (int ks = 0; ks < 2; ++ks) kf[st][ks] = ldfrag(ktg + (size_t)(16 * st + r) * 256 + 32 * ks + 8 * q);
+#pragma unroll
+        for (int et = 0; et < 8; ++et) { const bf16* srow = sc + (size_t)(16 * et + r) * 64 + 8 * q; sf[et][0] = ldfrag(srow); sf[et][1] = ldfrag(srow + 32);
+            const bf16* vrow = vtg + (size_t)(16 * et + r) * 64 + 4 * q; vf[et][0] = ldfrag2(vrow, vrow + 16); vf[et][1] = ldfrag2(vrow + 32, vrow + 48);
+        }
         f32x4 sT[4];
 #pragma unroll
         for (int st = 0; st < 4; ++st) { sT[st] = (f32x4){0.f, 0.f, 0.f, 0.f};
-            if (st <= tt) {
-#pragma unroll
-                for (int ks = 0; ks < 2; ++ks) sT[st] = MFMA16(ldfrag(ktg + (size_t)(16 * st + r) * 256 + 32 * ks + 8 * q), qf[ks], sT[st]);
-                if (st == tt) {
-#pragma unroll
-                    for (int i = 0; i < 4; ++i) if (4 * q + i > r) sT[st][i] = 0.f; } } }
+#pragma unroll
+            for (int ks = 0; ks < 2; ++ks) sT[st] = MFMA16(kf[st][ks], qf[ks], sT[st]);
+#pragma unroll
+            for (int i = 0; i < 4; ++i) if (st > tt || (st == tt && 4 * q + i > r)) sT[st][i] = 0.f; }
         const bf16x8 p01 = frag_pk(sT[0], sT[1]), p23 = frag_pk(sT[2], sT[3]);
         f32x4 acc[8]; float ss = 0.f;
 #pragma unroll
         for (int et = 0; et < 8; ++et) { acc[et] = (f32x4){0.f, 0.f, 0.f, 0.f};
-            const bf16* srow = sc + (size_t)(16 * et + r) * 64 + 8 * q;
-            acc[et] = MFMA16(ldfrag(srow), qf[0], acc[et]); acc[et] = MFMA16(ldfrag(srow + 32), qf[1], acc[et]);
-            const bf16* vrow = vtg + (size_t)(16 * et + r) * 64 + 4 * q;
-            acc[et] = MFMA16(ldfrag2(vrow, vrow + 16), p01, acc[et]);
-            if (tt >= 2) acc[et] = MFMA16(ldfrag2(vrow + 32, vrow + 48), p23, acc[et]);
+            acc[et] = MFMA16(sf[et][0], qf[0], acc[et]); acc[et] = MFMA16(sf[et][1], qf[1], acc[et]);
+            acc[et] = MFMA16(vf[et][0], p01, acc[et]); acc[et] = MFMA16(vf[et][1], p23, acc[et]);
             ss += (acc[et][0] * acc[et][0] + acc[et][1] * acc[et][1]) + (acc[et][2] * acc[et][2] + acc[et][3] * acc[et][3]); }
         ss += __shfl_xor(ss, 16); ss += __shfl_xor(ss, 32);
         const float rs = rsqrtf(ss * (1.f / 128.f) + EPS);
-        const bf16* pr = proj + (size_t)(16 * tt + r) * DINP + C_GR + h * 128 + 4 * q;
         bf16* orow = og + (size_t)(16 * tt + r) * 512 + 4 * q;
 #pragma unroll
-        for (int et = 0; et < 8; ++et) { const u32x2 rw = *(const u32x2*)(pr + 16 * et); const f32x4 gg = *(const f32x4*)(ggo + 16 * et + 4 * q);
+        for (int et = 0; et < 8; ++et) { const u32x2 rw = *(const u32x2*)(proj + (size_t)(16 * tt + r) * DINP + C_GR + h * 128 + 4 * q + 16 * et); const f32x4 gg = *(const f32x4*)(ggo + 16 * et + 4 * q);
             const float r0 = bflo(rw.x), r1 = bfhi(rw.x), r2 = bflo(rw.y), r3 = bfhi(rw.y);
             u32x2 w; w.x = pk2(acc[et][0] * rs * gg[0] * r0 * sigmoidf_(r0), acc[et][1] * rs * gg[1] * r1 * sigmoidf_(r1));
             w.y = pk2(acc[et][2] * rs * gg[2] * r2 * sigmoidf_(r2), acc[et][3] * rs * gg[3] * r3 * sigmoidf_(r3));
@@ -963,7 +1031,7 @@
 __device__ __forceinline__ void p3_xatt_sample(Frame& F, int task) {
     const int lane = LANE_, w = F.wave, tid_ = w * 64 + lane, b = task >> 2, h = task & 3, tok = NTOKP + b;
     LAS float* qs = (LAS float*)F.lds; LAS float* sc = qs + 128; LAS float* part = qs + 384;
-    const float* cm = F.in[I_CMEM] + (size_t)b * 256 * 1024 + h * 128;
+    const float* cm = FIN(I_CMEM) + (size_t)b * 256 * 1024 + h * 128;
     __syncthreads();
     if (tid_ < 128) qs[tid_] = bf2f(WSP(bf16, WS_XQ)[(size_t)tok * 512 + h * 128 + tid_]);
     __syncthreads();
@@ -1011,11 +1079,11 @@
 
 __device__ __forceinline__ void nsa_tables(Frame& F) {
     LAS float* bt = (LAS float*)(F.lds + NL_BT);
-    for (int i = TID_; i < 129 * 8; i += NTHR) bt[i] = F.in[I_RB][t5_bucket(i >> 3) * 8 + (i & 7)] * LOG2E;
+    for (int i = TID_; i < 129 * 8; i += NTHR) bt[i] = FIN(I_RB)[t5_bucket(i >> 3) * 8 + (i & 7)] * LOG2E;
     __syncthreads();
 }
 __device__ __forceinline__ float nsa_bound(Frame& F) {
-    const float gq = absmax_arr(F.in[I_GNQ], 64, LANE_), gk = absmax_arr(F.in[I_GNK], 192, LANE_), bm = absmax_arr(F.in[I_RB], 256, LANE_);
+    const float gq = absmax_arr(FIN(I_GNQ), 64, LANE_), gk = absmax_arr(FIN(I_GNK), 192, LANE_), bm = absmax_arr(FIN(I_RB), 256, LANE_);
     return (8.0f * gq * gk * 1.02f + bm) * LOG2E;
 }
 __device__ __forceinline__ unsigned fkey(float x) { const unsigned u = __float_as_uint(x); return (u & 0x80000000u) ? ~u : (u | 0x80000000u); }
@@ -1032,7 +1100,7 @@
     u32x4 w; w.x = a.x; w.y = a.y; w.z = b.x; w.w = b.y; return as_frag(w); }
 
 #define OPAQUE_V(x) asm volatile("" : "+v"(x))
-__device__ __forceinline__ void p3_nsa_prompt(Frame& F, int n, float mb, int dbg) {
+__device__ __forceinline__ void p3_nsa_prompt(Frame& F, int n, float mb) {
     int lane0 = LANE_; OPAQUE_V(lane0);
     const int lane = lane0, r = lane & 15, q = lane >> 4, w = F.wave;
     int combo, ti;
@@ -1076,7 +1144,7 @@
                                  rk1 = *(const u32x4*)(kc + (size_t)(2 * s2 + 3) * 4096); rv1 = *(const u32x4*)(vc + (2 * s2 + 3) * 64); }
 #pragma unroll
             for (int sub = 0; sub < 2; ++sub) { const int st = 2 * s2 + sub; LAS unsigned char* kb = bb + sub * 16384; LAS unsigned char* vb = kb + 8192;
-            if (st < nstw && !(dbg & 1)) {
+            if (st < nstw) {
                 f32x4 p[4];
 #pragma unroll
                 for (int kt = 0; kt < 4; ++kt) { const int tile = 4 * st + kt; p[kt] = (f32x4){0.f, 0.f, 0.f, 0.f};
@@ -1099,7 +1167,7 @@
     const float lcinv = lc > 0.f ? 1.f / lc : 0.f;
     if (q == 0) linv[r] = lcinv;
     asm volatile("s_waitcnt lgkmcnt(0)" ::: "memory");
-    if (!(dbg & 8)) {
+    {
         const int tk = lane >> 4, jr = lane & 15, t = tw + tk, tblk = t >> 6, jlim = 16 * nstw;
         const float li0 = linv[4 * tk], li1 = linv[4 * tk + 1], li2 = linv[4 * tk + 2], li3 = linv[4 * tk + 3];
         unsigned key[8];
@@ -1149,7 +1217,7 @@
                                   rk1 = *(const u32x4*)(kwin + (size_t)(j0 + 3) * 4096); rv1 = *(const u32x4*)(vwin + (size_t)(j0 + 3) * 4096); }
 #pragma unroll
             for (int sub = 0; sub < 2; ++sub) { const int j = j0 + sub; LAS unsigned char* kb = bb + sub * 16384; LAS unsigned char* vb = kb + 8192;
-            if (j >= jlo && j <= jhi && !(dbg & 2)) {
+            if (j >= jlo && j <= jhi) {
                 f32x4 p[4];
 #pragma unroll
                 for (int kt = 0; kt < 4; ++kt) { p[kt] = (f32x4){0.f, 0.f, 0.f, 0.f};
@@ -1192,7 +1260,7 @@
 #pragma unroll 1
         for (int j = jw; j <= jmax; j += 4) {
             const unsigned msel = ((unsigned)__builtin_amdgcn_readfirstlane((int)selm[j]) >> (16 * half)) & 0xffffu;
-            const bool act = msel != 0u && !(dbg & 4);
+            const bool act = msel != 0u;
             asm volatile("s_waitcnt lgkmcnt(0)" ::: "memory");
 #pragma unroll
             for (int i = 0; i < 8; ++i) { *(LAS u32x4*)(stB + bsoff + i * 1024) = gk[i]; *(LAS u32x4*)(stB + 8192 + bsoff + i * 1024) = gv[i]; }
@@ -1202,7 +1270,7 @@
             if (!act) continue;
             asm volatile("s_waitcnt lgkmcnt(0)" ::: "memory");
             const bool far = (t0 - (64 * j + 63)) >= 128;
-#pragma unroll 1
+#pragma unroll
             for (int x = 0; x < 4; ++x) {
                 const unsigned nib = (msel >> (4 * x)) & 15u;
                 if (nib) {
@@ -1213,7 +1281,6 @@
 #pragma unroll
                     for (int kt = 0; kt < 4; ++kt) { p[kt] = (f32x4){0.f, 0.f, 0.f, 0.f};
                         p[kt] = MFMA16(tile_kfrag(stB, ta, kt, 0), qs0, p[kt]); p[kt] = MFMA16(tile_kfrag(stB, ta, kt, 1), qs1, p[kt]); }
-                    if (dbg & 32) { ls = p[0][0]; } else
                     if (far) {
                         const float cb_ = bfar - mb;
 #pragma unroll
@@ -1229,14 +1296,11 @@
                                 const float xv = p[kt][i] + bt[rc * 8 + h] - mb;
                                 const float e = __builtin_amdgcn_exp2f(ok ? xv : -1e30f); p[kt][i] = e; ls += e; }
                     }
-                    lsa[0] += ls;
+                    lsa[x] += ls;
                     const bf16x8 pf0 = frag_pk(p[0], p[1]), pf1 = frag_pk(p[2], p[3]);
 #pragma unroll
-                    for (int dt = 0; dt < 4; ++dt) if (!(dbg & 64)) { osa[0][dt] = MFMA16(tile_vfrag(stB + 8192, ta, dt, 0), pf0, osa[0][dt]); osa[0][dt] = MFMA16(tile_vfrag(stB + 8192, ta, dt, 1), pf1, osa[0][dt]); }
+                    for (int dt = 0; dt < 4; ++dt) { osa[x][dt] = MFMA16(tile_vfrag(stB + 8192, ta, dt, 0), pf0, osa[x][dt]); osa[x][dt] = MFMA16(tile_vfrag(stB + 8192, ta, dt, 1), pf1, osa[x][dt]); }
                 }
-                { const float l0 = lsa[0]; lsa[0] = lsa[1]; lsa[1] = lsa[2]; lsa[2] = lsa[3]; lsa[3] = l0;
-#pragma unroll
-                  for (int dt = 0; dt < 4; ++dt) { const f32x4 o0 = osa[0][dt]; osa[0][dt] = osa[1][dt]; osa[1][dt] = osa[2][dt]; osa[2][dt] = osa[3][dt]; osa[3][dt] = o0; } }
             }
         }
 #pragma unroll
@@ -1326,7 +1390,7 @@
     __syncthreads();
     const float* kcs = WSP(float, WS_KCMPS) + (size_t)bk * 512 * 64; const float* vcs = WSP(float, WS_VCMPS) + (size_t)bk * 512 * 64;
     const float* nkv = WSP(float, WS_NEWKV) + (size_t)b * 4 * 2 * 64 + kv * 64;
-    const float* ckv = F.in[I_CKV]; const int* pt = (const int*)F.in[I_PT] + b * 64; const float* cwin = F.in[I_CWIN] + (size_t)b * 512 * 256;
+    const float* ckv = FIN(I_CKV); const int* pt = (const int*)FIN(I_PT) + b * 64; const float* cwin = FIN(I_CWIN) + (size_t)b * 512 * 256;
     if (part == 0) {
     sample_segment(F, 511, kv, [&](int n) { return kcs + (size_t)n * 64; }, [&](int n) { return vcs + (size_t)n * 64; }, [&](int n) { return T - (16 * n + 31); }, ob);
     if (TID_ < 129) { const int j = TID_; float v = 0.f;
@@ -1355,11 +1419,13 @@
             const unsigned long long sb = __ballot(sel); const int pos = cnt + __popcll(sb & ((1ull << lane) - 1ull));
             if (sel && pos < 16) sidx[pos] = lane + 64 * m; cnt += __popcll(sb); } }
     __syncthreads();
+    if (TID_ < 16) { const int blk = sidx[TID_]; sidx[16 + TID_] = blk < 128 ? pt[blk >> 1] : 0; }
+    __syncthreads();
     sample_segment(F, 1024, kv,
         [&](int n) -> const float* { const int pos = 64 * sidx[n >> 6] + (n & 63); if (pos > T) return nullptr; if (pos == T) return nkv;
-                                     return ckv + (((size_t)pt[pos >> 7] * 128 + (pos & 127)) * 4 + 2) * 128 + kv * 64; },
+                                     return ckv + (((size_t)sidx[16 + (n >> 6)] * 128 + (pos & 127)) * 4 + 2) * 128 + kv * 64; },
         [&](int n) -> const float* { const int pos = 64 * sidx[n >> 6] + (n & 63); if (pos >= T) return nkv + 128;
-                                     return ckv + (((size_t)pt[pos >> 7] * 128 + (pos & 127)) * 4 + 3) * 128 + kv * 64; },
+                                     return ckv + (((size_t)sidx[16 + (n >> 6)] * 128 + (pos & 127)) * 4 + 3) * 128 + kv * 64; },
         [&](int n) { return T - (64 * sidx[n >> 6] + (n & 63)); }, ob + 256);
     } else {
     sample_segment(F, 512, kv,
@@ -1413,13 +1479,13 @@
     f32x4 au[2], ag[2]; float ssq[2], ssq2[2];
     skinny_mma<true>(au, ssq, WSP(float, WS_X1S), 1024, WSP(bf16, WS_WTUP), 1024, upmap(16 * t), 0, 32, r, q);
     skinny_mma<true>(ag, ssq2, WSP(float, WS_X1S), 1024, WSP(bf16, WS_WTUP), 1024, upmap(DFF + 16 * t), 0, 32, r, q);
-    const float* cw = F.in[I_CONVW]; const float* cb = F.in[I_CONVB]; const float* sconv = F.in[I_SCONV];
+    const float* cw = FIN(I_CONVW); const float* cb = FIN(I_CONVB); const float* sconv = FIN(I_SCONV);
     const f32x4 w0 = *(const f32x4*)(cw + c0), w1 = *(const f32x4*)(cw + DFF + c0), w2 = *(const f32x4*)(cw + 2 * DFF + c0), bb = *(const f32x4*)(cb + c0);
 #pragma unroll
     for (int mt = 0; mt < 2; ++mt) { const int sb = 16 * mt + r; float s = ssq[mt]; s += __shfl_xor(s, 16); s += __shfl_xor(s, 32); const float rs = rsqrtf(s * (1.f / 1024.f) + EPS);
         const f32x4 g2 = ag[mt] * rs, uu = au[mt] * rs;
         const f32x4 g0 = *(const f32x4*)(sconv + ((size_t)sb * 2 + 0) * DFF + c0), g1 = *(const f32x4*)(sconv + ((size_t)sb * 2 + 1) * DFF + c0);
-        float* o = F.out + O_CONVS + (size_t)sb * 2 * DFF + c0; *(f32x4*)o = g1; *(f32x4*)(o + DFF) = g2;
+        float* o = FOUT + O_CONVS + (size_t)sb * 2 * DFF + c0; *(f32x4*)o = g1; *(f32x4*)(o + DFF) = g2;
         float a[4];
 #pragma unroll
         for (int i = 0; i < 4; ++i) a[i] = gelu_tanh(bb[i] + w0[i] * g0[i] + w1[i] * g1[i] + w2[i] * g2[i]) * uu[i];
@@ -1429,7 +1495,7 @@
 __device__ __forceinline__ void s9_down(Frame& F, int t) {
     const int lane = LANE_, r = lane & 15, q = lane >> 4, nt = t / 11, kc = t % 11;
     f32x4 acc[2]; float ssq[2]; skinny_mma<false>(acc, ssq, WSP(bf16, WS_ACT) + (size_t)NTOKP * DFF, DFF, WSP(bf16, WS_WTDOWN), DFF, 16 * nt, 256 * kc, 8, r, q);
-    float* ys = F.out + O_YS;
+    float* ys = FOUT + O_YS;
 #pragma unroll
     for (int mt = 0; mt < 2; ++mt) { float* d = ys + (size_t)(16 * mt + r) * 1024 + 16 * nt + 4 * q;
 #pragma unroll
@@ -1449,15 +1515,15 @@
     volatile LAS unsigned* xst = (volatile LAS unsigned*)(F.lds + 152640);
     if (threadIdx.x < 2) xst[threadIdx.x] = 0u;
     __syncthreads();
-    XcdBarrier xbar; xbar.bar = (unsigned*)(args.ws + WS_CTL); xbar.x = 0; xbar.st = xst;
-    if (lo == 0 && hi == N_PHASES) xbar = xcd_barrier_post((unsigned*)(args.ws + WS_CTL), xst);
+    XcdBarrier xbar; xbar.bar = (unsigned*)(GAS unsigned*)(args.ws + WS_CTL); xbar.x = 0; xbar.st = xst;
+    if (lo == 0 && hi == N_PHASES) xbar = xcd_barrier_post((unsigned*)(GAS unsigned*)(args.ws + WS_CTL), xst);
 #define SUB(i) ((sub >> (i)) & 1)
 #ifndef PROBE_REP
 #define PROBE_REP -1
 #endif
 #define IN(k) (lo <= (k) && (k) < hi)
 #define REP(k) for (int rep_ = 0; rep_ < ((k) == PROBE_REP ? 2 : 1); ++rep_)
-#define SEAM(k) do { if (IN(k) && IN((k) + 1)) { xcd_barrier(xbar); } { unsigned char* w_ = F.ws; asm volatile("" : "+s"(w_)); F.ws = w_; float* o_ = F.out; asm volatile("" : "+s"(o_)); F.out = o_; } } while (0)
+#define SEAM(k) do { if (IN(k) && IN((k) + 1)) { xcd_barrier(xbar); } { GAS unsigned char* w_ = F.ws; asm volatile("" : "+s"(w_)); F.ws = w_; GAS float* o_ = F.out; asm volatile("" : "+s"(o_)); F.out = o_; } } while (0)
     typedef pg8::StaticOrder SO;
     if (lo < 0) grid.sync();
     int p2_gla_sample_task = -1;
@@ -1473,17 +1539,19 @@
         { pg8::Gemm g{WSP(bf16, WS_MN), WSP(bf16, WS_WTMEM), 512, 1024, 1024}; SO S; S.init(512, 1024, F.G, F.G - 1 - F.bid);
           pg8::EpiStore E{WSP(bf16, WS_MEMPROJ), 1024, nullptr};
           pg8::gemm_phase<pg8::EpiStore, SO, true, true>(F.lds, g, S, E, F.wave); }
+        if (F.G == 256) { if (F.bid >= 154 && F.bid < 248) { __syncthreads(); tr_items<1>(F, (LAS float*)(F.lds + F.wave * 16384), (F.bid - 154) * 8 + F.wave, 94 * 8); win_copy(F, F.bid - 154, 94); } }
+        else win_copy(F, F.bid, F.G);
     }
     SEAM(1);
     if (IN(2)) {
         if (F.G == 256) {
             const int bid = F.bid;
             { const bool cblk = bid < 136; const int pidx = cblk ? -1 : ((bid - 136) << 3) + F.wave;
-                if (SUB(0)) { const int tok0 = 8 * F.gw; VtAcc va; TokRaw raw = p2_token_load(F, tok0), nxt;
-#define P2_TOK8(J) nxt = p2_token_load(F, tok0 + ((J) < 7 ? (J) + 1 : 7)); p2_token<J>(F, tok0 + (J), raw, va); raw = nxt;
+                if (SUB(0)) { const int tok0 = 8 * F.gw; VtAcc va; const TokG tg = p2_token_gains(F); TokRaw raw = p2_token_load(F, tok0), nxt;
+#define P2_TOK8(J) nxt = p2_token_load(F, tok0 + ((J) < 7 ? (J) + 1 : 7)); p2_token<J>(F, tok0 + (J), raw, va, tg); raw = nxt;
                     P2_TOK8(0) P2_TOK8(1) P2_TOK8(2) P2_TOK8(3) P2_TOK8(4) P2_TOK8(5) P2_TOK8(6) P2_TOK8(7)
 #undef P2_TOK8
-                    if (!cblk && pidx >= 512 && pidx < 512 + SB) { const int tok = NTOKP + pidx - 512; p2_token<-1>(F, tok, p2_token_load(F, tok), va); }
+                    if (!cblk && pidx >= 512 && pidx < 512 + SB) { const int tok = NTOKP + pidx - 512; p2_token<-1>(F, tok, p2_token_load(F, tok), va, tg); }
                     if (!cblk && pidx < 512) p2_memrow(F, pidx); }
                 if (!cblk && SUB(3) && pidx >= 832) p2_gla_sample_task = pidx - 832; }
             if (SUB(1) && bid < CMP_TASKS_S + CMP_TASKS_P) p2_compress(F, bid);
@@ -1491,7 +1559,7 @@
             __syncthreads();
             if (p2_gla_sample_task >= 0) p2_gla_sample(F, p2_gla_sample_task);
         } else {
-            if (SUB(0)) { VtAcc va; for (int tok = F.gw; tok < NTOK; tok += F.NGW) p2_token<-1>(F, tok, p2_token_load(F, tok), va);
+            if (SUB(0)) { VtAcc va; const TokG tg = p2_token_gains(F); for (int tok = F.gw; tok < NTOK; tok += F.NGW) p2_token<-1>(F, tok, p2_token_load(F, tok), va, tg);
             for (int row = F.gw; row < 512; row += F.NGW) p2_memrow(F, row); }
             if (SUB(1)) for (int t = F.bid; t < CMP_TASKS_S + CMP_TASKS_P; t += F.G) p2_compress(F, t);
             if (SUB(2)) for (int bc = F.bid; bc < 256; bc += F.G) { __syncthreads(); p2_gla_chunk(F, bc); }
@@ -1503,7 +1571,7 @@
     REP(3) if (IN(3)) {
         nsa_tables(F);
         const float mb = nsa_bound(F);
-        if (SUB(4)) for (int n = F.bid; n < 1024; n += F.G) p3_nsa_prompt(F, n, mb, (sub >> 8) & 255);
+        if (SUB(4)) for (int n = F.bid; n < 1024; n += F.G) p3_nsa_prompt(F, n, mb);
         __syncthreads();
         if (SUB(7)) for (int t = F.gw; t < 1024; t += F.NGW) p3_gla_scan(F, t);
     }
@@ -1513,9 +1581,10 @@
         if (!SUB(5)) {} else if (F.G == 256) { if (F.bid >= 192) p3_nsa_sample(F, 255 - F.bid, 0); else if (F.bid >= 128) p3_nsa_sample(F, 191 - F.bid, 1); }
         else for (int t = F.bid; t < SB * 4; t += F.G) p3_nsa_sample(F, t >> 1, t & 1);
         __syncthreads();
-        { const float gq = absmax_arr(F.in[I_GXQ], 128, LANE_), gk = absmax_arr(F.in[I_GXK], 128, LANE_);
+        { const float gq = absmax_arr(FIN(I_GXQ), 128, LANE_), gk = absmax_arr(FIN(I_GXK), 128, LANE_);
           const float mbx = 11.313708498984761f * gq * gk * 1.02f * LOG2E;
-          if (SUB(6)) for (int t = F.bid; t < 256; t += F.G) p3_xatt(F, t, mbx); }
+          if (SUB(6)) { if (F.G == 256) { if (F.bid < 192) { p3_xatt(F, F.bid, mbx); if (F.bid < 64) p3_xatt(F, 192 + F.bid, mbx); } }
+                        else for (int t = F.bid; t < 256; t += F.G) p3_xatt(F, t, mbx); } }
         __syncthreads();
         if (!SUB(0)) {} else if (F.G == 256) { if (F.bid >= 64 && F.bid < 192) p3_xatt_sample(F, F.bid - 64); } else for (int t = F.bid; t < SB * 4; t += F.G) p3_xatt_sample(F, t);
         __syncthreads();
@@ -1537,22 +1606,23 @@
     if (IN(6)) {
         for (int t = F.gw; t < 256; t += F.NGW) s6_wo(F, t);
         pg8::Gemm g{WSP(bf16, WS_MERGED), WSP(bf16, WS_WTO), NTOKP, 1024, 1024}; SO S; S.init(NTOKP, 1024, F.G, F.bid);
-        pg8::EpiWo E{F.in[I_XP], F.in[I_XS], WSP(bf16, WS_X1B), WSP(float, WS_SSQ)};
+        pg8::EpiWo E{FIN(I_XP), FIN(I_XS), WSP(bf16, WS_X1B), WSP(float, WS_SSQ)};
         pg8::gemm_phase<pg8::EpiWo, SO, true, true>(F.lds, g, S, E, F.wave);
     }
     SEAM(6);
     if (IN(7)) {
-        { const float* x1s = WSP(float, WS_X1S); float* ys = F.out + O_YS; for (int i = F.bid * NTHR + TID_; i < SB * 1024; i += F.G * NTHR) ys[i] = x1s[i]; }
-        for (int t = F.gw; t < 176; t += F.NGW) s7_up(F, t);
+        { const float* x1s = WSP(float, WS_X1S); float* ys = FOUT + O_YS; for (int i = F.bid * NTHR + TID_; i < SB * 1024; i += F.G * NTHR) ys[i] = x1s[i]; }
+        if (F.G == 256) { if (F.bid >= 150) { const int t = (F.bid - 150) * NWAVES + F.wave; if (t < 176) s7_up(F, t); } }
+        else for (int t = F.gw; t < 176; t += F.NGW) s7_up(F, t);
         pg8::Gemm g{WSP(bf16, WS_X1B), WSP(bf16, WS_WTUP), 65 * 256, DUP, 1024, 254}; SO S; S.init(65 * 256, DUP, F.G, F.bid);
-        pg8::EpiUpConv E{WSP(bf16, WS_ACT), WSP(float, WS_SSQ), F.in[I_CONVW], F.in[I_CONVB], F.out + O_CONVP, (LAS pg8::u32x4*)(F.lds + RING_BYTES)};
+        pg8::EpiUpConv E{WSP(bf16, WS_ACT), WSP(float, WS_SSQ), FIN(I_CONVW), FIN(I_CONVB), FOUT + O_CONVP, (LAS pg8::u32x4*)(F.lds + RING_BYTES)};
         pg8::gemm_phase<pg8::EpiUpConv, SO, true, true>(F.lds, g, S, E, F.wave);
     }
     SEAM(7);
     if (IN(8)) {
         for (int t = F.gw; t < 704; t += F.NGW) s9_down(F, t);
         pg8::Gemm g{WSP(bf16, WS_ACT), WSP(bf16, WS_WTDOWN), NTOKP, 1024, DFF}; SO S; S.init(NTOKP, 1024, F.G, F.bid);
-        pg8::EpiDown E{WSP(bf16, WS_X1B), F.out + O_Y};
+        pg8::EpiDown E{WSP(bf16, WS_X1B), FOUT + O_Y};
         pg8::gemm_phase<pg8::EpiDown, SO, true, true>(F.lds, g, S, E, F.wave);
     }
 #undef IN
@@ -1572,7 +1642,7 @@
         grid = cus * (per_cu < 1 ? 1 : 1);
     }
     if (grid < 0) return;
-    Args a{};
+    ArgsHost a{};
     for (int i = 0; i < N_IN; ++i) a.in[i] = (const float*)d_in[i];
     a.out = (float*)d_out; a.ws = (unsigned char*)d_ws;
 #if MK_N_LAUNCHES == 1
@@ -1586,10 +1656,10 @@
 #ifdef PROBE_SUB
     a.sub = PROBE_SUB;
 #endif
-    hipLaunchKernelGGL(mega_fwd, dim3(grid), dim3(NTHR), LDS_BYTES, stream, a);
+    { void* ka[] = {&a}; (void)hipLaunchKernel((const void*)mega_fwd, dim3(grid), dim3(NTHR), ka, LDS_BYTES, stream); }
 #endif
 #else
     a.sub = 0xff;
-    for (int p = 0; p < N_PHASES; ++p) { a.ph_lo = p; a.ph_hi = p + 1; hipLaunchKernelGGL(mega_fwd, dim3(grid), dim3(NTHR), LDS_BYTES, stream, a); }
+    for (int p = 0; p < N_PHASES; ++p) { a.ph_lo = p; a.ph_hi = p + 1; void* ka[] = {&a}; (void)hipLaunchKernel((const void*)mega_fwd, dim3(grid), dim3(NTHR), ka, LDS_BYTES, stream); }
 #endif
 }
```

Measured after the change: 1.397 ms. -15.5%, faster.
